# Optimization experiments

Measured on AMD Instinct MI355X. Metric: run time of the kernel, lower is better.

## Reference

```python
"""Hybrid bidirectional diffusion / flow-matching backbone over latent tokens with an un-noised context prefix.

Inputs:
  x      (BATCH, SEQ, D_MODEL)      noisy latent tokens, flattened grid: row = t // GRID_W, col = t % GRID_W
  c      (BATCH, D_MODEL)           per-sample conditioning (timestep + pooled condition)
  ctx    (BATCH, CTX_LEN, D_MODEL)  context tokens (no grid, no position)
  c_ctx  (D_MODEL,)                 learned conditioning vector used for the context tokens
  plus per-layer weights (stacked over even / odd layers).
Even layers: GQA (per-head q/k RMSNorm, 2-D axial rotary) and MLA (low-rank q and kv, decoupled
  2-D axial rotary key) as parallel head groups of one combined input projection.
Odd layers: bidirectional chunked GLA (low-rank forget gates, one scan per direction) and FNet-style
  2-D Fourier mixing of channel groups, as parallel groups of one combined input projection.
Every branch output is multiplied by a SiLU gate path, concatenated, and sent through one output projection.
Output: (BATCH, SEQ, D_MODEL) latent stream after the final RMSNorm.
"""
import jax
import jax.numpy as jnp
from jax import lax
import numpy as np

D_MODEL = 4096
BATCH = 2
SEQ = 8192
DEPTH = 2

GRID_W = 64
CTX_LEN = 256
ROPE_THETA = 10000.0
Q_BLOCK = 128
EPS = 1e-6

GQA_HEADS = 16
GQA_KV_HEADS = 4
GQA_HEAD_DIM = 128
MLA_HEADS = 16
MLA_Q_LORA = 1024
MLA_KV_LORA = 512
MLA_NOPE = 128
MLA_ROPE = 64
MLA_V = 128
ATT_MIX = GQA_HEADS * GQA_HEAD_DIM + MLA_HEADS * MLA_V
ATT_SIZES = [GQA_HEADS * GQA_HEAD_DIM, GQA_KV_HEADS * GQA_HEAD_DIM, GQA_KV_HEADS * GQA_HEAD_DIM,
             MLA_Q_LORA, MLA_KV_LORA, MLA_ROPE]
ATT_IN = sum(ATT_SIZES) + ATT_MIX

GLA_HEADS = 6
GLA_DK = 256
GLA_DV = 512
GLA_GATE_RANK = 16
GLA_GATE_TAU = 16.0
GLA_CHUNK = 64
FNET_GROUPS = 4
FNET_DIM = 256
REC_MIX = GLA_HEADS * GLA_DV + FNET_GROUPS * FNET_DIM
REC_SIZES = [GLA_HEADS * GLA_DK, GLA_HEADS * GLA_DK, GLA_HEADS * GLA_DV,
             GLA_GATE_RANK, GLA_GATE_RANK, FNET_GROUPS * FNET_DIM]
REC_IN = sum(REC_SIZES) + REC_MIX

N_EVEN = (DEPTH + 1) // 2
N_ODD = DEPTH // 2


F32 = jnp.float32


def rms_norm(x, g):
    xf = x.astype(F32)
    y = xf * lax.rsqrt(jnp.mean(xf * xf, axis=-1, keepdims=True) + EPS)
    return (y * g.astype(F32)).astype(x.dtype)


def split_cols(p, sizes):
    return jnp.split(p, [int(s) for s in np.cumsum(sizes)], axis=-1)


def axial_rope(n, rot_dim):
    rows = n // GRID_W
    row = jnp.repeat(jnp.arange(rows, dtype=F32), GRID_W)
    col = jnp.tile(jnp.arange(GRID_W, dtype=F32), rows)
    quarter = rot_dim // 4
    inv_freq = ROPE_THETA ** (-jnp.arange(quarter, dtype=F32) / quarter)
    ang = jnp.concatenate([row[:, None] * inv_freq, col[:, None] * inv_freq], axis=-1)
    return jnp.cos(ang), jnp.sin(ang)


def apply_rope(x, rope):
    if rope is None:
        return x
    cos, sin = rope
    cos = cos[None, :, None, :]
    sin = sin[None, :, None, :]
    x1, x2 = jnp.split(x.astype(F32), 2, axis=-1)
    return jnp.concatenate([x1 * cos - x2 * sin, x1 * sin + x2 * cos], axis=-1).astype(x.dtype)


def block_attention(q, k, v, scale):
    b, sq, hkv, grp, dh = q.shape
    nb = sq // Q_BLOCK
    qb = q.reshape(b, nb, Q_BLOCK, hkv, grp, dh).transpose(1, 0, 2, 3, 4, 5)

    def one_block(qblk):
        s = jnp.einsum('bqhgd,bkhd->bhgqk', qblk, k, preferred_element_type=F32) * scale
        p = jax.nn.softmax(s, axis=-1).astype(v.dtype)
        return jnp.einsum('bhgqk,bkhd->bqhgd', p, v)

    o = lax.map(one_block, qb)
    return o.transpose(1, 0, 2, 3, 4, 5).reshape(b, sq, hkv * grp * v.shape[-1])


def attn_prep(h, w_in, qn_g, kn_g, cq_g, ckv_g, w_uq, w_ukv, rope_a, rope_b):
    b, s, _ = h.shape
    qa, ka, va, cq, ckv, kr, gate = split_cols(h @ w_in, ATT_SIZES)
    qa = apply_rope(rms_norm(qa.reshape(b, s, GQA_HEADS, GQA_HEAD_DIM), qn_g), rope_a)
    ka = apply_rope(rms_norm(ka.reshape(b, s, GQA_KV_HEADS, GQA_HEAD_DIM), kn_g), rope_a)
    va = va.reshape(b, s, GQA_KV_HEADS, GQA_HEAD_DIM)
    qb = (rms_norm(cq, cq_g) @ w_uq).reshape(b, s, MLA_HEADS, MLA_NOPE + MLA_ROPE)
    qb = jnp.concatenate([qb[..., :MLA_NOPE], apply_rope(qb[..., MLA_NOPE:], rope_b)], axis=-1)
    kv = (rms_norm(ckv, ckv_g) @ w_ukv).reshape(b, s, MLA_HEADS, MLA_NOPE + MLA_V)
    kr = apply_rope(kr.reshape(b, s, 1, MLA_ROPE), rope_b)
    kb = jnp.concatenate([kv[..., :MLA_NOPE], jnp.broadcast_to(kr, (b, s, MLA_HEADS, MLA_ROPE))], axis=-1)
    vb = kv[..., MLA_NOPE:]
    return qa, ka, va, qb, kb, vb, gate


def attn_mixer(h_lat, h_ctx, w_in, qn_g, kn_g, cq_g, ckv_g, w_uq, w_ukv, w_out, need_ctx):
    n = h_lat.shape[1]
    rope_a = axial_rope(n, GQA_HEAD_DIM)
    rope_b = axial_rope(n, MLA_ROPE)
    qa, ka, va, qb, kb, vb, g = attn_prep(h_lat, w_in, qn_g, kn_g, cq_g, ckv_g, w_uq, w_ukv, rope_a, rope_b)
    qa_c, ka_c, va_c, qb_c, kb_c, vb_c, g_c = attn_prep(h_ctx, w_in, qn_g, kn_g, cq_g, ckv_g, w_uq, w_ukv, None, None)
    group = GQA_HEADS // GQA_KV_HEADS

    def mix(qa, qb, ka, va, kb, vb, g):
        b, s = qa.shape[:2]
        oa = block_attention(qa.reshape(b, s, GQA_KV_HEADS, group, GQA_HEAD_DIM), ka, va, GQA_HEAD_DIM ** -0.5)
        ob = block_attention(qb.reshape(b, s, MLA_HEADS, 1, MLA_NOPE + MLA_ROPE), kb, vb,
                             (MLA_NOPE + MLA_ROPE) ** -0.5)
        y = jnp.concatenate([oa, ob], axis=-1) * jax.nn.silu(g)
        return y @ w_out

    out_lat = mix(qa, qb,
                  jnp.concatenate([ka, ka_c], axis=1), jnp.concatenate([va, va_c], axis=1),
                  jnp.concatenate([kb, kb_c], axis=1), jnp.concatenate([vb, vb_c], axis=1), g)
    out_ctx = mix(qa_c, qb_c, ka_c, va_c, kb_c, vb_c, g_c) if need_ctx else None
    return out_lat, out_ctx


def rec_prep(h, w_in, wg_f, bg_f, wg_b, bg_b):
    b, s, _ = h.shape
    q, k, v, gdf, gdb, u, gate = split_cols(h @ w_in, REC_SIZES)
    q = q.reshape(b, s, GLA_HEADS, GLA_DK) * (GLA_DK ** -0.5)
    k = k.reshape(b, s, GLA_HEADS, GLA_DK)
    v = v.reshape(b, s, GLA_HEADS, GLA_DV)

    def log_gate(gd, w, bias):
        z = (gd @ w + bias).astype(F32)
        return (jax.nn.log_sigmoid(z) / GLA_GATE_TAU).reshape(b, s, GLA_HEADS, GLA_DK)

    lf = log_gate(gdf, wg_f, bg_f)
    lb = log_gate(gdb, wg_b, bg_b)
    u = u.reshape(b, s, FNET_GROUPS, FNET_DIM)
    return q, k, v, lf, lb, u, gate


def gla_scan(q, k, v, lg, s0):
    b, s, h, dk = q.shape
    dv = v.shape[-1]
    nc = s // GLA_CHUNK

    def chunks(t):
        return t.reshape(b, nc, GLA_CHUNK, h, t.shape[-1]).transpose(1, 0, 3, 2, 4)

    mask = jnp.tril(jnp.ones((GLA_CHUNK, GLA_CHUNK), dtype=bool))

    def step(state, inp):
        qc, kc, vc, gc = inp
        qf = qc.astype(F32)
        kf = kc.astype(F32)
        vf = vc.astype(F32)
        cum = jnp.cumsum(gc, axis=2)
        o_inter = jnp.einsum('bhcd,bhde->bhce', qf * jnp.exp(cum), state)
        decay = jnp.exp(jnp.where(mask[:, :, None], cum[:, :, :, None, :] - cum[:, :, None, :, :], -jnp.inf))
        att = jnp.einsum('bhid,bhjd,bhijd->bhij', qf, kf, decay)
        o_intra = jnp.einsum('bhij,bhje->bhie', att, vf)
        last = cum[:, :, -1, :]
        state = jnp.exp(last)[..., None] * state + jnp.einsum(
            'bhcd,bhce->bhde', kf * jnp.exp(last[:, :, None, :] - cum), vf)
        return state, o_inter + o_intra

    state, o = lax.scan(step, s0, (chunks(q), chunks(k), chunks(v), chunks(lg)))
    o = o.transpose(1, 0, 3, 2, 4).reshape(b, s, h, dv).astype(v.dtype)
    return o, state


def gla_bidir(q, k, v, lf, lb, sf0, sb0):
    of, sf = gla_scan(q, k, v, lf, sf0)
    ob, sb = gla_scan(jnp.flip(q, 1), jnp.flip(k, 1), jnp.flip(v, 1), jnp.flip(lb, 1), sb0)
    return of + jnp.flip(ob, 1), sf, sb


def fourier_mix(u):
    return jnp.fft.fft2(u.astype(F32), axes=(1, 3), norm='ortho').real.astype(u.dtype)


def rec_mixer(h_lat, h_ctx, w_in, wg_f, bg_f, wg_b, bg_b, on_g, w_out, need_ctx):
    q, k, v, lf, lb, u, g = rec_prep(h_lat, w_in, wg_f, bg_f, wg_b, bg_b)
    qc, kc, vc, lfc, lbc, uc, gc = rec_prep(h_ctx, w_in, wg_f, bg_f, wg_b, bg_b)
    zero = jnp.zeros((h_ctx.shape[0], GLA_HEADS, GLA_DK, GLA_DV), F32)
    o_ctx, s_f, s_b = gla_bidir(qc, kc, vc, lfc, lbc, zero, zero)
    o_lat, _, _ = gla_bidir(q, k, v, lf, lb, s_f, s_b)

    def finish(o, u, g):
        b, s = o.shape[:2]
        o = rms_norm(o, on_g).reshape(b, s, GLA_HEADS * GLA_DV)
        f = fourier_mix(u).reshape(b, s, FNET_GROUPS * FNET_DIM)
        return (jnp.concatenate([o, f], axis=-1) * jax.nn.silu(g)) @ w_out

    out_lat = finish(o_lat, u, g)
    out_ctx = finish(o_ctx, uc, gc) if need_ctx else None
    return out_lat, out_ctx


def setup_inputs(seed: int = 0) -> dict:
    key = jax.random.key(seed)
    ks = iter(jax.random.split(key, 32))
    D = D_MODEL

    def nrm(shape, std):
        return jax.random.normal(next(ks), shape, jnp.float32) * std

    def gain(shape):
        return 1.0 + nrm(shape, 0.02)

    return {
        'x': nrm((BATCH, SEQ, D), 1.0),
        'c': nrm((BATCH, D), 1.0),
        'ctx': nrm((BATCH, CTX_LEN, D), 1.0),
        'c_ctx': nrm((D,), 1.0),
        'norm_g': gain((DEPTH, D)),
        'ada_w': nrm((DEPTH, D, 3 * D), 0.5 * D ** -0.5),
        'ada_b': nrm((DEPTH, 3 * D), 0.02),
        'att_w_in': nrm((N_EVEN, D, ATT_IN), D ** -0.5),
        'att_qn_g': gain((N_EVEN, GQA_HEAD_DIM)),
        'att_kn_g': gain((N_EVEN, GQA_HEAD_DIM)),
        'mla_cq_g': gain((N_EVEN, MLA_Q_LORA)),
        'mla_ckv_g': gain((N_EVEN, MLA_KV_LORA)),
        'mla_w_uq': nrm((N_EVEN, MLA_Q_LORA, MLA_HEADS * (MLA_NOPE + MLA_ROPE)), MLA_Q_LORA ** -0.5),
        'mla_w_ukv': nrm((N_EVEN, MLA_KV_LORA, MLA_HEADS * (MLA_NOPE + MLA_V)), MLA_KV_LORA ** -0.5),
        'att_w_out': nrm((N_EVEN, ATT_MIX, D), ATT_MIX ** -0.5),
        'rec_w_in': nrm((N_ODD, D, REC_IN), D ** -0.5),
        'gla_wg_f': nrm((N_ODD, GLA_GATE_RANK, GLA_HEADS * GLA_DK), GLA_GATE_RANK ** -0.5),
        'gla_bg_f': nrm((N_ODD, GLA_HEADS * GLA_DK), 0.1),
        'gla_wg_b': nrm((N_ODD, GLA_GATE_RANK, GLA_HEADS * GLA_DK), GLA_GATE_RANK ** -0.5),
        'gla_bg_b': nrm((N_ODD, GLA_HEADS * GLA_DK), 0.1),
        'gla_on_g': gain((N_ODD, GLA_DV)),
        'rec_w_out': nrm((N_ODD, REC_MIX, D), REC_MIX ** -0.5),
        'final_g': gain((D,)),
    }


def reference(x, c, ctx, c_ctx, norm_g, ada_w, ada_b, att_w_in, att_qn_g, att_kn_g, mla_cq_g, mla_ckv_g,
              mla_w_uq, mla_w_ukv, att_w_out, rec_w_in, gla_wg_f, gla_bg_f, gla_wg_b, gla_bg_b, gla_on_g,
              rec_w_out, final_g):
    x_ctx = ctx
    for layer in range(DEPTH):
        need_ctx = layer < DEPTH - 1
        mod = jax.nn.silu(c) @ ada_w[layer] + ada_b[layer]
        shift, scale, gate = jnp.split(mod[:, None, :], 3, axis=-1)
        mod_c = jax.nn.silu(c_ctx) @ ada_w[layer] + ada_b[layer]
        shift_c, scale_c, gate_c = jnp.split(mod_c, 3, axis=-1)
        h = rms_norm(x, norm_g[layer]) * (1.0 + scale) + shift
        hc = rms_norm(x_ctx, norm_g[layer]) * (1.0 + scale_c) + shift_c
        i = layer // 2
        if layer % 2 == 0:
            y, yc = attn_mixer(h, hc, att_w_in[i], att_qn_g[i], att_kn_g[i], mla_cq_g[i], mla_ckv_g[i],
                               mla_w_uq[i], mla_w_ukv[i], att_w_out[i], need_ctx)
        else:
            y, yc = rec_mixer(h, hc, rec_w_in[i], gla_wg_f[i], gla_bg_f[i], gla_wg_b[i], gla_bg_b[i],
                              gla_on_g[i], rec_w_out[i], need_ctx)
        x = x + gate * y
        if need_ctx:
            x_ctx = x_ctx + gate_c * yc
    return rms_norm(x, final_g)
```

## Files before the change

### kernel.hip

```cpp
#define MODE 4
#define ATT_PP 0
#include <hip/hip_runtime.h>
#include <cstdio>
#include <cstdint>
namespace fk {
#define LAS __attribute__((address_space(3)))
#define GAS __attribute__((address_space(1)))
typedef unsigned short bf16_t;
typedef short bf16x8 __attribute__((ext_vector_type(8)));
typedef short s16x4 __attribute__((ext_vector_type(4)));
typedef float f32x2 __attribute__((ext_vector_type(2)));
typedef float f32x4 __attribute__((ext_vector_type(4)));
typedef float f32x8 __attribute__((ext_vector_type(8)));
typedef float f32x16 __attribute__((ext_vector_type(16)));
typedef unsigned u32x2 __attribute__((ext_vector_type(2)));
typedef unsigned u32x4 __attribute__((ext_vector_type(4)));

constexpr int NWAVES = 8, NTHR = 512;
constexpr int D = 4096, NB = 2, S = 8192, CTX = 256, SB = S + CTX  , M = NB * SB  , NPANEL = M / 256  , PPB = SB / 256  ;
constexpr float EPS = 1e-6f;

__device__ __forceinline__ unsigned cvt_pk_bf16(float lo, float hi) { unsigned r; asm volatile("v_cvt_pk_bf16_f32 %0, %1, %2" : "=v"(r) : "v"(lo), "v"(hi)); return r; }
__device__ __forceinline__ float bf_lo(unsigned w) { return __uint_as_float(w << 16); }
__device__ __forceinline__ float bf_hi(unsigned w) { return __uint_as_float(w & 0xffff0000u); }
__device__ __forceinline__ float bf2f(bf16_t b) { return __uint_as_float(((unsigned)b) << 16); }
__device__ __forceinline__ float fast_silu(float x) { return x * __builtin_amdgcn_rcpf(1.f + __expf(-x)); }
__device__ __forceinline__ float wave_sum(float v) {
#pragma unroll
    for (int o = 1; o < 64; o <<= 1) v += __shfl_xor(v, o);
    return v;
}
#define LDS_WAIT() asm volatile("s_waitcnt lgkmcnt(0)" ::: "memory")
#define VM_WAIT() asm volatile("s_waitcnt vmcnt(0)" ::: "memory")

#define XB_TMO      128
#define XB_XCNT(j)  (256  + 64 * (j))
#define XB_XSUB(j)  (1280 + 64 * (j))
#define XB_XGEN(j)  (2304 + 64 * (j))
#define XB_TOP      3328
#define XB_TOPGEN   3392
#define XCD_BAR_WORDS 3456
#define XB_SPIN_CAP (1u << 24)
__device__ __forceinline__ unsigned xb_ld(unsigned* p)              { return __hip_atomic_load(p, __ATOMIC_RELAXED, __HIP_MEMORY_SCOPE_AGENT); }
__device__ __forceinline__ unsigned xb_add(unsigned* p, unsigned v) { return __hip_atomic_fetch_add(p, v, __ATOMIC_RELAXED, __HIP_MEMORY_SCOPE_AGENT); }
__device__ __forceinline__ unsigned xb_xcc_id() { return (unsigned)__builtin_amdgcn_s_getreg((3 << 11) | 20) & 0xFu; }
#define XB_SPIN(cond, bar) do { unsigned _sp = 0; while (cond) { __builtin_amdgcn_s_sleep(1); \
    if ((++_sp & 255u) == 0u) { if (xb_ld(&(bar)[XB_TMO])) break; if (_sp > XB_SPIN_CAP) { atomicAdd(&(bar)[XB_TMO], 1u); break; } } } } while (0)
struct XcdBarrier { unsigned* bar; unsigned x; volatile LAS unsigned* st; };
__device__ __forceinline__ XcdBarrier xcd_barrier_post(unsigned* bar, volatile LAS unsigned* st) {
    XcdBarrier b; b.bar = bar; b.x = xb_xcc_id(); b.st = st;
    if (threadIdx.x == 0) (void)xb_add(&bar[XB_XCNT(b.x)], 1u);
    return b;
}
__device__ __forceinline__ void xcd_barrier_complete(unsigned* bar, unsigned x, unsigned& nloc, unsigned& nx) {
    const unsigned G = gridDim.x * gridDim.y * gridDim.z;
    unsigned sum, cnt, mine, sp = 0u;
    for (;;) {
        sum = 0u; cnt = 0u; mine = 0u;
#pragma unroll
        for (unsigned j = 0; j < 16; ++j) { const unsigned c = xb_ld(&bar[XB_XCNT(j)]); sum += c; cnt += (c > 0u) ? 1u : 0u; mine = (j == x) ? c : mine; }
        if (sum == G) break;
        __builtin_amdgcn_s_sleep(1);
        if ((++sp & 255u) == 0u) { if (xb_ld(&bar[XB_TMO])) break; if (sp > XB_SPIN_CAP) { atomicAdd(&bar[XB_TMO], 1u); break; } }
    }
    nloc = mine > 0u ? mine : 1u; nx = cnt > 0u ? cnt : 1u;
}
__device__ __forceinline__ void xcd_barrier(const XcdBarrier& b) {
    asm volatile("s_waitcnt vmcnt(0)" ::: "memory");
    __syncthreads();
    if (threadIdx.x == 0) {
        unsigned* bar = b.bar;
        __builtin_amdgcn_s_waitcnt(0);
        unsigned nloc = b.st[0], nx = b.st[1];
        if (nloc == 0u) { xcd_barrier_complete(bar, b.x, nloc, nx); b.st[0] = nloc; b.st[1] = nx; }
        const unsigned old = xb_add(&bar[XB_XSUB(b.x)], 1u);
        const unsigned gen = old / nloc;
        if (old + 1u == (gen + 1u) * nloc) {
            __builtin_amdgcn_fence(__ATOMIC_RELEASE, "agent");
            asm volatile("s_waitcnt vmcnt(0)" ::: "memory");
            const unsigned og = xb_add(&bar[XB_TOP], 1u);
            const unsigned tg = og / nx;
            if (og + 1u == (tg + 1u) * nx) xb_add(&bar[XB_TOPGEN], 1u);
            else XB_SPIN(xb_ld(&bar[XB_TOPGEN]) == tg, bar);
            __builtin_amdgcn_fence(__ATOMIC_ACQUIRE, "agent");
            xb_add(&bar[XB_XGEN(b.x)], 1u);
            asm volatile("s_waitcnt vmcnt(0)" ::: "memory");
        } else {
            XB_SPIN(xb_ld(&bar[XB_XGEN(b.x)]) == gen, bar);
            __builtin_amdgcn_fence(__ATOMIC_ACQUIRE, "agent");
            asm volatile("s_waitcnt vmcnt(0)" ::: "memory");
        }
    }
    __syncthreads();
}

constexpr int BM = 256, BK = 64, HALF = 128, HTB = HALF * BK * 2, STAGE_BYTES = 8 * HTB, NXCD = 8, WGM = 8;
__host__ __device__ __forceinline__ int lds_byte(int r, int c) { const int st = (r >> 4) * 2 + (c >> 5), rr = r & 15, cc = c & 31, ob = rr * 64 + cc * 2; return st * 1024 + (ob ^ (((ob >> 9) & 1) << 5)); }
__host__ __device__ __forceinline__ void stage_rc(int b, int& R, int& C) { const int st = b / 1024, sb = b % 1024, swz = sb ^ (((sb >> 9) & 1) << 5); R = (st >> 1) * 16 + swz / 64; C = (st & 1) * 32 + (swz % 64) / 2; }
__host__ __device__ __forceinline__ int perm32(int rho) { const int n = rho >> 4, i = rho & 15; return 8 * (i >> 2) + 4 * n + (i & 3); }
struct Unit { int pm, pn, ko; };
struct Gemm { const bf16_t* A; const bf16_t* Bt; int K, lda, ldb; };
struct Order {
    int nM, nN, nwg, G, c, skip;
    __device__ void init(int nM_, int nN_, int G_, int c_, int skip_) { nM = nM_; nN = nN_; nwg = nM * nN; G = G_; c = c_; skip = skip_; }
    __device__ bool next(int i, Unit& u) const {
        const long L = (long)i * G + c; if (L >= nwg) return false;
        int wgid = (int)L; { const int q = nwg / NXCD, r = nwg % NXCD, xcd = wgid % NXCD, off = wgid / NXCD; wgid = (xcd < r ? xcd * (q + 1) : r * (q + 1) + (xcd - r) * q) + off; }
        const int nig = WGM * nN, gid = wgid / nig, fm = gid * WGM, gsz = (nM - fm) < WGM ? (nM - fm) : WGM;
        int pm = fm + ((wgid % nig) % gsz); if (skip && pm >= 32) pm += 1;
        u.pm = pm; u.pn = (wgid % nig) / gsz; u.ko = 0; return true;
    }
};
struct OrderKr {
    int bid;
    __device__ bool next(int i, Unit& u) const {
        int L; if (bid >= 196) { if (i >= 8) return false; L = (bid - 196) * 8 + i; } else { if (i >= 1 || bid >= 48) return false; L = 480 + bid; }
        u.pm = L >> 3; u.pn = 0; u.ko = (L & 7) * 512; return true;
    }
};
struct OrderL0t {
    Order base; int G, c;
    __device__ bool next(int i, Unit& u) const { const int L = i * G + c; if (L < 2244) return base.next(i, u); if (L < 2304) { u.pm = L - 2244; u.pn = 34; u.ko = 0; return true; } return false; }
};
struct OrderKr6 {
    int bid;
    __device__ bool next(int i, Unit& u) const { if (i >= 1 || bid >= 48) return false; u.pm = 60 + (bid >> 3); u.pn = 0; u.ko = (bid & 7) * 512; return true; }
};
struct OrderCtx {
    int bid;
    __device__ bool next(int i, Unit& u) const { if (i >= 1) return false; u.pm = 32 + 33 * (bid >> 7); u.pn = (bid >> 3) & 15; u.ko = (bid & 7) * 512; return true; }
};
template <class Epi, class Sched>
__device__ __forceinline__ void gemm_phase(LAS unsigned char* lds, const Gemm g, const Sched& S, const Epi& E) {
    const int tid = threadIdx.x, wid = __builtin_amdgcn_readfirstlane(tid >> 6), lane = tid & 63, wr = wid >> 2, wc = wid & 3, fr = lane & 15, fq = lane >> 4;
    const int K = g.K, nt = K / BK;
    unsigned voffA[2], voffB[2];
#pragma unroll
    for (int i = 0; i < 2; ++i) { int R, C; stage_rc(tid * 16 + i * 8192, R, C); const int Rb = Epi::PERM ? ((R & ~31) + perm32(R & 31)) : R;
        voffA[i] = (unsigned)(R * g.lda + C) * 2u; voffB[i] = (unsigned)(Rb * g.ldb + C) * 2u; }
    const size_t kstep = (size_t)(BK * 2);
    const size_t hstepA = (size_t)HALF * g.lda * 2, hstepB = (size_t)HALF * g.ldb * 2;
    const size_t tstepA = 2 * hstepA, tstepB = 2 * hstepB;
    const unsigned ldsw = (unsigned)wid * 1024u;
    const int aoff = lds_byte(wr * 64 + fr, fq * 8), boff = lds_byte(wc * 32 + fr, fq * 8);
#define PG8_SA(b, h) (((b) * 2 + (h)) * HTB)
#define PG8_SB(b, h) ((4 + (b) * 2 + (h)) * HTB)
#define PG8_STAGE(bufoff, gbase, voff) do { _Pragma("unroll") for (int _i = 0; _i < 2; ++_i) \
        __builtin_amdgcn_global_load_lds((const unsigned*)((const char*)(gbase) + (voff)[_i]), (LAS unsigned*)(lds + (bufoff) + ldsw + _i * 8192), 16, 0, 0); } while (0)
#define PG8_LDA(dst, b, h) do { _Pragma("unroll") for (int m = 0; m < 4; ++m) _Pragma("unroll") for (int k = 0; k < 2; ++k) dst[m][k] = *(const LAS bf16x8*)(lds + PG8_SA(b, h) + aoff + m * 2048 + k * 1024); } while (0)
#define PG8_LDB(dst, b, h) do { _Pragma("unroll") for (int n = 0; n < 2; ++n) _Pragma("unroll") for (int k = 0; k < 2; ++k) dst[n][k] = *(const LAS bf16x8*)(lds + PG8_SB(b, h) + boff + n * 2048 + k * 1024); } while (0)
#define PG8_MMA(ai, bj, At, Bt) do { __builtin_amdgcn_s_setprio(1); _Pragma("unroll") for (int m = 0; m < 4; ++m) _Pragma("unroll") for (int n = 0; n < 2; ++n) _Pragma("unroll") for (int k = 0; k < 2; ++k) \
        acc[ai][bj][m][n] = __builtin_amdgcn_mfma_f32_16x16x32_bf16(Bt[n][k], At[m][k], acc[ai][bj][m][n], 0, 0, 0); __builtin_amdgcn_s_setprio(0); } while (0)
#define PG8_WAIT_V(n) asm volatile("s_waitcnt vmcnt(" #n ")" ::: "memory")
#define PG8_WAIT_L(n) asm volatile("s_waitcnt lgkmcnt(" #n ")" ::: "memory")
#define PG8_BAR __builtin_amdgcn_s_barrier()
#define PG8_SCHED __builtin_amdgcn_sched_barrier(0)
    Unit cur, nxt; int ui = 0;
    if (!S.next(0, cur)) return;
    f32x4 acc[2][2][4][2];
#pragma unroll
    for (int a = 0; a < 2; ++a)
#pragma unroll
        for (int b = 0; b < 2; ++b)
#pragma unroll
            for (int m = 0; m < 4; ++m)
#pragma unroll
                for (int n = 0; n < 2; ++n) acc[a][b][m][n] = (f32x4){0.f, 0.f, 0.f, 0.f};
    bf16x8 At[4][2], B0[2][2], B1[2][2];
    const char* cA = (const char*)g.A + (size_t)cur.pm * tstepA + (size_t)cur.ko * 2; const char* cB = (const char*)g.Bt + (size_t)cur.pn * tstepB + (size_t)cur.ko * 2;
    PG8_STAGE(PG8_SB(0, 0), cB, voffB); PG8_STAGE(PG8_SB(0, 1), cB + hstepB, voffB); PG8_STAGE(PG8_SA(0, 0), cA, voffA); PG8_STAGE(PG8_SA(0, 1), cA + hstepA, voffA);
    if (wr == 1) PG8_BAR;
    PG8_WAIT_V(2); PG8_BAR;
    PG8_STAGE(PG8_SB(1, 0), cB + kstep, voffB); PG8_STAGE(PG8_SA(1, 0), cA + kstep, voffA); PG8_STAGE(PG8_SB(1, 1), cB + hstepB + kstep, voffB);
    PG8_WAIT_V(6); PG8_BAR;
    for (;;) {
        const bool has_next = S.next(ui + 1, nxt);
        const char* nA = has_next ? (const char*)g.A + (size_t)nxt.pm * tstepA + (size_t)nxt.ko * 2 : cA; const char* nB = has_next ? (const char*)g.Bt + (size_t)nxt.pn * tstepB + (size_t)nxt.ko * 2 : cB;
        for (int t = 0; t < nt; t += 2) {
            const bool last = (t == nt - 2);
            const char* a1 = cA + (size_t)(t + 1) * kstep;
            const char* a2 = last ? nA : cA + (size_t)(t + 2) * kstep; const char* b2 = last ? nB : cB + (size_t)(t + 2) * kstep;
            const char* a3 = a2 + kstep; const char* b3 = b2 + kstep;
            PG8_LDB(B0, 0, 0); PG8_LDB(B1, 0, 1); PG8_SCHED; PG8_LDA(At, 0, 0); PG8_STAGE(PG8_SA(1, 1), a1 + hstepA, voffA);
            PG8_WAIT_V(8); PG8_WAIT_L(0); PG8_BAR; PG8_MMA(0, 0, At, B0); PG8_MMA(0, 1, At, B1); PG8_BAR; PG8_SCHED;
            PG8_LDA(At, 0, 1); PG8_STAGE(PG8_SB(0, 0), b2, voffB); PG8_STAGE(PG8_SB(0, 1), b2 + hstepB, voffB); PG8_STAGE(PG8_SA(0, 0), a2, voffA);
            PG8_WAIT_V(8); PG8_WAIT_L(0); PG8_BAR; PG8_MMA(1, 0, At, B0); PG8_MMA(1, 1, At, B1); PG8_BAR; PG8_SCHED;
            PG8_LDB(B0, 1, 0); PG8_LDB(B1, 1, 1); PG8_SCHED; PG8_LDA(At, 1, 0); PG8_STAGE(PG8_SA(0, 1), a2 + hstepA, voffA);
            PG8_WAIT_V(8); PG8_WAIT_L(0); PG8_BAR; PG8_MMA(0, 0, At, B0); PG8_MMA(0, 1, At, B1); PG8_BAR; PG8_SCHED;
            PG8_LDA(At, 1, 1); PG8_STAGE(PG8_SB(1, 0), b3, voffB); PG8_STAGE(PG8_SB(1, 1), b3 + hstepB, voffB); PG8_STAGE(PG8_SA(1, 0), a3, voffA);
            PG8_WAIT_V(8); PG8_WAIT_L(0); PG8_BAR; PG8_MMA(1, 0, At, B0); PG8_MMA(1, 1, At, B1); PG8_BAR; PG8_SCHED;
        }
        if (wr == 0) PG8_BAR;
        E(acc, cur, wr, wc, fr, fq);
        if (!has_next) break;
#pragma unroll
        for (int a = 0; a < 2; ++a)
#pragma unroll
            for (int b = 0; b < 2; ++b)
#pragma unroll
                for (int m = 0; m < 4; ++m)
#pragma unroll
                    for (int n = 0; n < 2; ++n) acc[a][b][m][n] = (f32x4){0.f, 0.f, 0.f, 0.f};
        cur = nxt; cA = nA; cB = nB; ++ui;
        if (wr == 1) PG8_BAR;
    }
    PG8_WAIT_V(0);
    PG8_BAR;
#undef PG8_SA
#undef PG8_SB
#undef PG8_STAGE
#undef PG8_LDA
#undef PG8_LDB
#undef PG8_MMA
#undef PG8_WAIT_V
#undef PG8_WAIT_L
#undef PG8_BAR
#undef PG8_SCHED
}
}
namespace fk {
constexpr size_t MiB = 1u << 20;
constexpr size_t WS_CTL = 0;
constexpr size_t WS_MOD = 1 * MiB;
constexpr size_t WS_ROPEA = 2 * MiB;
constexpr size_t WS_ROPEB = 2 * MiB + 64 * 1024;
constexpr size_t WS_CS = 2 * MiB + 128 * 1024;
constexpr size_t WS_SSQ = 3 * MiB;
constexpr size_t WS_KR = 4 * MiB;
constexpr size_t WS_GD = 7 * MiB;
constexpr size_t WS_GAM = 1391 * MiB;
constexpr size_t WS_AT = 14 * MiB;
constexpr size_t WS_W1T = 40 * MiB;
constexpr size_t WS_WUQ = 110 * MiB;
constexpr size_t WS_WUKV = 116 * MiB;
constexpr size_t WS_WO = 120 * MiB;
constexpr size_t WS_W4T = 152 * MiB;
constexpr size_t WS_WO2 = 242 * MiB;
constexpr size_t WS_DM = 274 * MiB;
constexpr size_t WS_H = 402 * MiB;
constexpr size_t WS_L = 534 * MiB;
constexpr size_t WS_A1 = WS_L;
constexpr size_t WS_CQKV = WS_L + 99 * MiB;
constexpr size_t WS_G0 = WS_L + 149 * MiB;
constexpr size_t WS_QB = WS_L + 281 * MiB;
constexpr size_t WS_KVB = WS_L + 380 * MiB;
constexpr size_t WS_Y0 = WS_L + 512 * MiB;
constexpr size_t WS_QK1 = WS_L;
constexpr size_t WS_V1 = WS_L + 99 * MiB;
constexpr size_t WS_U1 = WS_L + 198 * MiB;
constexpr size_t WS_G1 = WS_L + 231 * MiB;
constexpr size_t WS_QT = WS_L + 363 * MiB;
constexpr size_t WS_KT = WS_L + 462 * MiB;
constexpr size_t WS_VT = WS_L + 561 * MiB;
constexpr size_t WS_AB = WS_L + 660 * MiB;
constexpr size_t WS_VTF = WS_L + 726 * MiB;
constexpr size_t WS_O00 = WS_QK1, WS_O01 = WS_V1;
constexpr size_t WS_O10 = WS_L + 758 * MiB, WS_O11 = WS_H;
constexpr size_t WS_BF = 1398 * MiB;
constexpr size_t WS_PCS = WS_VTF;
constexpr size_t WS_F4096 = WS_SSQ;
constexpr size_t WS_Y1 = WS_QT;
constexpr size_t WS_LEND = WS_L + 758 * MiB;
constexpr size_t WS_PART = WS_L + 660 * MiB;
constexpr size_t WS_X1C = 1448 * MiB;
constexpr size_t WS_TOTAL = 1456 * MiB;
static_assert(WS_O10 + 99 * MiB <= WS_GAM && WS_GAM + 7 * MiB <= WS_BF && WS_BF + 34 * MiB <= WS_X1C && WS_QT + 132 * MiB <= WS_VT, "ws map");
constexpr int CW_BAR = 4096;

constexpr int LDS_STAGE = 0;
constexpr int LDS_X = 151552;
constexpr int LDS_MISC = 159744;
constexpr int LDS_BYTES = 160256;

struct Args { const float* in[23]; float* out; unsigned char* ws; int ph_lo, ph_hi, var, pad; };

struct Frame { LAS unsigned char* lds; int tid, lane, wave, G, bid; };

__device__ __forceinline__ int map_w1(int n) {
    if (n < 2560) { const int h = n >> 7, p = n & 127; return h * 128 + (p >> 1) + 64 * (p & 1); }
    if (n < 4608) return n;
    if (n < 8704) return 4672 + (n - 4608);
    if (n < 8768) { const int p = n - 8704; return 4608 + (p >> 1) + 32 * (p & 1); }
    return -1;
}
__device__ __forceinline__ int map_uq(int n) { const int h = n / 192, w = n % 192; if (w < 128) return n; const int p = w - 128; return h * 192 + 128 + (p >> 1) + 32 * (p & 1); }
__device__ __forceinline__ int map_w4(int n) {
    if (n < 6144) return n;
    if (n < 7168) return 6176 + (n - 6144);
    if (n < 11264) return 7200 + (n - 7168);
    if (n < 11296) return 6144 + (n - 11264);
    return -1;
}
__device__ __forceinline__ void tr_item(const float* W, int K, int Nsrc, bf16_t* WT, LAS float* scr, int k0, int n0, int lane, int srccol, const float* kscale, float cscale) {
#pragma unroll
    for (int i = 0; i < 32; ++i) { const int kk = 2 * i + (lane >> 5); float v = srccol >= 0 ? W[(size_t)(k0 + kk) * Nsrc + srccol] : 0.f;
        v *= kscale ? cscale * kscale[k0 + kk] : cscale; scr[kk * 33 + (lane & 31)] = v; }
    LDS_WAIT(); asm volatile("" ::: "memory");
    const int c = lane & 7;
#pragma unroll
    for (int j = 0; j < 4; ++j) { const int n = (lane >> 3) + 8 * j; const LAS float* s = scr + (8 * c) * 33 + n;
        u32x4 o; o.x = cvt_pk_bf16(s[0 * 33], s[1 * 33]); o.y = cvt_pk_bf16(s[2 * 33], s[3 * 33]); o.z = cvt_pk_bf16(s[4 * 33], s[5 * 33]); o.w = cvt_pk_bf16(s[6 * 33], s[7 * 33]);
        *(u32x4*)(WT + (size_t)(n0 + n) * K + k0 + 8 * c) = o; }
    LDS_WAIT(); asm volatile("" ::: "memory");
}
__device__ __forceinline__ void mod_gemv(const Frame& F, const Args& a, int l0, int nl, int wg0, int nwg) {
    if (F.bid < wg0) return;
    LAS float* sc = (LAS float*)(F.lds + 72 * 1024);
    LAS float* red = (LAS float*)(F.lds + 120 * 1024);
    __syncthreads();
    for (int i = F.tid; i < 3 * D; i += NTHR) { const float v = i < 2 * D ? a.in[1][i] : a.in[3][i - 2 * D]; sc[i] = v / (1.f + expf(-v)); }
    __syncthreads();
    float* mod = (float*)(a.ws + WS_MOD);
    const int rsub = F.lane >> 3, c4 = (F.lane & 7) * 4;
    for (int u = F.bid - wg0; u < 384 * nl; u += nwg) {
        const int l = l0 + u / 384, n0 = (u % 384) * 32;
        const float* W = a.in[5] + (size_t)l * D * 12288 + n0 + c4;
        f32x4 a0 = {0.f, 0.f, 0.f, 0.f}, a1 = a0, a2 = a0;
        const int kb = F.wave * 512 + rsub;
#pragma unroll 8
        for (int k = kb; k < kb + 512; k += 8) { const f32x4 w = *(const f32x4*)(W + (size_t)k * 12288); a0 += w * sc[k]; a1 += w * sc[D + k]; a2 += w * sc[2 * D + k]; }
#pragma unroll
        for (int o = 8; o < 64; o <<= 1) {
#pragma unroll
            for (int i = 0; i < 4; ++i) { a0[i] += __shfl_xor(a0[i], o); a1[i] += __shfl_xor(a1[i], o); a2[i] += __shfl_xor(a2[i], o); } }
        if (F.lane < 8) { *(LAS f32x4*)(red + (F.wave * 3 + 0) * 32 + c4) = a0; *(LAS f32x4*)(red + (F.wave * 3 + 1) * 32 + c4) = a1; *(LAS f32x4*)(red + (F.wave * 3 + 2) * 32 + c4) = a2; }
        __syncthreads();
        if (F.tid < 96) { const int r = F.tid >> 5, cl = F.tid & 31; float sm = 0.f;
#pragma unroll
            for (int w = 0; w < 8; ++w) sm += red[(w * 3 + r) * 32 + cl];
            mod[(l * 3 + r) * 12288 + n0 + cl] = sm + a.in[6][l * 12288 + n0 + cl]; }
        __syncthreads();
    }
}
__device__ __forceinline__ void p0_prologue(const Frame& F, const Args& a) {
    unsigned char* ws = a.ws;
    mod_gemv(F, a, 0, 2, 0, F.G);
    __syncthreads();
    {
        LAS float* scr = (LAS float*)(F.lds + F.wave * 8448);
        const int gw = F.bid * NWAVES + F.wave, NGW = F.G * NWAVES;
        constexpr int I0 = 64 * 280, I1 = 16 * 96, I2 = 8 * 128;
        constexpr int NIT = I0 + I1 + I2;
        for (int it = gw; it < NIT; it += NGW) {
            int r = it; const int cl = F.lane & 31;
            if (r < I0) { const int nb = r % 280, kb = r / 280; tr_item(a.in[7], 4096, 8768, (bf16_t*)(ws + WS_W1T), scr, kb * 64, nb * 32, F.lane, map_w1(nb * 32 + cl), nullptr, 1.f); continue; } r -= I0;
            if (r < I1) { const int nb = r % 96, kb = r / 96; tr_item(a.in[12], 1024, 3072, (bf16_t*)(ws + WS_WUQ), scr, kb * 64, nb * 32, F.lane, map_uq(nb * 32 + cl), a.in[10], 1.f); continue; } r -= I1;
            { const int nb = r % 128, kb = r / 128; tr_item(a.in[13], 512, 4096, (bf16_t*)(ws + WS_WUKV), scr, kb * 64, nb * 32, F.lane, nb * 32 + cl, a.in[11], 1.f); }
        }
    }
    {
        const int gt = F.bid * NTHR + F.tid, NGT = F.G * NTHR;
        f32x2* ra = (f32x2*)(ws + WS_ROPEA); f32x2* rb = (f32x2*)(ws + WS_ROPEB); bf16_t* cs = (bf16_t*)(ws + WS_CS);
        for (int i = gt; i < 128 * 32; i += NGT) { const int pos = i >> 5, fi = i & 31; const float ang = (float)pos * powf(10000.f, -(float)fi / 32.f); ra[i] = (f32x2){cosf(ang), sinf(ang)}; }
        for (int i = gt; i < 128 * 16; i += NGT) { const int pos = i >> 4, fi = i & 15; const float ang = (float)pos * powf(10000.f, -(float)fi / 16.f); rb[i] = (f32x2){cosf(ang), sinf(ang)}; }
        for (int i = gt; i < 512 * 256; i += NGT) { const int m = i >> 8, c = i & 255, l = m & 255; const float x = (float)((l * c) & 255) * (2.f / 256.f);
            const float v = (m < 256) ? cospif(x) : sinpif(x); cs[i] = (bf16_t)(cvt_pk_bf16(v, 0.f) & 0xffffu); }
    }
}
__device__ __forceinline__ void late_convert(const Frame& F, const Args& a, int w0, int nw, int which) {
    const int gw = F.bid * NWAVES + F.wave - w0; if (gw < 0) return;
    LAS float* scr = (LAS float*)(F.lds + F.wave * 8448);
    constexpr int I3 = 64 * 128, I4 = 64 * 360;
    if (which == 0) { for (int it = gw; it < I3; it += nw) { const int nb = it % 128, kb = it / 128; tr_item(a.in[14], 4096, 4096, (bf16_t*)(a.ws + WS_WO), scr, kb * 64, nb * 32, F.lane, nb * 32 + (F.lane & 31), nullptr, 1.f); } }
    else { for (int it = gw; it < I4; it += nw) { const int nb = it % 360, kb = it / 360; tr_item(a.in[15], 4096, 11296, (bf16_t*)(a.ws + WS_W4T), scr, kb * 64, nb * 32, F.lane, map_w4(nb * 32 + (F.lane & 31)), nullptr, nb * 32 < 1536 ? 0.0625f : 1.f); } }
}
__device__ __forceinline__ void wo2_convert(const Frame& F, const Args& a, int w0, int nw) {
    __syncthreads();
    LAS float* scr = (LAS float*)(F.lds + F.wave * 8448);
    const int gw = F.bid * NWAVES + F.wave - w0;
    for (int it = gw; it < 64 * 128; it += nw) { const int nb = it % 128, kb = it / 128; tr_item(a.in[21], 4096, 4096, (bf16_t*)(a.ws + WS_WO2), scr, kb * 64, nb * 32, F.lane, nb * 32 + (F.lane & 31), nullptr, 1.f); }
}
constexpr int FKP = 4224;
__device__ __forceinline__ void dm_gen(const Frame& F, bf16_t* dm, int w0, int nw) {
    for (int r = w0; r < 8192; r += nw) { const int half = r >> 12, k = r & 4095;
        for (int q = F.tid; q < FKP / 8; q += NTHR) { float v[8];
#pragma unroll
            for (int j = 0; j < 8; ++j) { const int kk = q * 8 + j; const float x = (float)((k * kk) & 8191) * (1.f / 8192.f);
                v[j] = half == 0 ? (kk <= 4096 ? __builtin_amdgcn_cosf(x) : 0.f) : ((kk >= 1 && kk <= 4095) ? __builtin_amdgcn_sinf(x) : 0.f); }
            u32x4 o; o.x = cvt_pk_bf16(v[0], v[1]); o.y = cvt_pk_bf16(v[2], v[3]); o.z = cvt_pk_bf16(v[4], v[5]); o.w = cvt_pk_bf16(v[6], v[7]);
            *(u32x4*)(dm + (size_t)r * FKP + q * 8) = o; }
    }
}
__device__ __forceinline__ void hnorm_phase(const Frame& F, const float* xlat, const float* xctx, const float* g, const float* modl, bf16_t* H) {
    LAS f32x4* MA = (LAS f32x4*)F.lds;
    __syncthreads();
    for (int i = F.tid; i < 3 * 1024; i += NTHR) { const int r = i >> 10, n4 = i & 1023;
        const f32x4 gg = *((const f32x4*)g + n4), scl = *((const f32x4*)(modl + (size_t)r * 12288 + D) + n4), sh = *((const f32x4*)(modl + (size_t)r * 12288) + n4);
        MA[(r * 2 + 0) * 1024 + n4] = gg * (scl + 1.f); MA[(r * 2 + 1) * 1024 + n4] = sh; }
    __syncthreads();
    const int base = F.bid * (M / 256);
    for (int i0 = F.wave; i0 < M / 256; i0 += 16) {
        const int rot = (F.bid * 5) % (M / 256);
        const bool hasB = (i0 + 8) < M / 256;
        const int mA = base + (i0 + rot) % (M / 256), mB = base + (i0 + 8 + rot) % (M / 256);
        const int bA = mA / SB, rA = mA % SB, bB = hasB ? mB / SB : bA, rB = hasB ? mB % SB : rA;
        const float* srcA = rA < S ? xlat + ((size_t)bA * S + rA) * D : xctx + ((size_t)bA * CTX + (rA - S)) * D;
        const float* srcB = rB < S ? xlat + ((size_t)bB * S + rB) * D : xctx + ((size_t)bB * CTX + (rB - S)) * D;
        const LAS f32x4* mA_ = MA + (rA < S ? bA : 2) * 2048 + F.lane; const LAS f32x4* mB_ = MA + (rB < S ? bB : 2) * 2048 + F.lane;
        const f32x4* xa = (const f32x4*)srcA + F.lane; const f32x4* xb = (const f32x4*)srcB + F.lane;
        f32x4 va[16], vb[16]; float sa = 0.f, sb = 0.f;
#pragma unroll
        for (int j = 0; j < 16; ++j) va[j] = __builtin_nontemporal_load(xa + 64 * j);
#pragma unroll
        for (int j = 0; j < 16; ++j) vb[j] = __builtin_nontemporal_load(xb + 64 * j);
#pragma unroll
        for (int j = 0; j < 16; ++j) sa += (va[j].x * va[j].x + va[j].y * va[j].y) + (va[j].z * va[j].z + va[j].w * va[j].w);
#pragma unroll
        for (int j = 0; j < 16; ++j) sb += (vb[j].x * vb[j].x + vb[j].y * vb[j].y) + (vb[j].z * vb[j].z + vb[j].w * vb[j].w);
        const float rsa = 1.0f / sqrtf(wave_sum(sa) * (1.f / D) + EPS), rsb = 1.0f / sqrtf(wave_sum(sb) * (1.f / D) + EPS);
        u32x2* oa = (u32x2*)(H + (size_t)mA * D) + F.lane; u32x2* ob = (u32x2*)(H + (size_t)(hasB ? mB : mA) * D) + F.lane;
#pragma unroll
        for (int j = 0; j < 16; ++j) {
            { const f32x4 h = va[j] * rsa * mA_[64 * j] + mA_[1024 + 64 * j]; u32x2 w; w.x = cvt_pk_bf16(h.x, h.y); w.y = cvt_pk_bf16(h.z, h.w); oa[64 * j] = w; }
            if (hasB) { const f32x4 h = vb[j] * rsb * mB_[64 * j] + mB_[1024 + 64 * j]; u32x2 w; w.x = cvt_pk_bf16(h.x, h.y); w.y = cvt_pk_bf16(h.z, h.w); ob[64 * j] = w; } }
    }
    __syncthreads();
}
__device__ __forceinline__ u32x4 pack8(const f32x4 a, const f32x4 b) { u32x4 w; w.x = cvt_pk_bf16(a[0], a[1]); w.y = cvt_pk_bf16(a[2], a[3]); w.z = cvt_pk_bf16(b[0], b[1]); w.w = cvt_pk_bf16(b[2], b[3]); return w; }
__device__ __forceinline__ f32x4 rope2(const f32x4 v, const f32x4 cs) {
    return (f32x4){v[0] * cs[0] - v[1] * cs[1], v[0] * cs[1] + v[1] * cs[0], v[2] * cs[2] - v[3] * cs[3], v[2] * cs[3] + v[3] * cs[2]};
}
struct EpiL0 {
    static constexpr bool PERM = true;
    bf16_t* A1; bf16_t* CQKV; bf16_t* G0; bf16_t* KRb; float* SSQ; const float* qn_g; const float* kn_g; const float* ropeA; const float* ropeB; LAS float* X;
    __device__ __forceinline__ void operator()(const f32x4 (&acc)[2][2][4][2], const Unit& u, int wr, int wc, int fr, int fq) const {
        const int pn = u.pn, pb = u.pm % PPB; const bool lat = pb < 32;
        const int rowl0 = wr * 64 + fr; const size_t row0 = (size_t)u.pm * 256 + rowl0; const int cl = wc * 32 + 8 * fq;
        if (pn < 10) {
            const float* g = pn < 8 ? qn_g : kn_g; f32x4 gv[2];
#pragma unroll
            for (int n = 0; n < 2; ++n)
#pragma unroll
                for (int i = 0; i < 4; ++i) { const int p = cl + 4 * n + i; gv[n][i] = g[(p >> 1) + 64 * (p & 1)]; }
#pragma unroll
            for (int ai = 0; ai < 2; ++ai)
#pragma unroll
                for (int m = 0; m < 4; ++m)
#pragma unroll
                    for (int bj = 0; bj < 2; ++bj) { const f32x4 x0 = acc[ai][bj][m][0], x1 = acc[ai][bj][m][1];
                        float s = (x0[0] * x0[0] + x0[1] * x0[1]) + (x0[2] * x0[2] + x0[3] * x0[3]) + (x1[0] * x1[0] + x1[1] * x1[1]) + (x1[2] * x1[2] + x1[3] * x1[3]);
                        s += __shfl_xor(s, 16); s += __shfl_xor(s, 32);
                        if (fq == 0) X[((ai * 128 + rowl0 + 16 * m) * 2 + bj) * 4 + wc] = s; }
            LDS_WAIT(); __builtin_amdgcn_s_barrier(); asm volatile("" ::: "memory");
#pragma unroll
            for (int ai = 0; ai < 2; ++ai)
#pragma unroll
                for (int m = 0; m < 4; ++m) { const int rowl = ai * 128 + rowl0 + 16 * m; const int grow = 4 * pb + 2 * ai + wr, gcol = 16 * m + fr;
                    const int pos = wc < 2 ? grow : gcol;
#pragma unroll
                    for (int bj = 0; bj < 2; ++bj) { const f32x4 p4 = *(const LAS f32x4*)&X[(rowl * 2 + bj) * 4];
                        const float rs = 1.0f / sqrtf(((p4[0] + p4[1]) + (p4[2] + p4[3])) * (1.f / 128.f) + EPS);
                        f32x4 v0 = acc[ai][bj][m][0] * rs * gv[0], v1 = acc[ai][bj][m][1] * rs * gv[1];
                        if (lat) { const int fi = (16 * wc + 4 * fq) & 31; const f32x4 c0 = *(const f32x4*)(ropeA + (pos * 32 + fi) * 2), c1 = *(const f32x4*)(ropeA + (pos * 32 + fi + 2) * 2);
                            v0 = rope2(v0, c0); v1 = rope2(v1, c1); }
                        *(u32x4*)(A1 + (row0 + ai * 128 + 16 * m) * 3072 + pn * 256 + bj * 128 + cl) = pack8(v0, v1); } }
        } else if (pn < 12) {
#pragma unroll
            for (int ai = 0; ai < 2; ++ai)
#pragma unroll
                for (int m = 0; m < 4; ++m)
#pragma unroll
                    for (int bj = 0; bj < 2; ++bj) *(u32x4*)(A1 + (row0 + ai * 128 + 16 * m) * 3072 + pn * 256 + bj * 128 + cl) = pack8(acc[ai][bj][m][0], acc[ai][bj][m][1]);
        } else if (pn < 18) {
#pragma unroll
            for (int ai = 0; ai < 2; ++ai)
#pragma unroll
                for (int m = 0; m < 4; ++m) { float s = 0.f;
#pragma unroll
                    for (int bj = 0; bj < 2; ++bj) { const f32x4 x0 = acc[ai][bj][m][0], x1 = acc[ai][bj][m][1];
                        s += (x0[0] * x0[0] + x0[1] * x0[1]) + (x0[2] * x0[2] + x0[3] * x0[3]) + (x1[0] * x1[0] + x1[1] * x1[1]) + (x1[2] * x1[2] + x1[3] * x1[3]);
                        *(u32x4*)(CQKV + (row0 + ai * 128 + 16 * m) * 1536 + (pn - 12) * 256 + bj * 128 + cl) = pack8(x0, x1); }
                    s += __shfl_xor(s, 16); s += __shfl_xor(s, 32);
                    if (fq == 0) X[(ai * 128 + rowl0 + 16 * m) * 4 + wc] = s; }
            LDS_WAIT(); __builtin_amdgcn_s_barrier(); asm volatile("" ::: "memory");
            if (wc == 0 && fq == 0) {
#pragma unroll
                for (int ai = 0; ai < 2; ++ai)
#pragma unroll
                    for (int m = 0; m < 4; ++m) { const f32x4 p4 = *(const LAS f32x4*)&X[(ai * 128 + rowl0 + 16 * m) * 4];
                        SSQ[(row0 + ai * 128 + 16 * m) * 8 + (pn - 12)] = (p4[0] + p4[1]) + (p4[2] + p4[3]); } }
        } else if (pn < 34) {
#pragma unroll
            for (int ai = 0; ai < 2; ++ai)
#pragma unroll
                for (int m = 0; m < 4; ++m)
#pragma unroll
                    for (int bj = 0; bj < 2; ++bj) { f32x4 x0 = acc[ai][bj][m][0], x1 = acc[ai][bj][m][1];
#pragma unroll
                        for (int i = 0; i < 4; ++i) { x0[i] = fast_silu(x0[i]); x1[i] = fast_silu(x1[i]); }
                        *(u32x4*)(G0 + (row0 + ai * 128 + 16 * m) * 4096 + (pn - 18) * 256 + bj * 128 + cl) = pack8(x0, x1); }
        } else {
            if (wc < 2) {
#pragma unroll
                for (int ai = 0; ai < 2; ++ai)
#pragma unroll
                    for (int m = 0; m < 4; ++m) { const int grow = 4 * pb + 2 * ai + wr, gcol = 16 * m + fr; const int pos = wc < 1 ? grow : gcol;
                        f32x4 v0 = acc[ai][0][m][0], v1 = acc[ai][0][m][1];
                        if (lat) { const int fi = (4 * fq) & 15; const f32x4 c0 = *(const f32x4*)(ropeB + (pos * 16 + fi) * 2), c1 = *(const f32x4*)(ropeB + (pos * 16 + fi + 2) * 2);
                            v0 = rope2(v0, c0); v1 = rope2(v1, c1); }
                        *(u32x4*)(KRb + (row0 + ai * 128 + 16 * m) * 64 + cl) = pack8(v0, v1); } }
        }
    }
};
template <int UPM> struct EpiUp {
    static constexpr bool PERM = true;
    bf16_t* O; int ld; const float* SSQ; const float* ropeB;
    __device__ __forceinline__ void operator()(const f32x4 (&acc)[2][2][4][2], const Unit& u, int wr, int wc, int fr, int fq) const {
        const int pb = u.pm % PPB; const bool lat = pb < 32;
        const int rowl0 = wr * 64 + fr; const size_t row0 = (size_t)u.pm * 256 + rowl0;
#pragma unroll
        for (int ai = 0; ai < 2; ++ai)
#pragma unroll
            for (int m = 0; m < 4; ++m) { const size_t row = row0 + ai * 128 + 16 * m; float rs;
                if (UPM == 0) { const f32x4 p4 = *(const f32x4*)(SSQ + row * 8); rs = 1.0f / sqrtf(((p4[0] + p4[1]) + (p4[2] + p4[3])) * (1.f / 1024.f) + EPS); }
                else { const f32x2 p2 = *(const f32x2*)(SSQ + row * 8 + 4); rs = 1.0f / sqrtf((p2[0] + p2[1]) * (1.f / 512.f) + EPS); }
                const int grow = 4 * pb + 2 * ai + wr, gcol = 16 * m + fr;
#pragma unroll
                for (int bj = 0; bj < 2; ++bj) { const int c0 = u.pn * 256 + bj * 128 + wc * 32 + 8 * fq;
                    f32x4 v0 = acc[ai][bj][m][0] * rs, v1 = acc[ai][bj][m][1] * rs;
                    if (UPM == 0) { const int w = c0 % 192;
                        if (lat && w >= 128) { const int p = w - 128; const int pos = p < 32 ? grow : gcol; const int fi = (p >> 1) & 15;
                            const f32x4 c0v = *(const f32x4*)(ropeB + (pos * 16 + fi) * 2), c1v = *(const f32x4*)(ropeB + (pos * 16 + fi + 2) * 2);
                            v0 = rope2(v0, c0v); v1 = rope2(v1, c1v); } }
                    *(u32x4*)(O + row * ld + c0) = pack8(v0, v1); } }
    }
};
struct EpiPartKr {
    static constexpr bool PERM = true;
    float* P;
    __device__ __forceinline__ void operator()(const f32x4 (&acc)[2][2][4][2], const Unit& u, int wr, int wc, int fr, int fq) const {
        if (wc >= 2) return;
        float* base = P + ((size_t)(u.ko >> 9) * M + (size_t)u.pm * 256 + wr * 64 + fr) * 64 + wc * 32 + 8 * fq;
#pragma unroll
        for (int ai = 0; ai < 2; ++ai)
#pragma unroll
            for (int m = 0; m < 4; ++m) { float* p = base + (size_t)(ai * 128 + 16 * m) * 64; *(f32x4*)p = acc[ai][0][m][0]; *(f32x4*)(p + 4) = acc[ai][0][m][1]; }
    }
};
struct EpiPartCtx {
    static constexpr bool PERM = false;
    float* P;
    __device__ __forceinline__ void operator()(const f32x4 (&acc)[2][2][4][2], const Unit& u, int wr, int wc, int fr, int fq) const {
        float* base = P + ((size_t)(u.ko >> 9) * 512 + (size_t)(u.pm / PPB) * 256 + wr * 64 + fr) * D + u.pn * 256 + wc * 32 + 4 * fq;
#pragma unroll
        for (int ai = 0; ai < 2; ++ai)
#pragma unroll
            for (int m = 0; m < 4; ++m)
#pragma unroll
                for (int bj = 0; bj < 2; ++bj)
#pragma unroll
                    for (int n = 0; n < 2; ++n) *(f32x4*)(base + (size_t)(ai * 128 + 16 * m) * D + bj * 128 + n * 16) = acc[ai][bj][m][n];
    }
};
__device__ __forceinline__ void kr_finalize(const Frame& F, const float* P, const float* ropeB, bf16_t* KRb, int m0, int nrows) {
    for (int it = F.bid * NTHR + F.tid; it < nrows * 8; it += F.G * NTHR) {
        const int m = m0 + (it >> 3), c8 = it & 7; f32x4 v0 = {0.f, 0.f, 0.f, 0.f}, v1 = v0;
#pragma unroll
        for (int ks = 0; ks < 8; ++ks) { const float* p = P + ((size_t)ks * M + m) * 64 + c8 * 8; v0 += *(const f32x4*)p; v1 += *(const f32x4*)(p + 4); }
        const int r = m % SB;
        if (r < S) { const int pos = c8 < 4 ? (r >> 6) : (r & 63), fi = (4 * c8) & 15;
            v0 = rope2(v0, *(const f32x4*)(ropeB + (pos * 16 + fi) * 2)); v1 = rope2(v1, *(const f32x4*)(ropeB + (pos * 16 + fi + 2) * 2)); }
        *(u32x4*)(KRb + (size_t)m * 64 + c8 * 8) = pack8(v0, v1);
    }
}
struct EpiRes {
    static constexpr bool PERM = false;
    const float* xlat; const float* xctx; const float* modl; float* olat; float* octx;
    __device__ __forceinline__ void operator()(const f32x4 (&acc)[2][2][4][2], const Unit& u, int wr, int wc, int fr, int fq) const {
        const int b = u.pm / PPB, pb = u.pm % PPB; const bool lat = pb < 32;
        const size_t r0 = lat ? ((size_t)b * S + 256 * pb) : ((size_t)b * CTX);
        const float* src = (lat ? xlat : xctx) + r0 * D; float* dst = (lat ? olat : octx) + r0 * D;
        const float* gt = modl + (size_t)(lat ? b : 2) * 12288 + 2 * D;
        const int rowl0 = wr * 64 + fr, col0 = u.pn * 256 + wc * 32 + 4 * fq;
        f32x4 gv[2][2];
#pragma unroll
        for (int bj = 0; bj < 2; ++bj)
#pragma unroll
            for (int n = 0; n < 2; ++n) gv[bj][n] = *(const f32x4*)(gt + col0 + bj * 128 + n * 16);
#pragma unroll
        for (int ai = 0; ai < 2; ++ai)
#pragma unroll
            for (int m = 0; m < 4; ++m) { const size_t off = (size_t)(ai * 128 + rowl0 + 16 * m) * D + col0;
#pragma unroll
                for (int bj = 0; bj < 2; ++bj)
#pragma unroll
                    for (int n = 0; n < 2; ++n) { const f32x4 xs = *(const f32x4*)(src + off + bj * 128 + n * 16);
                        *(f32x4*)(dst + off + bj * 128 + n * 16) = xs + gv[bj][n] * acc[ai][bj][m][n]; }
                if (m & 1) asm volatile("" ::: "memory"); }
    }
};

struct EpiResB {
    static constexpr bool PERM = false;
    const float* xlat; const float* modl; bf16_t* o;
    __device__ __forceinline__ void operator()(const f32x4 (&acc)[2][2][4][2], const Unit& u, int wr, int wc, int fr, int fq) const {
        const int b = u.pm / PPB, pb = u.pm % PPB;
        const size_t r0 = (size_t)b * S + 256 * pb;
        const float* src = xlat + r0 * D; bf16_t* dst = o + r0 * D;
        const float* gt = modl + (size_t)b * 12288 + 2 * D;
        const int rowl0 = wr * 64 + fr, col0 = u.pn * 256 + wc * 32 + 4 * fq;
        f32x4 gv[2][2];
#pragma unroll
        for (int bj = 0; bj < 2; ++bj)
#pragma unroll
            for (int n = 0; n < 2; ++n) gv[bj][n] = *(const f32x4*)(gt + col0 + bj * 128 + n * 16);
#pragma unroll
        for (int ai = 0; ai < 2; ++ai)
#pragma unroll
            for (int m = 0; m < 4; ++m) { const size_t off = (size_t)(ai * 128 + rowl0 + 16 * m) * D + col0;
#pragma unroll
                for (int bj = 0; bj < 2; ++bj)
#pragma unroll
                    for (int n = 0; n < 2; ++n) { const f32x4 xs = *(const f32x4*)(src + off + bj * 128 + n * 16); const f32x4 h = xs + gv[bj][n] * acc[ai][bj][m][n];
                        u32x2 w; w.x = cvt_pk_bf16(h.x, h.y); w.y = cvt_pk_bf16(h.z, h.w); *(u32x2*)(dst + off + bj * 128 + n * 16) = w; }
                if (m & 1) asm volatile("" ::: "memory"); }
    }
};

#ifndef ATT_PVSM_A
#define ATT_PVSM_A 0
#endif
#ifndef ATT_PVSM_B
#define ATT_PVSM_B 0
#endif
#ifndef ATT_PRIO
#define ATT_PRIO 0
#endif
namespace att {
using bf16 = unsigned short;
constexpr int   D = 128, NW = 8, QBLK = 32, KVBLK = 64;
constexpr float THR = 8.f;
constexpr size_t SHM_V = KVBLK * D * 2;
#define KSWZ(row, colB) ((row) * 256 + ((colB) ^ (((row) & 7) << 4)))
#define SBAR() __builtin_amdgcn_sched_barrier(0)
#define PIN(x) asm volatile("" : "+v"(x))
__device__ __forceinline__ int crow(int r, int hi) { return (r & 3) + 8 * (r >> 2) + 4 * hi; }
__device__ __forceinline__ unsigned cvtpk(float lo, float hi) {
  unsigned r; asm volatile("v_cvt_pk_bf16_f32 %0, %1, %2" : "=v"(r) : "v"(lo), "v"(hi)); return r;
}
template <typename TIn> struct Stage;
template <> struct Stage<bf16>  { using T = bf16x8;
  __device__ static __forceinline__ T ld8(const bf16* p) { return *reinterpret_cast<const bf16x8*>(p); }
  __device__ static __forceinline__ bf16x8 tobf(T x) { return x; } };
template <> struct Stage<float> { using T = f32x8;
  __device__ static __forceinline__ T ld8(const float* p) { return *reinterpret_cast<const f32x8*>(p); }
  __device__ static __forceinline__ bf16x8 tobf(T x) {
    u32x4 w = {cvtpk(x[0], x[1]), cvtpk(x[2], x[3]), cvtpk(x[4], x[5]), cvtpk(x[6], x[7])}; return *reinterpret_cast<bf16x8*>(&w); } };

template <int DQK> __device__ __forceinline__ void partialSM(f32x16& p0, f32x16& p1, float& m_reg, float& mn, float& alpha) {
  constexpr float SCALE = DQK == 128 ? 0.088388347648318440f : 0.072168783648703220f;
  constexpr float C = SCALE * 1.4426950408889634f;
  float pmax = p0[0]; for (int r = 1; r < 16; ++r) pmax = fmaxf(pmax, p0[r]); for (int r = 0; r < 16; ++r) pmax = fmaxf(pmax, p1[r]);
  { auto rr = __builtin_amdgcn_permlane32_swap(__float_as_uint(pmax), __float_as_uint(pmax), false, false);
    pmax = fmaxf(__uint_as_float(rr[0]), __uint_as_float(rr[1])); }
  if (__builtin_expect(__all(pmax - m_reg <= THR / SCALE), 1)) { mn = m_reg; alpha = 1.f; }
  else { mn = fmaxf(m_reg, pmax); alpha = __builtin_amdgcn_exp2f((m_reg - mn) * C); m_reg = mn; }
  float mnC = -mn * C;
  for (int r = 0; r < 16; ++r) p0[r] = fmaf(p0[r], C, mnC); for (int r = 0; r < 16; ++r) p1[r] = fmaf(p1[r], C, mnC);
  for (int r = 0; r < 16; ++r) p0[r] = __builtin_amdgcn_exp2f(p0[r]);
}
__device__ __forceinline__ void finishSM(f32x16& p0, f32x16& p1, float alpha, float& l_reg, bf16x8& pa0, bf16x8& pa1, bf16x8& pa2, bf16x8& pa3) {
  for (int r = 0; r < 16; ++r) p1[r] = __builtin_amdgcn_exp2f(p1[r]);
  float ps = 0; for (int r = 0; r < 16; ++r) ps += p0[r]; for (int r = 0; r < 16; ++r) ps += p1[r];
  { auto rr = __builtin_amdgcn_permlane32_swap(__float_as_uint(ps), __float_as_uint(ps), false, false);
    ps = __uint_as_float(rr[0]) + __uint_as_float(rr[1]); }
  l_reg = l_reg * alpha + ps;
#define PK4(P, BASE, OUT) do { unsigned a0 = cvtpk(P[BASE + 0], P[BASE + 1]), a1 = cvtpk(P[BASE + 2], P[BASE + 3]);   \
    unsigned b0 = cvtpk(P[BASE + 4], P[BASE + 5]), b1 = cvtpk(P[BASE + 6], P[BASE + 7]);                              \
    auto r0 = __builtin_amdgcn_permlane32_swap(a0, b0, false, false); auto r1 = __builtin_amdgcn_permlane32_swap(a1, b1, false, false); \
    u32x4 w = {r0[0], r1[0], r0[1], r1[1]}; OUT = *reinterpret_cast<bf16x8*>(&w); } while (0)
  PK4(p0, 0, pa0); PK4(p0, 8, pa1); PK4(p1, 0, pa2); PK4(p1, 8, pa3);
#undef PK4
}
__device__ __forceinline__ void fin_nop(f32x16& p0, f32x16& p1, bf16x8& pa0, bf16x8& pa1, bf16x8& pa2, bf16x8& pa3) {
#define PK4(P, BASE, OUT) do { unsigned a0 = cvtpk(P[BASE + 0], P[BASE + 1]), a1 = cvtpk(P[BASE + 2], P[BASE + 3]);   \
    unsigned b0 = cvtpk(P[BASE + 4], P[BASE + 5]), b1 = cvtpk(P[BASE + 6], P[BASE + 7]);                              \
    auto r0 = __builtin_amdgcn_permlane32_swap(a0, b0, false, false); auto r1 = __builtin_amdgcn_permlane32_swap(a1, b1, false, false); \
    u32x4 w = {r0[0], r1[0], r0[1], r1[1]}; OUT = *reinterpret_cast<bf16x8*>(&w); } while (0)
  PK4(p0, 0, pa0); PK4(p0, 8, pa1); PK4(p1, 0, pa2); PK4(p1, 8, pa3);
#undef PK4
}
#ifndef ATT_KSW15
#define ATT_KSW15 1
#endif
#define KSWZK(row, KP) (ATT_KSW15 ? ((KP) == 256 ? ((row) & 15) : (((row) >> 1) & 7)) : ((row) & 7))
#define KSWZP(row, colB, KP) ((row) * (KP) + ((colB) ^ (KSWZK(row, KP) << 4)))
template <int DQK, int NQR> __device__ __forceinline__ void qkt(f32x16& p0, f32x16& p1, const bf16* Ks, const bf16x8* qr, int r32, int hi, const char* qx) {
  p0 = f32x16{}; p1 = f32x16{};
  for (int d0 = NQR; d0 < DQK / 16; ++d0) { int cb = (d0 * 16 + hi * 8) * 2;
    bf16x8 qv = *reinterpret_cast<const bf16x8*>(qx + (d0 - NQR) * 1024);
    bf16x8 b0 = *reinterpret_cast<const bf16x8*>((const char*)Ks + KSWZP(r32, cb, DQK * 2));
    bf16x8 b1 = *reinterpret_cast<const bf16x8*>((const char*)Ks + KSWZP(32 + r32, cb, DQK * 2));
    p0 = __builtin_amdgcn_mfma_f32_32x32x16_bf16(b0, qv, p0, 0, 0, 0);
    p1 = __builtin_amdgcn_mfma_f32_32x32x16_bf16(b1, qv, p1, 0, 0, 0); }
  for (int d0 = 0; d0 < NQR; ++d0) { int cb = (d0 * 16 + hi * 8) * 2;
    bf16x8 b0 = *reinterpret_cast<const bf16x8*>((const char*)Ks + KSWZP(r32, cb, DQK * 2));
    bf16x8 b1 = *reinterpret_cast<const bf16x8*>((const char*)Ks + KSWZP(32 + r32, cb, DQK * 2));
    p0 = __builtin_amdgcn_mfma_f32_32x32x16_bf16(b0, qr[d0], p0, 0, 0, 0);
    p1 = __builtin_amdgcn_mfma_f32_32x32x16_bf16(b1, qr[d0], p1, 0, 0, 0); }
}
__device__ __forceinline__ int v_st(int k, int c) { const int kk = (k & ~0xC) | ((k & 4) << 1) | ((k & 8) >> 1); return ((kk >> 3) * 4 + (c >> 5)) * 512 + ((kk & 7) * 32 + (c & 31)) * 2; }
__device__ __forceinline__ int v_rd_base(int lane) { return ((lane & 3) << 3) | (((lane >> 2) & 3) << 6) | (((lane >> 4) & 1) << 5) | (((lane >> 5) & 1) << 8); }
constexpr int v_rd_off(int d0, int ks, int half) { return d0 * 512 + ks * 4096 + half * 2048; }
template <int OFF> __device__ __forceinline__ s16x4 tr_read(int vb) {
  s16x4 r; asm volatile("ds_read_b64_tr_b16 %0, %1 offset:%2" : "=&v"(r) : "v"(vb), "i"(OFF) : "memory"); return r;
}
template <int D0> __device__ __forceinline__ void pv_one(f32x16& od, int vb, bf16x8 pa0, bf16x8 pa1, bf16x8 pa2, bf16x8 pa3) {
  const s16x4 l0 = tr_read<v_rd_off(D0, 0, 0)>(vb), h0 = tr_read<v_rd_off(D0, 0, 1)>(vb), l1 = tr_read<v_rd_off(D0, 1, 0)>(vb), h1 = tr_read<v_rd_off(D0, 1, 1)>(vb);
  const s16x4 l2 = tr_read<v_rd_off(D0, 2, 0)>(vb), h2 = tr_read<v_rd_off(D0, 2, 1)>(vb), l3 = tr_read<v_rd_off(D0, 3, 0)>(vb), h3 = tr_read<v_rd_off(D0, 3, 1)>(vb);
  asm volatile("s_waitcnt lgkmcnt(0)" ::: "memory"); SBAR();
#define PK(L, H) (bf16x8){L[0], L[1], L[2], L[3], H[0], H[1], H[2], H[3]}
#if ATT_PRIO
  __builtin_amdgcn_s_setprio(1);
#endif
  od = __builtin_amdgcn_mfma_f32_32x32x16_bf16(pa0, PK(l0, h0), od, 0, 0, 0);
  od = __builtin_amdgcn_mfma_f32_32x32x16_bf16(pa1, PK(l1, h1), od, 0, 0, 0);
  od = __builtin_amdgcn_mfma_f32_32x32x16_bf16(pa2, PK(l2, h2), od, 0, 0, 0);
  od = __builtin_amdgcn_mfma_f32_32x32x16_bf16(pa3, PK(l3, h3), od, 0, 0, 0);
#if ATT_PRIO
  __builtin_amdgcn_s_setprio(0);
#endif
#undef PK
}
__device__ __forceinline__ void pv_d0(f32x16* o, int vb, bf16x8 pa0, bf16x8 pa1, bf16x8 pa2, bf16x8 pa3) {
  pv_one<0>(o[0], vb, pa0, pa1, pa2, pa3); pv_one<1>(o[1], vb, pa0, pa1, pa2, pa3); pv_one<2>(o[2], vb, pa0, pa1, pa2, pa3); pv_one<3>(o[3], vb, pa0, pa1, pa2, pa3);
}

struct VFrag { s16x4 l0, h0, l1, h1, l2, h2, l3, h3; };
template <int D0> __device__ __forceinline__ void pv_rd(VFrag& f, int vb) {
  f.l0 = tr_read<v_rd_off(D0, 0, 0)>(vb); f.h0 = tr_read<v_rd_off(D0, 0, 1)>(vb); f.l1 = tr_read<v_rd_off(D0, 1, 0)>(vb); f.h1 = tr_read<v_rd_off(D0, 1, 1)>(vb);
  f.l2 = tr_read<v_rd_off(D0, 2, 0)>(vb); f.h2 = tr_read<v_rd_off(D0, 2, 1)>(vb); f.l3 = tr_read<v_rd_off(D0, 3, 0)>(vb); f.h3 = tr_read<v_rd_off(D0, 3, 1)>(vb);
}
__device__ __forceinline__ void pv_mm(f32x16& od, const VFrag& f, bf16x8 pa0, bf16x8 pa1, bf16x8 pa2, bf16x8 pa3) {
#define PK(L, H) (bf16x8){L[0], L[1], L[2], L[3], H[0], H[1], H[2], H[3]}
  od = __builtin_amdgcn_mfma_f32_32x32x16_bf16(pa0, PK(f.l0, f.h0), od, 0, 0, 0);
  od = __builtin_amdgcn_mfma_f32_32x32x16_bf16(pa1, PK(f.l1, f.h1), od, 0, 0, 0);
  od = __builtin_amdgcn_mfma_f32_32x32x16_bf16(pa2, PK(f.l2, f.h2), od, 0, 0, 0);
  od = __builtin_amdgcn_mfma_f32_32x32x16_bf16(pa3, PK(f.l3, f.h3), od, 0, 0, 0);
#undef PK
}
#define PVWAIT() do { asm volatile("s_waitcnt lgkmcnt(0)" ::: "memory"); SBAR(); } while (0)
template <int DQK> __device__ __forceinline__ void pv_sm(f32x16* o, int vb, bf16x8 pa0, bf16x8 pa1, bf16x8 pa2, bf16x8 pa3, f32x16& p0, f32x16& p1, float& m_reg, float& mn, float& alpha) {
  constexpr float SCALE = DQK == 128 ? 0.088388347648318440f : 0.072168783648703220f;
  constexpr float C = SCALE * 1.4426950408889634f;
  VFrag f;
  pv_rd<0>(f, vb); PVWAIT();
  pv_mm(o[0], f, pa0, pa1, pa2, pa3); pv_rd<1>(f, vb);
  float pmax = p0[0]; for (int r = 1; r < 16; ++r) pmax = fmaxf(pmax, p0[r]); for (int r = 0; r < 16; ++r) pmax = fmaxf(pmax, p1[r]);
  { auto rr = __builtin_amdgcn_permlane32_swap(__float_as_uint(pmax), __float_as_uint(pmax), false, false);
    pmax = fmaxf(__uint_as_float(rr[0]), __uint_as_float(rr[1])); }
  if (__builtin_expect(__all(pmax - m_reg <= THR / SCALE), 1)) { mn = m_reg; alpha = 1.f; }
  else { mn = fmaxf(m_reg, pmax); alpha = __builtin_amdgcn_exp2f((m_reg - mn) * C); m_reg = mn; }
  float mnC = -mn * C; PIN(mnC); PIN(alpha);
  PVWAIT();
  pv_mm(o[1], f, pa0, pa1, pa2, pa3); pv_rd<2>(f, vb);
  { const f32x2 CC = {C, C}, MM = {mnC, mnC};
    for (int r = 0; r < 8; ++r) { f32x2 t = {p0[2 * r], p0[2 * r + 1]}; t = t * CC + MM; PIN(t); p0[2 * r] = t[0]; p0[2 * r + 1] = t[1]; }
    for (int r = 0; r < 8; ++r) { f32x2 t = {p1[2 * r], p1[2 * r + 1]}; t = t * CC + MM; PIN(t); p1[2 * r] = t[0]; p1[2 * r + 1] = t[1]; } }
  PVWAIT();
  pv_mm(o[2], f, pa0, pa1, pa2, pa3); pv_rd<3>(f, vb);
  for (int r = 0; r < 8; ++r) { float t = __builtin_amdgcn_exp2f(p0[r]); PIN(t); p0[r] = t; }
  PVWAIT();
  pv_mm(o[3], f, pa0, pa1, pa2, pa3);
  for (int r = 8; r < 16; ++r) { float t = __builtin_amdgcn_exp2f(p0[r]); PIN(t); p0[r] = t; }
  SBAR();
}

template <typename TQ, int LDQ, int LDK, int LDO, int DQK, int LDK2, int SDEPTH, int NQR, int PRB = 0>
__device__ __forceinline__ void attn_dense_body(const TQ* __restrict__ Qb, const bf16* __restrict__ Kh, const bf16* __restrict__ K2h, const bf16* __restrict__ Vh,
                                                bf16* __restrict__ Ob, const bf16* __restrict__ Gb, int seq, char* lds) {
  constexpr size_t SHM_K = 64 * DQK * 2; constexpr bool X = DQK == 192; constexpr bool PVSM = X ? (ATT_PVSM_B != 0) : (ATT_PVSM_A != 0);
  using St = Stage<bf16>; using SQ = Stage<TQ>;
  int tid_o = threadIdx.x; asm volatile("" : "+v"(tid_o));
  const int tid = tid_o, wid = __builtin_amdgcn_readfirstlane(tid >> 6), lane = tid & 63, r32 = lane & 31, hi = lane >> 5;
  bf16* V_lds = (bf16*)lds; bf16* K_lds = (bf16*)(lds + 2 * SHM_V);
  float* ws = (float*)(lds + 2 * SHM_V + 2 * SHM_K) + wid * 64; float* li_l = ws; float* al_l = ws + 32;
  float m_reg = -1e30f, l_reg = 0; f32x16 o[4] = {}; bf16x8 qr[NQR]; char* qx = lds + 2 * SHM_V + 2 * SHM_K + 2048 + wid * ((DQK / 16 - NQR) * 1024) + lane * 16;
  const TQ* Qw = Qb + (long)(wid * QBLK + r32) * LDQ + hi * 8;
#pragma unroll
  for (int d0 = 0; d0 < NQR; ++d0) qr[d0] = SQ::tobf(SQ::ld8(Qw + d0 * 16));
#pragma unroll
  for (int d0 = NQR; d0 < DQK / 16; ++d0) *reinterpret_cast<bf16x8*>(qx + (d0 - NQR) * 1024) = SQ::tobf(SQ::ld8(Qw + d0 * 16));
  const int sr = tid >> 4, sc = (tid & 15) * 8, vst0 = v_st(sr, sc), vst1 = v_st(32 + sr, sc);
  const int vb0 = (int)(uintptr_t)V_lds + v_rd_base(lane);
  const int sr2 = tid >> 3, sc2 = (tid & 7) * 8;
  struct { typename St::T vs0, vs1, ks0, ks1, ks2; } sr_[SDEPTH];
  constexpr int LDKP = (PRB & 32) ? 128 : LDK;
  const unsigned voff = (unsigned)(sr * LDKP + sc) * 2u, k2off = (unsigned)(sr2 * LDK2 + sc2) * 2u;
#define SLOAD(i, k0) do { const char* vb_ = (const char*)Vh + (size_t)(k0) * (LDKP * 2) + ((PRB & 32) ? (size_t)(k0) * 256 : 0); const char* kb_ = (const char*)Kh + (size_t)(k0) * (LDKP * 2); \
    sr_[i].vs0 = *(const bf16x8*)(vb_ + voff); sr_[i].vs1 = *(const bf16x8*)(vb_ + 32 * LDKP * 2 + voff); \
    sr_[i].ks0 = *(const bf16x8*)(kb_ + voff); sr_[i].ks1 = *(const bf16x8*)(kb_ + 32 * LDKP * 2 + voff); \
    if constexpr (X) sr_[i].ks2 = *(const bf16x8*)((const char*)K2h + (size_t)(k0) * (LDK2 * 2) + k2off); } while (0)
#define SWRITE(b, i) do { *(bf16x8*)((char*)V_lds + (b) * SHM_V + vst0) = St::tobf(sr_[i].vs0);          \
    *(bf16x8*)((char*)V_lds + (b) * SHM_V + vst1) = St::tobf(sr_[i].vs1); int kc = sc * 2;               \
    *(bf16x8*)((char*)K_lds + (b) * SHM_K + KSWZP(sr, kc, DQK * 2)) = St::tobf(sr_[i].ks0);                       \
    *(bf16x8*)((char*)K_lds + (b) * SHM_K + KSWZP(32 + sr, kc, DQK * 2)) = St::tobf(sr_[i].ks1); \
    if constexpr (X) *(bf16x8*)((char*)K_lds + (b) * SHM_K + KSWZP(sr2, 256 + sc2 * 2, DQK * 2)) = St::tobf(sr_[i].ks2); } while (0)
#define SWAIT() do { if constexpr (SDEPTH == 2) { if constexpr (X) asm volatile("s_waitcnt vmcnt(5)" ::: "memory"); else asm volatile("s_waitcnt vmcnt(4)" ::: "memory"); } else asm volatile("s_waitcnt vmcnt(0)" ::: "memory"); } while (0)
#define RESC(a) do { if (__any((a) < 1.f)) { if (hi == 0) al_l[r32] = (a); asm volatile("s_waitcnt lgkmcnt(0)" ::: "memory"); \
    for (int d = 0; d < 4; ++d) for (int r = 0; r < 16; ++r) o[d][r] *= al_l[crow(r, hi)]; } } while (0)
#define QKT_(P0, P1, KS) do { if constexpr ((PRB & 8) != 0) { P0 = f32x16{}; P1 = f32x16{}; for (int r_ = 0; r_ < 16; ++r_) { float t0_ = P0[r_], t1_ = P1[r_]; PIN(t0_); PIN(t1_); P0[r_] = t0_; P1[r_] = t1_; } } \
    else qkt<DQK, NQR>(P0, P1, KS, qr, r32, hi, qx); } while (0)
#define FIN_(P0, P1, AL) do { if constexpr ((PRB & 1) != 0) fin_nop(P0, P1, pa0, pa1, pa2, pa3); else finishSM(P0, P1, AL, l_reg, pa0, pa1, pa2, pa3); } while (0)
#define PVS_(VB, P0, P1, MN, AL) do { \
    if constexpr ((PRB & 4) != 0) { if constexpr ((PRB & 1) != 0) { MN = 0.f; AL = 1.f; } else partialSM<DQK>(P0, P1, m_reg, MN, AL); } \
    else if constexpr ((PRB & 1) != 0) { pv_d0(o, VB, pa0, pa1, pa2, pa3); MN = 0.f; AL = 1.f; } \
    else if constexpr (PVSM) pv_sm<DQK>(o, VB, pa0, pa1, pa2, pa3, P0, P1, m_reg, MN, AL); \
    else { pv_d0(o, VB, pa0, pa1, pa2, pa3); partialSM<DQK>(P0, P1, m_reg, MN, AL); } } while (0)
#define WGB_() do { if constexpr ((PRB & 2) == 0) __syncthreads(); } while (0)
#define SLD_(i, k0) do { if constexpr ((PRB & 16) == 0) SLOAD(i, k0); } while (0)
#define SWR_(bb, i) do { if constexpr ((PRB & 16) == 0) { SWAIT(); SWRITE(bb, i); } } while (0)
  f32x16 pA0, pA1, pB0, pB1; float mnA, mnB, alA, alB; bf16x8 pa0, pa1, pa2, pa3; const int NT = seq / KVBLK;
  constexpr int SE = 0, SO = SDEPTH - 1;
  SLOAD(SE, 0); asm volatile("s_waitcnt vmcnt(0)" ::: "memory"); SWRITE(0, SE); __syncthreads();
  qkt<DQK, NQR>(pA0, pA1, K_lds, qr, r32, hi, qx); partialSM<DQK>(pA0, pA1, m_reg, mnA, alA);
  SLOAD(SO, KVBLK); if constexpr (SDEPTH == 2) { if (2 < NT) SLOAD(SE, 2 * KVBLK); }
  SWAIT(); SWRITE(1, SO); __syncthreads();
  for (int j = 1; j + 1 < NT; j += 2) {
    SBAR(); QKT_(pB0, pB1, (bf16*)((char*)K_lds + SHM_K));
    FIN_(pA0, pA1, alA); SBAR();
    SLD_(SO, (j + SDEPTH) * KVBLK); SBAR();
    PVS_(vb0, pB0, pB1, mnB, alB);
    WGB_(); SWR_(0, SE);
    RESC(alB); WGB_();
    SBAR(); QKT_(pA0, pA1, K_lds);
    FIN_(pB0, pB1, alB); SBAR();
    if (SDEPTH == 1 || j + 3 < NT) SLD_(SE, (j + 1 + SDEPTH) * KVBLK); SBAR();
    PVS_(vb0 + (int)SHM_V, pA0, pA1, mnA, alA);
    WGB_(); SWR_(1, SO);
    RESC(alA); WGB_();
  }
  SBAR(); qkt<DQK, NQR>(pB0, pB1, (bf16*)((char*)K_lds + SHM_K), qr, r32, hi, qx);
  finishSM(pA0, pA1, alA, l_reg, pa0, pa1, pa2, pa3); SBAR();
  if constexpr (PVSM) pv_sm<DQK>(o, vb0, pa0, pa1, pa2, pa3, pB0, pB1, m_reg, mnB, alB); else { pv_d0(o, vb0, pa0, pa1, pa2, pa3); partialSM<DQK>(pB0, pB1, m_reg, mnB, alB); }
  __syncthreads(); RESC(alB);
  finishSM(pB0, pB1, alB, l_reg, pa0, pa1, pa2, pa3); SBAR();
  pv_d0(o, vb0 + (int)SHM_V, pa0, pa1, pa2, pa3);
  if (hi == 0) li_l[r32] = l_reg; asm volatile("s_waitcnt lgkmcnt(0)" ::: "memory");
  float rli[16];
#pragma unroll
  for (int r = 0; r < 16; ++r) rli[r] = __builtin_amdgcn_rcpf(li_l[crow(r, hi)]);
  __syncthreads();
  {
    char* ep = lds + wid * 8704;
    int lane_e = hi * 4 * 272 + r32 * 2; asm volatile("" : "+v"(lane_e));
#pragma unroll
    for (int r = 0; r < 16; ++r) { const int ro = ((r & 3) + 8 * (r >> 2)) * 272;
#pragma unroll
      for (int d0 = 0; d0 < 4; ++d0) *(unsigned short*)(ep + lane_e + ro + d0 * 64) = (unsigned short)(cvtpk(o[d0][r] * rli[r], 0.f) & 0xffffu); }
    asm volatile("s_waitcnt lgkmcnt(0)" ::: "memory");
    int lane_q = lane; asm volatile("" : "+v"(lane_q));
    const int row0 = lane_q >> 4, ch = lane_q & 15;
    unsigned short* Yw = Ob + (long)(wid * QBLK + row0) * LDO + ch * 8; const unsigned short* Gw = Gb + (long)(wid * QBLK + row0) * LDO + ch * 8;
#pragma unroll
    for (int hf = 0; hf < 2; ++hf) { u32x4 gv[4], ov[4];
#pragma unroll
      for (int i = 0; i < 4; ++i) gv[i] = *(const u32x4*)(Gw + (long)(4 * (4 * hf + i)) * LDO);
#pragma unroll
      for (int i = 0; i < 4; ++i) ov[i] = *(const u32x4*)(ep + (row0 + 4 * (4 * hf + i)) * 272 + ch * 16);
#pragma unroll
      for (int i = 0; i < 4; ++i) { u32x4 w;
#pragma unroll
        for (int j = 0; j < 4; ++j) { const float lo = __uint_as_float(ov[i][j] << 16) * __uint_as_float(gv[i][j] << 16), hi2 = __uint_as_float(ov[i][j] & 0xffff0000u) * __uint_as_float(gv[i][j] & 0xffff0000u); w[j] = cvtpk(lo, hi2); }
        *(u32x4*)(Yw + (long)(4 * (4 * hf + i)) * LDO) = w; }
      asm volatile("" ::: "memory"); }
  }
  __syncthreads();
#undef SLOAD
#undef SWRITE
#undef SWAIT
#undef RESC
#undef QKT_
#undef FIN_
#undef PVS_
#undef WGB_
#undef SLD_
#undef SWR_
}

template <typename TQ, int LDQ, int LDK, int LDO, int DQK, int LDK2, int SDEPTH, int NQR>
__device__ __forceinline__ void attn_dense_body3(const TQ* __restrict__ Qb, const bf16* __restrict__ Kh, const bf16* __restrict__ K2h, const bf16* __restrict__ Vh,
                                                bf16* __restrict__ Ob, const bf16* __restrict__ Gb, int seq, char* lds) {
  constexpr size_t SHM_K = 64 * DQK * 2; constexpr bool X = DQK == 192;
  using St = Stage<bf16>; using SQ = Stage<TQ>;
  int tid_o = threadIdx.x; asm volatile("" : "+v"(tid_o));
  const int tid = tid_o, wid = __builtin_amdgcn_readfirstlane(tid >> 6), lane = tid & 63, r32 = lane & 31, hi = lane >> 5;
  bf16* V_lds = (bf16*)lds; bf16* K_lds = (bf16*)(lds + 3 * SHM_V);
  float* ws = (float*)(lds + 3 * SHM_V + 3 * SHM_K) + wid * 64; float* li_l = ws; float* al_l = ws + 32;
  float m_reg = -1e30f, l_reg = 0; f32x16 o[4] = {}; bf16x8 qr[NQR]; char* qx = lds + 3 * SHM_V + 3 * SHM_K + 2048 + wid * ((DQK / 16 - NQR) * 1024) + lane * 16;
  const TQ* Qw = Qb + (long)(wid * QBLK + r32) * LDQ + hi * 8;
#pragma unroll
  for (int d0 = 0; d0 < NQR; ++d0) qr[d0] = SQ::tobf(SQ::ld8(Qw + d0 * 16));
#pragma unroll
  for (int d0 = NQR; d0 < DQK / 16; ++d0) *reinterpret_cast<bf16x8*>(qx + (d0 - NQR) * 1024) = SQ::tobf(SQ::ld8(Qw + d0 * 16));
  const int sr = tid >> 4, sc = (tid & 15) * 8, vst0 = v_st(sr, sc), vst1 = v_st(32 + sr, sc);
  const int vb0 = (int)(uintptr_t)V_lds + v_rd_base(lane);
  const int sr2 = tid >> 3, sc2 = (tid & 7) * 8;
  struct { typename St::T vs0, vs1, ks0, ks1, ks2; } sr_[SDEPTH];
  const unsigned voff = (unsigned)(sr * LDK + sc) * 2u, k2off = (unsigned)(sr2 * LDK2 + sc2) * 2u;
#define SLOAD(i, k0) do { const char* vb_ = (const char*)Vh + (size_t)(k0) * (LDK * 2); const char* kb_ = (const char*)Kh + (size_t)(k0) * (LDK * 2); \
    sr_[i].vs0 = *(const bf16x8*)(vb_ + voff); sr_[i].vs1 = *(const bf16x8*)(vb_ + 32 * LDK * 2 + voff); \
    sr_[i].ks0 = *(const bf16x8*)(kb_ + voff); sr_[i].ks1 = *(const bf16x8*)(kb_ + 32 * LDK * 2 + voff); \
    if constexpr (X) sr_[i].ks2 = *(const bf16x8*)((const char*)K2h + (size_t)(k0) * (LDK2 * 2) + k2off); } while (0)
#define SWRITE(b, i) do { *(bf16x8*)((char*)V_lds + (b) * SHM_V + vst0) = St::tobf(sr_[i].vs0);          \
    *(bf16x8*)((char*)V_lds + (b) * SHM_V + vst1) = St::tobf(sr_[i].vs1); int kc = sc * 2;               \
    *(bf16x8*)((char*)K_lds + (b) * SHM_K + KSWZP(sr, kc, DQK * 2)) = St::tobf(sr_[i].ks0);                       \
    *(bf16x8*)((char*)K_lds + (b) * SHM_K + KSWZP(32 + sr, kc, DQK * 2)) = St::tobf(sr_[i].ks1); \
    if constexpr (X) *(bf16x8*)((char*)K_lds + (b) * SHM_K + KSWZP(sr2, 256 + sc2 * 2, DQK * 2)) = St::tobf(sr_[i].ks2); } while (0)
#define SWAIT() do { if constexpr (SDEPTH == 2) { if constexpr (X) asm volatile("s_waitcnt vmcnt(5)" ::: "memory"); else asm volatile("s_waitcnt vmcnt(4)" ::: "memory"); } else asm volatile("s_waitcnt vmcnt(0)" ::: "memory"); } while (0)
#define RESC(a) do { if (__any((a) < 1.f)) { if (hi == 0) al_l[r32] = (a); asm volatile("s_waitcnt lgkmcnt(0)" ::: "memory"); \
    for (int d = 0; d < 4; ++d) for (int r = 0; r < 16; ++r) o[d][r] *= al_l[crow(r, hi)]; } } while (0)
  f32x16 pA0, pA1, pB0, pB1; float mnA, mnB, alA, alB; bf16x8 pa0, pa1, pa2, pa3; const int NT = seq / KVBLK;
  SLOAD(0, 0); asm volatile("s_waitcnt vmcnt(0)" ::: "memory"); SWRITE(0, 0);
  SLOAD(0, KVBLK); asm volatile("s_waitcnt vmcnt(0)" ::: "memory"); SWRITE(1, 0); __syncthreads();
  qkt<DQK, NQR>(pA0, pA1, K_lds, qr, r32, hi, qx); partialSM<DQK>(pA0, pA1, m_reg, mnA, alA);
  if (2 < NT) SLOAD(0, 2 * KVBLK);
  if constexpr (SDEPTH == 2) { if (3 < NT) SLOAD(1, 3 * KVBLK); }
  int cur = 0, nxt = 1, wr = 2;
#define HALF(t, SL, PC0, PC1, ALC, PN0, PN1, MNN, ALN) do { \
    if ((t) + 2 < NT) { if (SDEPTH == 2 && (t) + 3 < NT) SWAIT(); else asm volatile("s_waitcnt vmcnt(0)" ::: "memory"); SWRITE(wr, SL); if ((t) + 2 + SDEPTH < NT) SLOAD(SL, ((t) + 2 + SDEPTH) * KVBLK); } \
    SBAR(); if ((t) + 1 < NT) qkt<DQK, NQR>(PN0, PN1, (bf16*)((char*)K_lds + nxt * SHM_K), qr, r32, hi, qx); \
    finishSM(PC0, PC1, ALC, l_reg, pa0, pa1, pa2, pa3); SBAR(); \
    pv_d0(o, vb0 + cur * (int)SHM_V, pa0, pa1, pa2, pa3); \
    if ((t) + 1 < NT) { partialSM<DQK>(PN0, PN1, m_reg, MNN, ALN); RESC(ALN); } \
    __syncthreads(); { const int c_ = cur; cur = nxt; nxt = wr; wr = c_; } } while (0)
  for (int t = 0; t < NT; t += 2) {
    HALF(t, 0, pA0, pA1, alA, pB0, pB1, mnB, alB);
    HALF(t + 1, (SDEPTH - 1), pB0, pB1, alB, pA0, pA1, mnA, alA);
  }
#undef HALF
  if (hi == 0) li_l[r32] = l_reg; asm volatile("s_waitcnt lgkmcnt(0)" ::: "memory");
  float rli[16];
#pragma unroll
  for (int r = 0; r < 16; ++r) rli[r] = __builtin_amdgcn_rcpf(li_l[crow(r, hi)]);
  __syncthreads();
  {
    char* ep = lds + wid * 8704;
    int lane_e = hi * 4 * 272 + r32 * 2; asm volatile("" : "+v"(lane_e));
#pragma unroll
    for (int r = 0; r < 16; ++r) { const int ro = ((r & 3) + 8 * (r >> 2)) * 272;
#pragma unroll
      for (int d0 = 0; d0 < 4; ++d0) *(unsigned short*)(ep + lane_e + ro + d0 * 64) = (unsigned short)(cvtpk(o[d0][r] * rli[r], 0.f) & 0xffffu); }
    asm volatile("s_waitcnt lgkmcnt(0)" ::: "memory");
    int lane_q = lane; asm volatile("" : "+v"(lane_q));
    const int row0 = lane_q >> 4, ch = lane_q & 15;
    unsigned short* Yw = Ob + (long)(wid * QBLK + row0) * LDO + ch * 8; const unsigned short* Gw = Gb + (long)(wid * QBLK + row0) * LDO + ch * 8;
#pragma unroll
    for (int hf = 0; hf < 2; ++hf) { u32x4 gv[4], ov[4];
#pragma unroll
      for (int i = 0; i < 4; ++i) gv[i] = *(const u32x4*)(Gw + (long)(4 * (4 * hf + i)) * LDO);
#pragma unroll
      for (int i = 0; i < 4; ++i) ov[i] = *(const u32x4*)(ep + (row0 + 4 * (4 * hf + i)) * 272 + ch * 16);
#pragma unroll
      for (int i = 0; i < 4; ++i) { u32x4 w;
#pragma unroll
        for (int j = 0; j < 4; ++j) { const float lo = __uint_as_float(ov[i][j] << 16) * __uint_as_float(gv[i][j] << 16), hi2 = __uint_as_float(ov[i][j] & 0xffff0000u) * __uint_as_float(gv[i][j] & 0xffff0000u); w[j] = cvtpk(lo, hi2); }
        *(u32x4*)(Yw + (long)(4 * (4 * hf + i)) * LDO) = w; }
      asm volatile("" ::: "memory"); }
  }
  __syncthreads();
#undef SLOAD
#undef SWRITE
#undef SWAIT
#undef RESC
}

template <typename TQ, int LDQ, int LDK, int LDO, int DQK, int LDK2, int SDEPTH, int NQR>
__device__ __forceinline__ void attn_dense_body_dma(const TQ* __restrict__ Qb, const bf16* __restrict__ Kh, const bf16* __restrict__ K2h, const bf16* __restrict__ Vh,
                                                bf16* __restrict__ Ob, const bf16* __restrict__ Gb, int seq, char* lds) {
  constexpr size_t SHM_K = 64 * DQK * 2; constexpr bool X = DQK == 192; constexpr bool PVSM = X ? (ATT_PVSM_B != 0) : (ATT_PVSM_A != 0);
  using St = Stage<bf16>; using SQ = Stage<TQ>;
  int tid_o = threadIdx.x; asm volatile("" : "+v"(tid_o));
  const int tid = tid_o, wid = __builtin_amdgcn_readfirstlane(tid >> 6), lane = tid & 63, r32 = lane & 31, hi = lane >> 5;
  bf16* V_lds = (bf16*)lds; bf16* K_lds = (bf16*)(lds + 3 * SHM_V);
  float* ws = (float*)(lds + 3 * SHM_V + 4 * SHM_K) + wid * 64; float* li_l = ws; float* al_l = ws + 32;
  float m_reg = -1e30f, l_reg = 0; f32x16 o[4] = {}; bf16x8 qr[NQR]; char* qx = lds + 3 * SHM_V + 4 * SHM_K + 2048 + wid * ((DQK / 16 - NQR) * 1024) + lane * 16;
  const TQ* Qw = Qb + (long)(wid * QBLK + r32) * LDQ + hi * 8;
#pragma unroll
  for (int d0 = 0; d0 < NQR; ++d0) qr[d0] = SQ::tobf(SQ::ld8(Qw + d0 * 16));
#pragma unroll
  for (int d0 = NQR; d0 < DQK / 16; ++d0) *reinterpret_cast<bf16x8*>(qx + (d0 - NQR) * 1024) = SQ::tobf(SQ::ld8(Qw + d0 * 16));
  const int vb0 = (int)(uintptr_t)V_lds + v_rd_base(lane);
  const unsigned ldsK = (unsigned)(uintptr_t)K_lds + wid * 1024u, ldsV = (unsigned)(uintptr_t)V_lds + wid * 1024u;
  const char* kg = (const char*)Kh; const char* vg = (const char*)Vh;
  unsigned koff = 0; const char* kp[3] = {nullptr, nullptr, nullptr}; unsigned kst[3] = {0, 0, 0};
  if constexpr (!X) { const int krow = 4 * wid + (lane >> 4); koff = (unsigned)(krow * (LDK * 2) + (((lane & 15) ^ KSWZK(krow, 256)) << 4)); }
  else {
#pragma unroll
    for (int i = 0; i < 3; ++i) { const int P = (wid + 8 * i) * 64 + lane, row = P / 24, slot = P - row * 24, cb = slot ^ KSWZK(row, 384);
      if (cb < 16) { kp[i] = (const char*)Kh + (size_t)row * (LDK * 2) + cb * 16; kst[i] = 64 * LDK * 2; }
      else { kp[i] = (const char*)K2h + (size_t)row * (LDK2 * 2) + (cb - 16) * 16; kst[i] = 64 * LDK2 * 2; } } }
  unsigned voff; { const int st = 2 * wid + (lane >> 5), kk = (st >> 2) * 8 + ((lane & 31) >> 2), k = (kk & ~0xC) | ((kk & 4) << 1) | ((kk & 8) >> 1), c = (st & 3) * 32 + (lane & 3) * 8;
    voff = (unsigned)(k * (LDK * 2) + c * 2); }
#define GLDS(g, l) __builtin_amdgcn_global_load_lds((const unsigned*)(g), (LAS unsigned*)(l), 16, 0, 0)
#define DMAK(bi) do { const unsigned kd_ = ldsK + (bi) * (unsigned)SHM_K; \
    if constexpr (!X) { GLDS(kg + koff, kd_); GLDS(kg + 32 * LDK * 2 + koff, kd_ + 8192); kg += 64 * LDK * 2; } \
    else { _Pragma("unroll") for (int i_ = 0; i_ < 3; ++i_) { GLDS(kp[i_], kd_ + i_ * 8192); kp[i_] += kst[i_]; } } } while (0)
#define DMAV(bi) do { const unsigned vd_ = ldsV + (bi) * (unsigned)SHM_V; GLDS(vg + voff, vd_); GLDS(vg + 32 * LDK * 2 + voff, vd_ + 8192); vg += 64 * LDK * 2; } while (0)
#define RESC(a) do { if (__any((a) < 1.f)) { if (hi == 0) al_l[r32] = (a); asm volatile("s_waitcnt lgkmcnt(0)" ::: "memory"); \
    for (int d = 0; d < 4; ++d) for (int r = 0; r < 16; ++r) o[d][r] *= al_l[crow(r, hi)]; } } while (0)
  f32x16 pA0, pA1, pB0, pB1; float mnA, mnB, alA, alB; bf16x8 pa0, pa1, pa2, pa3; const int NT = seq / KVBLK;
  DMAK(0); DMAV(0); DMAK(1); DMAV(1); DMAK(2); asm volatile("s_waitcnt vmcnt(0)" ::: "memory"); __syncthreads();
  qkt<DQK, NQR>(pA0, pA1, K_lds, qr, r32, hi, qx); partialSM<DQK>(pA0, pA1, m_reg, mnA, alA);
  int vcur = 0, vnxt = 1, vwr = 2;
#define HALF(t, FULL, PC0, PC1, ALC, PN0, PN1, MNN, ALN) do { \
    if (FULL || (t) + 3 < NT) DMAK(((t) + 3) & 3); if (FULL || (t) + 2 < NT) DMAV(vwr); \
    SBAR(); if (FULL || (t) + 1 < NT) qkt<DQK, NQR>(PN0, PN1, (bf16*)((char*)K_lds + (((t) + 1) & 3) * SHM_K), qr, r32, hi, qx); \
    finishSM(PC0, PC1, ALC, l_reg, pa0, pa1, pa2, pa3); SBAR(); \
    pv_d0(o, vb0 + vcur * (int)SHM_V, pa0, pa1, pa2, pa3); \
    if (FULL || (t) + 1 < NT) { partialSM<DQK>(PN0, PN1, m_reg, MNN, ALN); RESC(ALN); } \
    if (FULL || (t) + 3 < NT) { if constexpr (X) asm volatile("s_waitcnt vmcnt(5)" ::: "memory"); else asm volatile("s_waitcnt vmcnt(4)" ::: "memory"); } \
    else if ((t) + 2 < NT) asm volatile("s_waitcnt vmcnt(2)" ::: "memory"); else asm volatile("s_waitcnt vmcnt(0)" ::: "memory"); \
    __syncthreads(); { const int c_ = vcur; vcur = vnxt; vnxt = vwr; vwr = c_; } } while (0)
  int t = 0;
  for (; t + 5 < NT; t += 2) {
    HALF(t, 1, pA0, pA1, alA, pB0, pB1, mnB, alB);
    HALF(t + 1, 1, pB0, pB1, alB, pA0, pA1, mnA, alA);
  }
  for (; t < NT; t += 2) {
    HALF(t, 0, pA0, pA1, alA, pB0, pB1, mnB, alB);
    HALF(t + 1, 0, pB0, pB1, alB, pA0, pA1, mnA, alA);
  }
#undef HALF
  if (hi == 0) li_l[r32] = l_reg; asm volatile("s_waitcnt lgkmcnt(0)" ::: "memory");
  float rli[16];
#pragma unroll
  for (int r = 0; r < 16; ++r) rli[r] = __builtin_amdgcn_rcpf(li_l[crow(r, hi)]);
  __syncthreads();
  {
    char* ep = lds + wid * 8704;
    int lane_e = hi * 4 * 272 + r32 * 2; asm volatile("" : "+v"(lane_e));
#pragma unroll
    for (int r = 0; r < 16; ++r) { const int ro = ((r & 3) + 8 * (r >> 2)) * 272;
#pragma unroll
      for (int d0 = 0; d0 < 4; ++d0) *(unsigned short*)(ep + lane_e + ro + d0 * 64) = (unsigned short)(cvtpk(o[d0][r] * rli[r], 0.f) & 0xffffu); }
    asm volatile("s_waitcnt lgkmcnt(0)" ::: "memory");
    int lane_q = lane; asm volatile("" : "+v"(lane_q));
    const int row0 = lane_q >> 4, ch = lane_q & 15;
    unsigned short* Yw = Ob + (long)(wid * QBLK + row0) * LDO + ch * 8; const unsigned short* Gw = Gb + (long)(wid * QBLK + row0) * LDO + ch * 8;
#pragma unroll
    for (int hf = 0; hf < 2; ++hf) { u32x4 gv[4], ov[4];
#pragma unroll
      for (int i = 0; i < 4; ++i) gv[i] = *(const u32x4*)(Gw + (long)(4 * (4 * hf + i)) * LDO);
#pragma unroll
      for (int i = 0; i < 4; ++i) ov[i] = *(const u32x4*)(ep + (row0 + 4 * (4 * hf + i)) * 272 + ch * 16);
#pragma unroll
      for (int i = 0; i < 4; ++i) { u32x4 w;
#pragma unroll
        for (int j = 0; j < 4; ++j) { const float lo = __uint_as_float(ov[i][j] << 16) * __uint_as_float(gv[i][j] << 16), hi2 = __uint_as_float(ov[i][j] & 0xffff0000u) * __uint_as_float(gv[i][j] & 0xffff0000u); w[j] = cvtpk(lo, hi2); }
        *(u32x4*)(Yw + (long)(4 * (4 * hf + i)) * LDO) = w; }
      asm volatile("" ::: "memory"); }
  }
  __syncthreads();
#undef DMAK
#undef DMAV
#undef GLDS
#undef RESC
}

template <typename TQ, int LDQ, int LDK, int LDO, int DQK, int LDK2, int SDEPTH, int NQR>
__device__ __forceinline__ void attn_dense_body_pp(const TQ* __restrict__ Qb, const bf16* __restrict__ Kh, const bf16* __restrict__ K2h, const bf16* __restrict__ Vh,
                                                bf16* __restrict__ Ob, const bf16* __restrict__ Gb, int seq, char* lds) {
  constexpr size_t SHM_K = 64 * DQK * 2; constexpr bool X = DQK == 192; constexpr bool PVSM = X ? (ATT_PVSM_B != 0) : (ATT_PVSM_A != 0);
  using St = Stage<bf16>; using SQ = Stage<TQ>;
  int tid_o = threadIdx.x; asm volatile("" : "+v"(tid_o));
  const int tid = tid_o, wid = __builtin_amdgcn_readfirstlane(tid >> 6), lane = tid & 63, r32 = lane & 31, hi = lane >> 5;
  bf16* V_lds = (bf16*)lds; bf16* K_lds = (bf16*)(lds + 3 * SHM_V);
  float* ws = (float*)(lds + 3 * SHM_V + 4 * SHM_K) + wid * 64; float* li_l = ws; float* al_l = ws + 32;
  float m_reg = -1e30f, l_reg = 0; f32x16 o[4] = {}; bf16x8 qr[NQR]; char* qx = lds + 3 * SHM_V + 4 * SHM_K + 2048 + wid * ((DQK / 16 - NQR) * 1024) + lane * 16;
  const TQ* Qw = Qb + (long)(wid * QBLK + r32) * LDQ + hi * 8;
#pragma unroll
  for (int d0 = 0; d0 < NQR; ++d0) qr[d0] = SQ::tobf(SQ::ld8(Qw + d0 * 16));
#pragma unroll
  for (int d0 = NQR; d0 < DQK / 16; ++d0) *reinterpret_cast<bf16x8*>(qx + (d0 - NQR) * 1024) = SQ::tobf(SQ::ld8(Qw + d0 * 16));
  const int vb0 = (int)(uintptr_t)V_lds + v_rd_base(lane);
  const unsigned ldsK = (unsigned)(uintptr_t)K_lds + wid * 1024u, ldsV = (unsigned)(uintptr_t)V_lds + wid * 1024u;
  const char* kg = (const char*)Kh; const char* vg = (const char*)Vh;
  unsigned koff = 0; const char* kp[3] = {nullptr, nullptr, nullptr}; unsigned kst[3] = {0, 0, 0};
  if constexpr (!X) { const int krow = 4 * wid + (lane >> 4); koff = (unsigned)(krow * (LDK * 2) + (((lane & 15) ^ KSWZK(krow, 256)) << 4)); }
  else {
#pragma unroll
    for (int i = 0; i < 3; ++i) { const int P = (wid + 8 * i) * 64 + lane, row = P / 24, slot = P - row * 24, cb = slot ^ KSWZK(row, 384);
      if (cb < 16) { kp[i] = (const char*)Kh + (size_t)row * (LDK * 2) + cb * 16; kst[i] = 64 * LDK * 2; }
      else { kp[i] = (const char*)K2h + (size_t)row * (LDK2 * 2) + (cb - 16) * 16; kst[i] = 64 * LDK2 * 2; } } }
  unsigned voff; { const int st = 2 * wid + (lane >> 5), kk = (st >> 2) * 8 + ((lane & 31) >> 2), k = (kk & ~0xC) | ((kk & 4) << 1) | ((kk & 8) >> 1), c = (st & 3) * 32 + (lane & 3) * 8;
    voff = (unsigned)(k * (LDK * 2) + c * 2); }
#define GLDS(g, l) __builtin_amdgcn_global_load_lds((const unsigned*)(g), (LAS unsigned*)(l), 16, 0, 0)
#define DMAK(bi) do { const unsigned kd_ = ldsK + (bi) * (unsigned)SHM_K; \
    if constexpr (!X) { GLDS(kg + koff, kd_); GLDS(kg + 32 * LDK * 2 + koff, kd_ + 8192); kg += 64 * LDK * 2; } \
    else { _Pragma("unroll") for (int i_ = 0; i_ < 3; ++i_) { GLDS(kp[i_], kd_ + i_ * 8192); kp[i_] += kst[i_]; } } } while (0)
#define DMAV(bi) do { const unsigned vd_ = ldsV + (bi) * (unsigned)SHM_V; GLDS(vg + voff, vd_); GLDS(vg + 32 * LDK * 2 + voff, vd_ + 8192); vg += 64 * LDK * 2; } while (0)
#define RESC(a) do { if (__any((a) < 1.f)) { if (hi == 0) al_l[r32] = (a); asm volatile("s_waitcnt lgkmcnt(0)" ::: "memory"); \
    for (int d = 0; d < 4; ++d) for (int r = 0; r < 16; ++r) o[d][r] *= al_l[crow(r, hi)]; } } while (0)
  f32x16 p0, p1; float mn, al; bf16x8 pa0, pa1, pa2, pa3; const int NT = seq / KVBLK; const int grp = wid >> 2;
  DMAK(0); DMAV(0); DMAK(1); DMAV(1); DMAK(2); asm volatile("s_waitcnt vmcnt(0)" ::: "memory"); __syncthreads();
  qkt<DQK, NQR>(p0, p1, K_lds, qr, r32, hi, qx);
  partialSM<DQK>(p0, p1, m_reg, mn, al); finishSM(p0, p1, al, l_reg, pa0, pa1, pa2, pa3);
  if (grp) __syncthreads();
  int vcur = 0, vnxt = 1, vwr = 2;
#define MSEG(t, FULL) do { \
    if (FULL || (t) + 3 < NT) DMAK(((t) + 3) & 3); if (FULL || (t) + 2 < NT) DMAV(vwr); \
    SBAR(); if (FULL || (t) + 1 < NT) qkt<DQK, NQR>(p0, p1, (bf16*)((char*)K_lds + (((t) + 1) & 3) * SHM_K), qr, r32, hi, qx); \
    pv_d0(o, vb0 + vcur * (int)SHM_V, pa0, pa1, pa2, pa3); \
    if (FULL || (t) + 3 < NT) { if constexpr (X) asm volatile("s_waitcnt vmcnt(5)" ::: "memory"); else asm volatile("s_waitcnt vmcnt(4)" ::: "memory"); } \
    else if ((t) + 2 < NT) asm volatile("s_waitcnt vmcnt(2)" ::: "memory"); else asm volatile("s_waitcnt vmcnt(0)" ::: "memory"); \
    __syncthreads(); { const int c_ = vcur; vcur = vnxt; vnxt = vwr; vwr = c_; } } while (0)
#define SSEG(t, FULL) do { \
    if (FULL || (t) + 1 < NT) { partialSM<DQK>(p0, p1, m_reg, mn, al); RESC(al); finishSM(p0, p1, al, l_reg, pa0, pa1, pa2, pa3); } \
    __syncthreads(); } while (0)
  int t = 0;
  for (; t + 3 < NT; ++t) { MSEG(t, 1); SSEG(t, 1); }
  for (; t < NT; ++t) { MSEG(t, 0); SSEG(t, 0); }
  if (!grp) __syncthreads();
#undef MSEG
#undef SSEG
  if (hi == 0) li_l[r32] = l_reg; asm volatile("s_waitcnt lgkmcnt(0)" ::: "memory");
  float rli[16];
#pragma unroll
  for (int r = 0; r < 16; ++r) rli[r] = __builtin_amdgcn_rcpf(li_l[crow(r, hi)]);
  __syncthreads();
  {
    char* ep = lds + wid * 8704;
    int lane_e = hi * 4 * 272 + r32 * 2; asm volatile("" : "+v"(lane_e));
#pragma unroll
    for (int r = 0; r < 16; ++r) { const int ro = ((r & 3) + 8 * (r >> 2)) * 272;
#pragma unroll
      for (int d0 = 0; d0 < 4; ++d0) *(unsigned short*)(ep + lane_e + ro + d0 * 64) = (unsigned short)(cvtpk(o[d0][r] * rli[r], 0.f) & 0xffffu); }
    asm volatile("s_waitcnt lgkmcnt(0)" ::: "memory");
    int lane_q = lane; asm volatile("" : "+v"(lane_q));
    const int row0 = lane_q >> 4, ch = lane_q & 15;
    unsigned short* Yw = Ob + (long)(wid * QBLK + row0) * LDO + ch * 8; const unsigned short* Gw = Gb + (long)(wid * QBLK + row0) * LDO + ch * 8;
#pragma unroll
    for (int hf = 0; hf < 2; ++hf) { u32x4 gv[4], ov[4];
#pragma unroll
      for (int i = 0; i < 4; ++i) gv[i] = *(const u32x4*)(Gw + (long)(4 * (4 * hf + i)) * LDO);
#pragma unroll
      for (int i = 0; i < 4; ++i) ov[i] = *(const u32x4*)(ep + (row0 + 4 * (4 * hf + i)) * 272 + ch * 16);
#pragma unroll
      for (int i = 0; i < 4; ++i) { u32x4 w;
#pragma unroll
        for (int j = 0; j < 4; ++j) { const float lo = __uint_as_float(ov[i][j] << 16) * __uint_as_float(gv[i][j] << 16), hi2 = __uint_as_float(ov[i][j] & 0xffff0000u) * __uint_as_float(gv[i][j] & 0xffff0000u); w[j] = cvtpk(lo, hi2); }
        *(u32x4*)(Yw + (long)(4 * (4 * hf + i)) * LDO) = w; }
      asm volatile("" ::: "memory"); }
  }
  __syncthreads();
#undef DMAK
#undef DMAV
#undef GLDS
#undef RESC
}

}

#ifndef ATT_DMA_A
#define ATT_DMA_A 0
#endif
#ifndef ATT_DMA_B
#define ATT_DMA_B 0
#endif
#ifndef ATT_PP
#define ATT_PP 1
#endif
#if ATT_PP
#define ATT_BODY attn_dense_body_pp
#ifndef ATT_NQR_A
#define ATT_NQR_A 8
#endif
#elif ATT_DMA_A
#define ATT_BODY attn_dense_body_dma
#ifndef ATT_NQR_A
#define ATT_NQR_A 8
#endif
#else
#define ATT_BODY attn_dense_body
#endif
#if ATT_DMA_B
#define ATT_BODY_B attn_dense_body_dma
#ifndef ATT_NQR_B
#define ATT_NQR_B 11
#endif
#else
#define ATT_BODY_B attn_dense_body
#endif
#ifndef ATT_NQR_A
#define ATT_NQR_A 6
#endif
#ifndef ATT_NQR_B
#define ATT_NQR_B 10
#endif
#ifndef ATT_SD_A
#define ATT_SD_A 2
#endif
#ifndef ATT_SD_B
#define ATT_SD_B 1
#endif
__device__ __forceinline__ void attn_phase(const Frame& F, const Args& a, unsigned char* lds_generic) {
    unsigned char* ws = a.ws;
    const bf16_t* A1 = (const bf16_t*)(ws + WS_A1); const bf16_t* QB = (const bf16_t*)(ws + WS_QB); const bf16_t* KVB = (const bf16_t*)(ws + WS_KVB);
    const bf16_t* KRb = (const bf16_t*)(ws + WS_KR); const bf16_t* G0 = (const bf16_t*)(ws + WS_G0); bf16_t* Y0 = (bf16_t*)(ws + WS_Y0);
    char* lds = (char*)lds_generic;
    const int x = F.bid & 7, slot = F.bid >> 3;
    for (int ii = 0; ii < ((a.var & 1) ? 0 : 5); ++ii) {
        int b, hd, q0, kb, seq;
        if (ii < 4) { const int i = (ii & 1) + 4 * (ii >> 1); const int p = i * 8 + x; b = p >> 5; hd = p & 31; q0 = b * SB + slot * 256; kb = b * SB; seq = SB; }
        else { if (F.bid >= 32) break; b = F.bid >> 4; hd = F.bid & 15; q0 = b * SB + S; kb = q0; seq = CTX; }
        att::ATT_BODY<att::bf16, 3072, 3072, 4096, 128, 64, ATT_SD_A, ATT_NQR_A>(A1 + (size_t)q0 * 3072 + hd * 128, A1 + (size_t)kb * 3072 + 2048 + (hd >> 2) * 128, nullptr,
                            A1 + (size_t)kb * 3072 + 2560 + (hd >> 2) * 128, Y0 + (size_t)q0 * 4096 + hd * 128, G0 + (size_t)q0 * 4096 + hd * 128, seq, lds);
        __syncthreads();
    }
#ifdef ATT_PRB
    if (a.var & 4) for (int ii = 0; ii < 4; ++ii) {
        const int i = (ii & 1) + 4 * (ii >> 1); const int p = i * 8 + x; const int b = p >> 5, hd = p & 31, q0 = b * SB + slot * 256, kb = b * SB;
        att::attn_dense_body<att::bf16, 3072, 3072, 4096, 128, 64, ATT_SD_A, ATT_NQR_A, ATT_PRB>(A1 + (size_t)q0 * 3072 + hd * 128, A1 + (size_t)kb * 3072 + 2048 + (hd >> 2) * 128, nullptr,
                            A1 + (size_t)kb * 3072 + 2560 + (hd >> 2) * 128, Y0 + (size_t)q0 * 4096 + hd * 128, G0 + (size_t)q0 * 4096 + hd * 128, SB, lds);
        __syncthreads();
    }
#endif
    for (int ii = 0; ii < ((a.var & 2) ? 0 : 5); ++ii) {
        int b, h, q0, kb, seq;
        if (ii < 4) { const int i = 2 + (ii & 1) + 4 * (ii >> 1); const int p = i * 8 + x; b = p >> 5; h = (p & 31) - 16; q0 = b * SB + slot * 256; kb = b * SB; seq = SB; }
        else { if (F.bid >= 32) break; b = F.bid >> 4; h = F.bid & 15; q0 = b * SB + S; kb = q0; seq = CTX; }
        att::ATT_BODY_B<att::bf16, 3072, 4096, 4096, 192, 64, ATT_SD_B, ATT_NQR_B>(QB + (size_t)q0 * 3072 + h * 192, KVB + (size_t)kb * 4096 + h * 256, KRb + (size_t)kb * 64,
                            KVB + (size_t)kb * 4096 + h * 256 + 128, Y0 + (size_t)q0 * 4096 + 2048 + h * 128, G0 + (size_t)q0 * 4096 + 2048 + h * 128, seq, lds);
        __syncthreads();
    }
}
}
namespace fk {
constexpr int NCH = SB / 64;
constexpr int NC2_ = SB / 32;
struct EpiL1 {
    static constexpr bool PERM = true;
    bf16_t* QK1; bf16_t* VT; bf16_t* U1; bf16_t* G1; float* GD; int skip; LAS unsigned char* vx;
    __device__ __forceinline__ void operator()(const f32x4 (&acc)[2][2][4][2], const Unit& u, int wr, int wc, int fr, int fq) const {
        if (skip) return;
        const int pn = u.pn; const int rowl0 = wr * 64 + fr; const size_t row0 = (size_t)u.pm * 256 + rowl0; const int cl = wc * 32 + 8 * fq;
        if (pn >= 12 && pn < 24) {
            const int b = u.pm / PPB, pb = u.pm % PPB; const int cv = (pn - 12) * 256, h = cv >> 9; const int lane = fq * 16 + fr;
            LAS bf16_t* w = (LAS bf16_t*)(vx + (wr * 4 + wc) * 2048);
#pragma unroll
            for (int ai = 0; ai < 2; ++ai)
#pragma unroll
                for (int bj = 0; bj < 2; ++bj)
#pragma unroll
                    for (int mh = 0; mh < 2; ++mh) {
#pragma unroll
                        for (int mm = 0; mm < 2; ++mm) { const int m = 2 * mh + mm; const f32x4 x0 = acc[ai][bj][m][0], x1 = acc[ai][bj][m][1]; const int tl = 16 * mm + fr;
#pragma unroll
                            for (int j = 0; j < 4; ++j) { w[(8 * fq + j) * 32 + tl] = (bf16_t)(cvt_pk_bf16(x0[j], 0.f) & 0xffffu); w[(8 * fq + 4 + j) * 32 + tl] = (bf16_t)(cvt_pk_bf16(x1[j], 0.f) & 0xffffu); } }
                        LDS_WAIT(); asm volatile("" ::: "memory");
                        const int c32 = pb * 8 + 4 * ai + 2 * wr + mh; const int e0 = (cv & 511) + bj * 128 + wc * 32;
                        bf16_t* dst = VT + ((size_t)((b * 6 + h) * NC2_ + c32) * 512 + e0) * 32;
#pragma unroll
                        for (int i = 0; i < 2; ++i) { const int q = lane + 64 * i, el = q >> 2, tc = q & 3; *(u32x4*)(dst + el * 32 + tc * 8) = *(const LAS u32x4*)(w + el * 32 + tc * 8); }
                        LDS_WAIT(); asm volatile("" ::: "memory");
                    }
        } else if (pn < 28) {
            bf16_t* base; int ld, c0;
            if (pn < 12) { base = QK1; ld = 3072; c0 = pn * 256; } else { base = U1; ld = 1024; c0 = (pn - 24) * 256; }
#pragma unroll
            for (int ai = 0; ai < 2; ++ai)
#pragma unroll
                for (int m = 0; m < 4; ++m)
#pragma unroll
                    for (int bj = 0; bj < 2; ++bj) *(u32x4*)(base + (row0 + ai * 128 + 16 * m) * ld + c0 + bj * 128 + cl) = pack8(acc[ai][bj][m][0], acc[ai][bj][m][1]);
        } else if (pn < 44) {
#pragma unroll
            for (int ai = 0; ai < 2; ++ai)
#pragma unroll
                for (int m = 0; m < 4; ++m)
#pragma unroll
                    for (int bj = 0; bj < 2; ++bj) { f32x4 x0 = acc[ai][bj][m][0], x1 = acc[ai][bj][m][1];
#pragma unroll
                        for (int i = 0; i < 4; ++i) { x0[i] = fast_silu(x0[i]); x1[i] = fast_silu(x1[i]); }
                        *(u32x4*)(G1 + (row0 + ai * 128 + 16 * m) * 4096 + (pn - 28) * 256 + bj * 128 + cl) = pack8(x0, x1); }
        } else {
            if (wc == 0) {
#pragma unroll
                for (int ai = 0; ai < 2; ++ai)
#pragma unroll
                    for (int m = 0; m < 4; ++m) { float* g = GD + (row0 + ai * 128 + 16 * m) * 32 + 8 * fq; *(f32x4*)g = acc[ai][0][m][0]; *(f32x4*)(g + 4) = acc[ai][0][m][1]; } }
        }
    }
};
struct EpiPlain {
    static constexpr bool PERM = true;
    bf16_t* O; int ld;
    __device__ __forceinline__ void operator()(const f32x4 (&acc)[2][2][4][2], const Unit& u, int wr, int wc, int fr, int fq) const {
        const size_t row0 = (size_t)u.pm * 256 + wr * 64 + fr; const int c0 = u.pn * 256 + wc * 32 + 8 * fq;
#pragma unroll
        for (int ai = 0; ai < 2; ++ai)
#pragma unroll
            for (int m = 0; m < 4; ++m)
#pragma unroll
                for (int bj = 0; bj < 2; ++bj) *(u32x4*)(O + (row0 + ai * 128 + 16 * m) * ld + c0 + bj * 128) = pack8(acc[ai][bj][m][0], acc[ai][bj][m][1]);
    }
};
struct OrderFn {
    int bid;
    __device__ bool next(int i, Unit& u) const { if (i >= 1) return false; const int half = bid >> 7, t = bid & 127; u.pm = (t >> 3) + 16 * half; u.pn = (t & 7) + 8 * half; u.ko = 0; return true; }
};
struct EpiPcs {
    static constexpr bool PERM = true;
    bf16_t* P; float scale;
    __device__ __forceinline__ void operator()(const f32x4 (&acc)[2][2][4][2], const Unit& u, int wr, int wc, int fr, int fq) const {
        const size_t row0 = (size_t)(u.pm >> 4) * 4096 + (size_t)(u.pm & 15) * 256 + wr * 64 + fr; const int c0 = (u.pn & 7) * 256 + wc * 32 + 8 * fq;
#pragma unroll
        for (int ai = 0; ai < 2; ++ai)
#pragma unroll
            for (int m = 0; m < 4; ++m)
#pragma unroll
                for (int bj = 0; bj < 2; ++bj) *(u32x4*)(P + (row0 + ai * 128 + 16 * m) * 2048 + c0 + bj * 128) = pack8(acc[ai][bj][m][0] * scale, acc[ai][bj][m][1] * scale);
    }
};
__device__ __forceinline__ void fold_phase(const Frame& F, const bf16_t* AB, bf16_t* BF, int w0, int nw) {
    const int gw = F.bid * NWAVES + F.wave - w0; if (gw < 0 || gw >= nw) return;
    LAS float* scr = (LAS float*)(F.lds + 4096 + F.wave * (64 * 65 * 4));
    const int lane = F.lane, rr = lane >> 3, c8 = (lane & 7) * 8;
    for (int it = gw; it < 2 * 2 * 66 * 16; it += nw) {
        const int half = it / 2112, r0 = it % 2112, b = r0 / 1056, r = r0 % 1056, kb = r / 16, cb = r % 16;
        const int ch = cb * 64 + c8, g = ch >> 8, l = ch & 255;
        const bf16_t* base = AB + (size_t)b * SB * 2048 + g * 512 + half * 256 + l;
        u32x4 p0[8], p1[8];
#pragma unroll
        for (int jj = 0; jj < 8; ++jj) { const int kk = kb * 64 + jj * 8 + rr; const u32x4 z = {0u, 0u, 0u, 0u};
            const bool v0 = half == 0 ? (kk <= 4096) : (kk >= 1 && kk <= 4095), v1 = (kk >= 1 && kk <= 4095);
            p0[jj] = v0 ? *(const u32x4*)(base + (size_t)kk * 2048) : z; p1[jj] = v1 ? *(const u32x4*)(base + (size_t)(8192 - kk) * 2048) : z; }
        const float sg = half == 0 ? 1.f : -1.f;
#pragma unroll
        for (int jj = 0; jj < 8; ++jj) { const int j = jj * 8 + rr; LAS float* dst = scr + j * 65 + c8;
            const unsigned a[4] = {p0[jj].x, p0[jj].y, p0[jj].z, p0[jj].w}, m[4] = {p1[jj].x, p1[jj].y, p1[jj].z, p1[jj].w};
#pragma unroll
            for (int i = 0; i < 4; ++i) { dst[2 * i] = bf_lo(a[i]) + sg * bf_lo(m[i]); dst[2 * i + 1] = bf_hi(a[i]) + sg * bf_hi(m[i]); } }
        LDS_WAIT(); asm volatile("" ::: "memory");
#pragma unroll
        for (int t = 0; t < 8; ++t) { const int cr = (lane >> 3) + 8 * t, k8 = (lane & 7) * 8; float v[8];
#pragma unroll
            for (int i = 0; i < 8; ++i) v[i] = scr[(k8 + i) * 65 + cr];
            u32x4 o; o.x = cvt_pk_bf16(v[0], v[1]); o.y = cvt_pk_bf16(v[2], v[3]); o.z = cvt_pk_bf16(v[4], v[5]); o.w = cvt_pk_bf16(v[6], v[7]);
            *(u32x4*)(BF + ((size_t)half * 2048 + b * 1024 + cb * 64 + cr) * FKP + kb * 64 + k8) = o; }
        LDS_WAIT(); asm volatile("" ::: "memory");
    }
}
__device__ __forceinline__ void f4096_phase(const Frame& F, const bf16_t* AB, float* F4, int item, float scale) {
    const int b = item >> 4, cb = item & 15, lane = F.lane, rr = lane >> 3, c8 = (lane & 7) * 8;
    const int ch = cb * 64 + c8, g = ch >> 8, l = ch & 255;
    const bf16_t* base = AB + ((size_t)b * SB + F.wave * 1024 + rr) * 2048 + g * 512 + l;
    float acc[8] = {0.f, 0.f, 0.f, 0.f, 0.f, 0.f, 0.f, 0.f};
#pragma unroll 8
    for (int i = 0; i < 128; ++i) { const u32x4 v = *(const u32x4*)(base + (size_t)(8 * i) * 2048);
        acc[0] += bf_lo(v.x); acc[1] += bf_hi(v.x); acc[2] += bf_lo(v.y); acc[3] += bf_hi(v.y); acc[4] += bf_lo(v.z); acc[5] += bf_hi(v.z); acc[6] += bf_lo(v.w); acc[7] += bf_hi(v.w); }
    const float sg = (rr & 1) ? -1.f : 1.f;
#pragma unroll
    for (int i = 0; i < 8; ++i) { float v = acc[i] * sg; v += __shfl_xor(v, 8); v += __shfl_xor(v, 16); v += __shfl_xor(v, 32); acc[i] = v; }
    LAS float* red = (LAS float*)F.lds;
    __syncthreads();
    if (lane < 8) {
#pragma unroll
        for (int i = 0; i < 8; ++i) red[F.wave * 64 + lane * 8 + i] = acc[i]; }
    __syncthreads();
    if (F.tid < 64) { float s = 0.f;
#pragma unroll
        for (int w = 0; w < 8; ++w) s += red[w * 64 + F.tid];
        F4[b * 1024 + cb * 64 + F.tid] = s * scale; }
    __syncthreads();
}
__device__ __forceinline__ void fnet_finish_phase(const Frame& F, const bf16_t* PCS, const float* F4, const bf16_t* G1, bf16_t* Y1) {
    const int gw = F.bid * NWAVES + F.wave, NGW = F.G * NWAVES; const int ch = F.lane * 16;
    for (int it = gw; it < 2 * 1024; it += NGW) { const int b = it >> 10, k0 = (it & 1023) * 4;
        u32x4 pc[4][2], ps[4][2], ga[4][2], gb[4][2];
#pragma unroll
        for (int i = 0; i < 4; ++i) { const int k = k0 + i; const int km = k ? 8192 - k : 0;
#pragma unroll
            for (int hh = 0; hh < 2; ++hh) { pc[i][hh] = *(const u32x4*)(PCS + (size_t)k * 2048 + b * 1024 + ch + hh * 8); ps[i][hh] = *(const u32x4*)(PCS + (size_t)(4096 + k) * 2048 + b * 1024 + ch + hh * 8);
                ga[i][hh] = *(const u32x4*)(G1 + ((size_t)b * SB + k) * 4096 + 3072 + ch + hh * 8); gb[i][hh] = *(const u32x4*)(G1 + ((size_t)b * SB + km) * 4096 + 3072 + ch + hh * 8); } }
#pragma unroll
        for (int i = 0; i < 4; ++i) { const int k = k0 + i; const size_t ya = ((size_t)b * SB + k) * 4096 + 3072 + ch, yb = ((size_t)b * SB + (8192 - k)) * 4096 + 3072 + ch;
#pragma unroll
            for (int hh = 0; hh < 2; ++hh) { u32x4 oa, ob;
#pragma unroll
                for (int j = 0; j < 4; ++j) { const float cl = bf_lo(pc[i][hh][j]), chh = bf_hi(pc[i][hh][j]), sl = bf_lo(ps[i][hh][j]), sh = bf_hi(ps[i][hh][j]);
                    oa[j] = cvt_pk_bf16((cl - sl) * bf_lo(ga[i][hh][j]), (chh - sh) * bf_hi(ga[i][hh][j])); ob[j] = cvt_pk_bf16((cl + sl) * bf_lo(gb[i][hh][j]), (chh + sh) * bf_hi(gb[i][hh][j])); }
                *(u32x4*)(Y1 + ya + hh * 8) = oa; if (k) *(u32x4*)(Y1 + yb + hh * 8) = ob; } }
    }
    if (gw < 2) { const int b = gw; const size_t ya = ((size_t)b * SB + 4096) * 4096 + 3072 + ch;
#pragma unroll
        for (int hh = 0; hh < 2; ++hh) { const u32x4 g = *(const u32x4*)(G1 + ya + hh * 8); const f32x4 f0 = *(const f32x4*)(F4 + b * 1024 + ch + hh * 8), f1 = *(const f32x4*)(F4 + b * 1024 + ch + hh * 8 + 4);
            f32x4 x0 = f0, x1 = f1; x0[0] *= bf_lo(g.x); x0[1] *= bf_hi(g.x); x0[2] *= bf_lo(g.y); x0[3] *= bf_hi(g.y); x1[0] *= bf_lo(g.z); x1[1] *= bf_hi(g.z); x1[2] *= bf_lo(g.w); x1[3] *= bf_hi(g.w);
            *(u32x4*)(Y1 + ya + hh * 8) = pack8(x0, x1); } }
}
__device__ __forceinline__ void gla_finish_phase(const Frame& F, const bf16_t* O0, const bf16_t* O1, const bf16_t* O2, const bf16_t* O3, const bf16_t* G1, const float* on_g, bf16_t* Y1) {
    const int base = F.bid * (NB * S / 256);
    const f32x4 o0 = *(const f32x4*)(on_g + F.lane * 8), o1 = *(const f32x4*)(on_g + F.lane * 8 + 4);
    for (int i0 = F.wave; i0 < NB * S / 256; i0 += 8) {
        const int ml = base + i0; const size_t row = (size_t)(ml / S) * SB + (ml % S);
        u32x4 pa[6], pb[6], pc[6], pd[6], gg[6];
#pragma unroll
        for (int h = 0; h < 6; ++h) { const size_t ix = row * 3072 + h * 512 + F.lane * 8;
            pa[h] = *(const u32x4*)(O0 + ix); pb[h] = *(const u32x4*)(O1 + ix); pc[h] = *(const u32x4*)(O2 + ix); pd[h] = *(const u32x4*)(O3 + ix);
            gg[h] = *(const u32x4*)(G1 + row * 4096 + h * 512 + F.lane * 8); }
#pragma unroll
        for (int h = 0; h < 6; ++h) { float v[8];
#pragma unroll
            for (int j = 0; j < 4; ++j) { v[2 * j] = (bf_lo(pa[h][j]) + bf_lo(pb[h][j])) + (bf_lo(pc[h][j]) + bf_lo(pd[h][j])); v[2 * j + 1] = (bf_hi(pa[h][j]) + bf_hi(pb[h][j])) + (bf_hi(pc[h][j]) + bf_hi(pd[h][j])); }
            float ss = 0.f;
#pragma unroll
            for (int i = 0; i < 8; ++i) ss += v[i] * v[i];
            const float rs = 1.0f / sqrtf(wave_sum(ss) * (1.f / 512.f) + EPS);
            f32x4 x0 = (f32x4){v[0], v[1], v[2], v[3]} * rs * o0, x1 = (f32x4){v[4], v[5], v[6], v[7]} * rs * o1; const u32x4 g = gg[h];
            x0[0] *= bf_lo(g.x); x0[1] *= bf_hi(g.x); x0[2] *= bf_lo(g.y); x0[3] *= bf_hi(g.y); x1[0] *= bf_lo(g.z); x1[1] *= bf_hi(g.z); x1[2] *= bf_lo(g.w); x1[3] *= bf_hi(g.w);
            *(u32x4*)(Y1 + row * 4096 + h * 512 + F.lane * 8) = pack8(x0, x1); }
    }
}
__device__ __forceinline__ void final_norm_b_phase(const Frame& F, const bf16_t* src, float* out, const float* fg) {
    const int base = F.bid * (NB * S / 256);
    for (int i0 = F.wave; i0 < NB * S / 256; i0 += 16) {
        const int rot = (F.bid * 5) & 63;
        const size_t ra = (size_t)(base + ((i0 + rot) & 63)) * D, rb = (size_t)(base + ((i0 + 8 + rot) & 63)) * D;
        const u32x2* xa = (const u32x2*)(src + ra) + F.lane; const u32x2* xb = (const u32x2*)(src + rb) + F.lane;
        u32x2 wa[16], wb[16]; float sa = 0.f, sb = 0.f;
#pragma unroll
        for (int j = 0; j < 16; ++j) wa[j] = __builtin_nontemporal_load(xa + 64 * j);
#pragma unroll
        for (int j = 0; j < 16; ++j) wb[j] = __builtin_nontemporal_load(xb + 64 * j);
#pragma unroll
        for (int j = 0; j < 16; ++j) { const float a0 = bf_lo(wa[j].x), a1 = bf_hi(wa[j].x), a2 = bf_lo(wa[j].y), a3 = bf_hi(wa[j].y); sa += (a0 * a0 + a1 * a1) + (a2 * a2 + a3 * a3); }
#pragma unroll
        for (int j = 0; j < 16; ++j) { const float a0 = bf_lo(wb[j].x), a1 = bf_hi(wb[j].x), a2 = bf_lo(wb[j].y), a3 = bf_hi(wb[j].y); sb += (a0 * a0 + a1 * a1) + (a2 * a2 + a3 * a3); }
        const float rsa = 1.0f / sqrtf(wave_sum(sa) * (1.f / D) + EPS), rsb = 1.0f / sqrtf(wave_sum(sb) * (1.f / D) + EPS);
        f32x4* oa = (f32x4*)(out + ra) + F.lane; f32x4* ob = (f32x4*)(out + rb) + F.lane;
#pragma unroll
        for (int j = 0; j < 16; ++j) { const f32x4 gg = *(const f32x4*)(fg + 4 * (F.lane + 64 * j));
            const f32x4 va = {bf_lo(wa[j].x), bf_hi(wa[j].x), bf_lo(wa[j].y), bf_hi(wa[j].y)}, vb = {bf_lo(wb[j].x), bf_hi(wb[j].x), bf_lo(wb[j].y), bf_hi(wb[j].y)};
            __builtin_nontemporal_store(va * rsa * gg, oa + 64 * j); __builtin_nontemporal_store(vb * rsb * gg, ob + 64 * j); }
    }
}
__device__ __forceinline__ void final_norm_phase(const Frame& F, float* out, const float* fg) {
    const int base = F.bid * (NB * S / 256);
    for (int i0 = F.wave; i0 < NB * S / 256; i0 += 16) {
        const int rot = (F.bid * 5) & 63;
        f32x4* xa = (f32x4*)(out + (size_t)(base + ((i0 + rot) & 63)) * D) + F.lane; f32x4* xb = (f32x4*)(out + (size_t)(base + ((i0 + 8 + rot) & 63)) * D) + F.lane;
        f32x4 va[16], vb[16]; float sa = 0.f, sb = 0.f;
#pragma unroll
        for (int j = 0; j < 16; ++j) va[j] = __builtin_nontemporal_load(xa + 64 * j);
#pragma unroll
        for (int j = 0; j < 16; ++j) vb[j] = __builtin_nontemporal_load(xb + 64 * j);
#pragma unroll
        for (int j = 0; j < 16; ++j) sa += (va[j].x * va[j].x + va[j].y * va[j].y) + (va[j].z * va[j].z + va[j].w * va[j].w);
#pragma unroll
        for (int j = 0; j < 16; ++j) sb += (vb[j].x * vb[j].x + vb[j].y * vb[j].y) + (vb[j].z * vb[j].z + vb[j].w * vb[j].w);
        const float rsa = 1.0f / sqrtf(wave_sum(sa) * (1.f / D) + EPS), rsb = 1.0f / sqrtf(wave_sum(sb) * (1.f / D) + EPS);
#pragma unroll
        for (int j = 0; j < 16; ++j) { const f32x4 gg = *(const f32x4*)(fg + 4 * (F.lane + 64 * j)); __builtin_nontemporal_store(va[j] * rsa * gg, xa + 64 * j); __builtin_nontemporal_store(vb[j] * rsb * gg, xb + 64 * j); }
    }
}
}
namespace fk {
constexpr int NC2 = SB / 32;
__device__ __forceinline__ size_t gla_idx2(int dir, int b, int h, int c) { return (size_t)(((dir * 2 + b) * 6 + h) * NC2 + c); }
__device__ __forceinline__ int swz4(int x) { return (0x1320 >> (4 * x)) & 3; }
__device__ __forceinline__ void gla_prep_unit(const Frame& F, const Args& a, int b, int h, int ci) {
    unsigned char* ws = a.ws;
    const bf16_t* QK1 = (const bf16_t*)(ws + WS_QK1); const float* GD = (const float*)(ws + WS_GD);
    bf16_t* QT = (bf16_t*)(ws + WS_QT); bf16_t* KT = (bf16_t*)(ws + WS_KT); bf16_t* AT = (bf16_t*)(ws + WS_AT); float* GAM = (float*)(ws + WS_GAM);
    const int tid = F.tid, lane = F.lane, wid = F.wave;
    const size_t r0 = (size_t)b * SB + 64 * ci;
    LAS float* gds = (LAS float*)(F.lds);
    LAS bf16_t* qs = (LAS bf16_t*)(F.lds + 8192);
    LAS bf16_t* ks = (LAS bf16_t*)(F.lds + 8192 + 33792);
    LAS bf16_t* ktl = (LAS bf16_t*)(F.lds + 8192 + 2 * 33792);
    __syncthreads();
    *(LAS f32x4*)(gds + tid * 4) = *(const f32x4*)(GD + (r0 + (tid >> 3)) * 32 + (tid & 7) * 4);
    __syncthreads();
    if (a.var & 8) return;
    const int r32 = lane & 31, hi = lane >> 5, d = 32 * wid + r32;
#pragma unroll
    for (int dir = 0; dir < 2; ++dir) {
        constexpr float L2E = 1.4426950408889634f;
        const float* wg = a.in[dir ? 18 : 16] + h * 256 + d; const float bias = a.in[dir ? 19 : 17][h * 256 + d] * L2E;
        float wgv[8];
#pragma unroll
        for (int kk = 0; kk < 8; ++kk) wgv[kk] = wg[(2 * kk + hi) * 1536] * L2E;
        u32x4 rq[4], rk[4];
#pragma unroll
        for (int i = 0; i < 4; ++i) { const int q = tid + 512 * i, tok = q >> 5, dc = q & 31; const bf16_t* src = QK1 + (r0 + tok) * 3072 + h * 256 + dc * 8;
            rq[i] = *(const u32x4*)src; rk[i] = *(const u32x4*)(src + 1536); }
        float cum[2][16], last[2];
#pragma unroll
        for (int tt = 0; tt < 2; ++tt) {
            f32x16 z;
#pragma unroll
            for (int r = 0; r < 16; ++r) z[r] = bias;
            const LAS float* gp = gds + (tt * 32 + r32) * 32 + 16 * dir + hi;
#pragma unroll
            for (int kk = 0; kk < 8; ++kk) z = __builtin_amdgcn_mfma_f32_32x32x2f32(gp[2 * kk], wgv[kk], z, 0, 0, 0);
            float lg[16];
#pragma unroll
            for (int r = 0; r < 16; ++r) lg[r] = (fminf(z[r], 0.f) - __builtin_amdgcn_logf(1.f + __builtin_amdgcn_exp2f(-fabsf(z[r])))) * 0.0625f;
            float T[4], PT[4];
#pragma unroll
            for (int q = 0; q < 4; ++q) {
                if (dir == 0) { lg[4 * q + 1] += lg[4 * q]; lg[4 * q + 2] += lg[4 * q + 1]; lg[4 * q + 3] += lg[4 * q + 2]; T[q] = lg[4 * q + 3]; }
                else { lg[4 * q + 2] += lg[4 * q + 3]; lg[4 * q + 1] += lg[4 * q + 2]; lg[4 * q] += lg[4 * q + 1]; T[q] = lg[4 * q]; }
                PT[q] = __shfl_xor(T[q], 32); }
            float offs[4];
            if (dir == 0) { float run = 0.f;
#pragma unroll
                for (int q = 0; q < 4; ++q) { const float t0 = hi ? PT[q] : T[q], t1 = hi ? T[q] : PT[q]; offs[q] = run + (hi ? t0 : 0.f); run += t0 + t1; }
                last[tt] = run; }
            else { float run = 0.f;
#pragma unroll
                for (int q = 3; q >= 0; --q) { const float t0 = hi ? PT[q] : T[q], t1 = hi ? T[q] : PT[q]; offs[q] = run + (hi ? 0.f : t1); run += t0 + t1; }
                last[tt] = run; }
#pragma unroll
            for (int r = 0; r < 16; ++r) cum[tt][r] = lg[r] + offs[r >> 2];
        }
#pragma unroll
        for (int i = 0; i < 4; ++i) { const int q = tid + 512 * i, tok = q >> 5, dc = q & 31; *(LAS u32x4*)(qs + tok * 264 + dc * 8) = rq[i]; *(LAS u32x4*)(ks + tok * 264 + dc * 8) = rk[i]; }
        float el[2];
#pragma unroll
        for (int tt = 0; tt < 2; ++tt) { el[tt] = __builtin_amdgcn_exp2f(last[tt]); if (hi == 0) GAM[gla_idx2(dir, b, h, 2 * ci + tt) * 256 + d] = el[tt]; }
        __syncthreads();
#pragma unroll
        for (int tt = 0; tt < 2; ++tt)
#pragma unroll
            for (int j = 0; j < 8; ++j) { float kh2[2]; const int tl0 = ((2 * j) & 3) + 8 * ((2 * j) >> 2) + 4 * hi;
#pragma unroll
                for (int u = 0; u < 2; ++u) { const int t = 32 * tt + tl0 + u; const float e1 = __builtin_amdgcn_exp2f(cum[tt][2 * j + u]), e2 = __builtin_amdgcn_rcpf(e1);
                    const float qv = bf2f(qs[t * 264 + d]), kv = bf2f(ks[t * 264 + d]); const float kt = kv * e2;
                    qs[t * 264 + d] = (bf16_t)(cvt_pk_bf16(qv * e1, 0.f) & 0xffffu); ks[t * 264 + d] = (bf16_t)(cvt_pk_bf16(kt, 0.f) & 0xffffu); kh2[u] = kt * el[tt]; }
                *(LAS unsigned*)(ktl + (tt * 256 + d) * 34 + tl0) = cvt_pk_bf16(kh2[0], kh2[1]); }
        __syncthreads();
#pragma unroll
        for (int i = 0; i < 4; ++i) { const int q = tid + 512 * i, t2 = q >> 10, rem = q & 1023, dd = rem >> 2, c4 = rem & 3; const LAS unsigned* src = (const LAS unsigned*)(ktl + (t2 * 256 + dd) * 34 + c4 * 8);
            *(u32x4*)(KT + gla_idx2(dir, b, h, 2 * ci + t2) * 8192 + dd * 32 + c4 * 8) = (u32x4){src[0], src[1], src[2], src[3]}; }
#pragma unroll
        for (int i = 0; i < 4; ++i) { const int q = tid + 512 * i, t2 = q >> 10, rem = q & 1023, tl = rem >> 5, pc = rem & 31, blk = pc >> 2, gg = pc & 3;
            const LAS u32x2* s0 = (const LAS u32x2*)(qs + (32 * t2 + tl) * 264 + blk * 32 + 4 * gg); const LAS u32x2* s1 = (const LAS u32x2*)(qs + (32 * t2 + tl) * 264 + blk * 32 + 16 + 4 * gg);
            const u32x2 lo = *s0, hi2 = *s1;
            *(u32x4*)(QT + gla_idx2(dir, b, h, 2 * ci + t2) * 8192 + (blk >> 2) * 4096 + tl * 128 + (pc & 15) * 8) = (u32x4){lo.x, lo.y, hi2.x, hi2.y}; }
        if (wid < 2) { f32x16 acc = {};
#pragma unroll
            for (int kk = 0; kk < 16; ++kk) { const bf16x8 A = *(const LAS bf16x8*)(qs + (wid * 32 + r32) * 264 + kk * 16 + hi * 8), Bv = *(const LAS bf16x8*)(ks + (wid * 32 + r32) * 264 + kk * 16 + hi * 8);
                acc = __builtin_amdgcn_mfma_f32_32x32x16_bf16(A, Bv, acc, 0, 0, 0); }
            bf16_t* at = AT + gla_idx2(dir, b, h, 2 * ci + wid) * 1024;
#pragma unroll
            for (int r = 0; r < 16; ++r) { const int itok = (r & 3) + 8 * (r >> 2) + 4 * hi; const bool keep = dir ? (r32 >= itok) : (r32 <= itok);
                at[itok * 32 + r32] = (bf16_t)(cvt_pk_bf16(keep ? acc[r] : 0.f, 0.f) & 0xffffu); } }
        __syncthreads();
    }
}
__device__ __forceinline__ void gla_prep_phase(const Frame& F, const Args& a) {
    for (int u = F.bid; u < NB * 6 * NCH; u += F.G) { const int ci = u % NCH, bh = u / NCH; gla_prep_unit(F, a, bh / 6, bh % 6, ci); }
}
#ifndef SC_SYNC
#define SC_SYNC 0
#endif
template <int NBE>
__device__ __forceinline__ void gla_scan_wg(const Frame& F, const Args& a, int dir, int b, int h, int dhalf, int esl) {
    constexpr int SC_QT = 0, SC_KT = 8192, SC_VT = 16384, SC_AT = SC_VT + 8192 * NBE, SC_GAM = SC_AT + 2048, SC_STAGE = SC_GAM + 512, SC_NS = NBE == 2 ? 4 : 5, EW = 128 * NBE;
    unsigned char* ws = a.ws;
    const bf16_t* QT = (const bf16_t*)(ws + WS_QT); const bf16_t* KT = (const bf16_t*)(ws + WS_KT); const bf16_t* AT = (const bf16_t*)(ws + WS_AT); const float* GAM = (const float*)(ws + WS_GAM);
    const bf16_t* VT = (const bf16_t*)(ws + WS_VT);
    bf16_t* O = (bf16_t*)(ws + (dir ? (dhalf ? WS_O11 : WS_O10) : (dhalf ? WS_O01 : WS_O00)));
    const int lane = F.lane, wid = F.wave, c = lane & 15, g = lane >> 4;
    LAS unsigned char* lds = F.lds;
    unsigned qsrc, ksrc, vsrc[NBE], asrc;
    { const int P = wid * 64 + lane;
      { const int r = P >> 4, sp = P & 15; qsrc = (unsigned)(dhalf * 4096 + r * 128 + (sp ^ (r & 15)) * 8); }
      { const int dd = P >> 2, sp = P & 3; ksrc = (unsigned)(dhalf * 4096 + dd * 32 + (sp ^ swz4((dd >> 2) & 3)) * 8); }
#pragma unroll
      for (int be = 0; be < NBE; ++be) { const int Pv = (wid + 8 * be) * 64 + lane; const int e = Pv >> 2, sp = Pv & 3; vsrc[be] = (unsigned)((esl * EW + e) * 32 + (sp ^ swz4((e >> 2) & 3)) * 8); }
      { const int i = (P >> 2) & 31, sp = P & 3; asrc = (unsigned)(i * 32 + (sp ^ swz4((i >> 2) & 3)) * 8); } }
    const int sw = swz4(c >> 2);
    const int q_rd = c * 256;
    const int k_rd = SC_KT + c * 64 + ((g ^ sw) * 16);
    const int v_rd = SC_VT + (16 * wid + c) * 64 + ((g ^ sw) * 16);
    const int a_rd = SC_AT + c * 64 + ((g ^ sw) * 16);
    const int g_rd = SC_GAM + 16 * g;
    f32x4 St[NBE][8];
#pragma unroll
    for (int be = 0; be < NBE; ++be)
#pragma unroll
        for (int t = 0; t < 8; ++t) St[be][t] = (f32x4){0.f, 0.f, 0.f, 0.f};
#define SC_CI(s) (dir ? (NC2 - 1 - (s)) : (((s) + 256) % NC2))
#define SC_DMA(slot, ci_) do { const size_t x_ = gla_idx2(dir, b, h, (ci_)); const int so_ = (slot) * SC_STAGE; \
        __builtin_amdgcn_global_load_lds((const unsigned*)(QT + x_ * 8192 + qsrc), (LAS unsigned*)(lds + so_ + SC_QT + wid * 1024), 16, 0, 0); \
        __builtin_amdgcn_global_load_lds((const unsigned*)(KT + x_ * 8192 + ksrc), (LAS unsigned*)(lds + so_ + SC_KT + wid * 1024), 16, 0, 0); \
        _Pragma("unroll") for (int be = 0; be < NBE; ++be) \
            __builtin_amdgcn_global_load_lds((const unsigned*)(VT + ((size_t)((b * 6 + h) * NC2 + (ci_))) * 16384 + vsrc[be]), (LAS unsigned*)(lds + so_ + SC_VT + (wid + 8 * be) * 1024), 16, 0, 0); \
        if (wid < 2) __builtin_amdgcn_global_load_lds((const unsigned*)(AT + x_ * 1024 + asrc), (LAS unsigned*)(lds + so_ + SC_AT + wid * 1024), 16, 0, 0); \
        if (wid == 2) { if (lane < 32) __builtin_amdgcn_global_load_lds((const unsigned*)(GAM + x_ * 256 + dhalf * 128 + lane * 4), (LAS unsigned*)(lds + so_ + SC_GAM), 16, 0, 0); } } while (0)
    __syncthreads();
#pragma unroll
    for (int p = 0; p < SC_NS - 1; ++p) SC_DMA(p, SC_CI(p));
    for (int s = 0; s < NC2; ++s) {
        const int ci = SC_CI(s); const int so = (s % SC_NS) * SC_STAGE;
        if (s < SC_NS || SC_SYNC || (a.var & 56)) __builtin_amdgcn_s_waitcnt(0x0F70);
        else if (NBE == 1) { if (wid < 3) __builtin_amdgcn_s_waitcnt(0x4F74); else __builtin_amdgcn_s_waitcnt(0x4F71); }
        else { if (wid < 3) __builtin_amdgcn_s_waitcnt(0x4F76); else __builtin_amdgcn_s_waitcnt(0x4F74); }
        __builtin_amdgcn_s_barrier(); asm volatile("" ::: "memory");
        if (!(a.var & 8)) { const int sn = s + SC_NS - 1; const int cn = SC_CI(sn < NC2 ? sn : NC2 - 1); SC_DMA(sn % SC_NS, cn); }
        if (a.var & 16) continue;
        bf16x8 vf[NBE], qf[4][2], af[2], kf[8]; f32x4 gmv[8];
#pragma unroll
        for (int be = 0; be < NBE; ++be) vf[be] = *(const LAS bf16x8*)(lds + so + v_rd + be * 8192);
#pragma unroll
        for (int ks = 0; ks < 4; ++ks) { const int chk = ((4 * ks + g) ^ c) * 16;
#pragma unroll
            for (int tt = 0; tt < 2; ++tt) qf[ks][tt] = *(const LAS bf16x8*)(lds + so + SC_QT + q_rd + tt * 4096 + chk); }
        if (dhalf == 0) {
#pragma unroll
            for (int tt = 0; tt < 2; ++tt) af[tt] = *(const LAS bf16x8*)(lds + so + a_rd + tt * 1024); }
#pragma unroll
        for (int t = 0; t < 8; ++t) { kf[t] = *(const LAS bf16x8*)(lds + so + k_rd + t * 1024); gmv[t] = *(const LAS f32x4*)(lds + so + g_rd + t * 64); }
        __builtin_amdgcn_sched_barrier(0);
#pragma unroll
        for (int be = 0; be < NBE; ++be) {
            f32x4 oT[2] = {(f32x4){0.f, 0.f, 0.f, 0.f}, (f32x4){0.f, 0.f, 0.f, 0.f}};
#pragma unroll
            for (int ks = 0; ks < 4; ++ks) {
                u32x4 aw; aw.x = cvt_pk_bf16(St[be][2 * ks][0], St[be][2 * ks][1]); aw.y = cvt_pk_bf16(St[be][2 * ks][2], St[be][2 * ks][3]);
                aw.z = cvt_pk_bf16(St[be][2 * ks + 1][0], St[be][2 * ks + 1][1]); aw.w = cvt_pk_bf16(St[be][2 * ks + 1][2], St[be][2 * ks + 1][3]);
                const bf16x8 Af = *reinterpret_cast<bf16x8*>(&aw);
#pragma unroll
                for (int tt = 0; tt < 2; ++tt) oT[tt] = __builtin_amdgcn_mfma_f32_16x16x32_bf16(Af, qf[ks][tt], oT[tt], 0, 0, 0); }
            if (dhalf == 0) {
#pragma unroll
                for (int tt = 0; tt < 2; ++tt) oT[tt] = __builtin_amdgcn_mfma_f32_16x16x32_bf16(vf[be], af[tt], oT[tt], 0, 0, 0); }
            if (!(a.var & 32)) { bf16_t* orow = O + ((size_t)b * SB + 32 * ci + c) * 3072 + h * 512 + esl * EW + be * 128 + 16 * wid + 4 * g;
#pragma unroll
              for (int tt = 0; tt < 2; ++tt) { u32x2 w; w.x = cvt_pk_bf16(oT[tt][0], oT[tt][1]); w.y = cvt_pk_bf16(oT[tt][2], oT[tt][3]); *(u32x2*)(orow + (size_t)(16 * tt) * 3072) = w; } }
#pragma unroll
            for (int t = 0; t < 8; ++t) St[be][t] = __builtin_amdgcn_mfma_f32_16x16x32_bf16(kf[t], vf[be], St[be][t] * gmv[t], 0, 0, 0);
        }
    }
    __builtin_amdgcn_s_waitcnt(0x0F70); __syncthreads();
#undef SC_CI
#undef SC_DMA
}
}
namespace fk {
constexpr int NPHASE = 14;
#ifndef BF_TAIL
#define BF_TAIL 0
#endif
#ifndef STAGGER
#define STAGGER 0
#endif
__global__ void __launch_bounds__(NTHR, 2) fwd(Args args) {
    extern __shared__ __attribute__((aligned(16))) unsigned char lds_raw[];
    Frame F; F.lds = (LAS unsigned char*)lds_raw; F.tid = threadIdx.x; F.lane = F.tid & 63; F.wave = __builtin_amdgcn_readfirstlane(F.tid >> 6); F.G = gridDim.x; F.bid = blockIdx.x;
    unsigned char* ws = args.ws;
    volatile LAS unsigned* MISC = (volatile LAS unsigned*)(F.lds + LDS_MISC);
    if (F.tid < 64) MISC[F.tid] = 0u;
    __syncthreads();
    const int lo = args.ph_lo, hi = args.ph_hi;
    XcdBarrier bar; bar.bar = (unsigned*)(ws + WS_CTL) + CW_BAR; bar.x = 0; bar.st = MISC + 8;
    if (hi - lo > 1) bar = xcd_barrier_post((unsigned*)(ws + WS_CTL) + CW_BAR, MISC + 8);
#ifndef PHMASK
#define PHMASK 0xFFFF
#endif
#define IN(k) (((PHMASK >> (k)) & 1) && lo <= (k) && (k) < hi)
#define SEAM(k) do { if (IN(k) && IN((k) + 1)) xcd_barrier(bar); } while (0)
    float* mod = (float*)(ws + WS_MOD);
    float* x1c = (float*)(ws + WS_X1C);
    LAS float* XCH = (LAS float*)(F.lds + LDS_X);
    if (IN(0)) { p0_prologue(F, args); }
    SEAM(0);
    if (IN(1)) { hnorm_phase(F, args.in[0], args.in[2], args.in[4], mod, (bf16_t*)(ws + WS_H)); }
    SEAM(1);
    if (IN(2)) {
        Gemm g{(const bf16_t*)(ws + WS_H), (const bf16_t*)(ws + WS_W1T), 4096, 4096, 4096}; Order S_; S_.init(NPANEL, 35, F.G, F.bid, 0);
        EpiL0 E{(bf16_t*)(ws + WS_A1), (bf16_t*)(ws + WS_CQKV), (bf16_t*)(ws + WS_G0), (bf16_t*)(ws + WS_KR), (float*)(ws + WS_SSQ), args.in[8], args.in[9],
                (const float*)(ws + WS_ROPEA), (const float*)(ws + WS_ROPEB), XCH};
        const bool early = STAGGER && F.bid >= 6 && ((F.bid >> 3) & 1);
        if (early) { late_convert(F, args, 6 * NWAVES, (F.G - 6) * NWAVES, 0); __syncthreads(); }
        gemm_phase<EpiL0>(F.lds + LDS_STAGE, g, S_, E);
        if (!early) late_convert(F, args, 6 * NWAVES, (F.G - 6) * NWAVES, 0);
    }
    SEAM(2);
    if (IN(3)) {
        { Gemm g{(const bf16_t*)(ws + WS_CQKV), (const bf16_t*)(ws + WS_WUQ), 1024, 1536, 1024}; Order S_; S_.init(NPANEL, 12, F.G, F.bid, 0);
          EpiUp<0> E{(bf16_t*)(ws + WS_QB), 3072, (const float*)(ws + WS_SSQ), (const float*)(ws + WS_ROPEB)};
          gemm_phase<EpiUp<0>>(F.lds + LDS_STAGE, g, S_, E); }
        { Gemm g{(const bf16_t*)(ws + WS_CQKV) + 1024, (const bf16_t*)(ws + WS_WUKV), 512, 1536, 512}; Order S_; S_.init(NPANEL, 16, F.G, (F.bid + 128) & 255, 0);
          EpiUp<1> E{(bf16_t*)(ws + WS_KVB), 4096, (const float*)(ws + WS_SSQ), (const float*)(ws + WS_ROPEB)};
          gemm_phase<EpiUp<1>>(F.lds + LDS_STAGE, g, S_, E); }
    }
    SEAM(3);
    if (IN(4)) { attn_phase(F, args, lds_raw); }
    SEAM(4);
    if (IN(5)) {
        Gemm g{(const bf16_t*)(ws + WS_Y0), (const bf16_t*)(ws + WS_WO), 4096, 4096, 4096}; Order S_; S_.init(NPANEL, 16, F.G, F.bid, 0);
        EpiRes E{args.in[0], args.in[2], mod, args.out, x1c};
        const bool early = STAGGER && F.bid >= 32 && ((F.bid >> 3) & 1);
        if (early) { late_convert(F, args, 32 * NWAVES, (F.G - 32) * NWAVES, 1); __syncthreads(); }
        gemm_phase<EpiRes>(F.lds + LDS_STAGE, g, S_, E);
        if (!early) late_convert(F, args, 32 * NWAVES, (F.G - 32) * NWAVES, 1);
    }
    SEAM(5);
    const float* mod1 = mod + 3 * 12288;
    if (IN(6)) { hnorm_phase(F, args.out, x1c, args.in[4] + D, mod1, (bf16_t*)(ws + WS_H)); }
    SEAM(6);
    if (IN(7)) {
        Gemm g{(const bf16_t*)(ws + WS_H), (const bf16_t*)(ws + WS_W4T), 4096, 4096, 4096}; Order S_; S_.init(NPANEL, 45, F.G, F.bid, 0);
        EpiL1 E{(bf16_t*)(ws + WS_QK1), (bf16_t*)(ws + WS_VT), (bf16_t*)(ws + WS_U1), (bf16_t*)(ws + WS_G1), (float*)(ws + WS_GD), args.var & 1, F.lds + 131072};
        gemm_phase<EpiL1>(F.lds + LDS_STAGE, g, S_, E);
    }
    SEAM(7);
    if (IN(8)) {
        if (!(args.var & 1)) gla_prep_phase(F, args);
        __syncthreads();
        if (!(args.var & 2)) {
        int k8 = 256; asm volatile("" : "+s"(k8));
        Gemm g{(const bf16_t*)(ws + WS_U1), (const bf16_t*)(ws + WS_CS), k8, 256, 256}; Order S_; S_.init(M * 4 / 256, 2, F.G, F.bid, 0);
        EpiPlain E{(bf16_t*)(ws + WS_AB), 512};
        gemm_phase<EpiPlain>(F.lds + LDS_STAGE, g, S_, E); }
    }
    SEAM(8);
    if (IN(9)) {
#ifndef SCAN_NBE
#define SCAN_NBE 1
#endif
        constexpr int NSCAN = 192 / SCAN_NBE;
        const int x = F.bid & 7, j = F.bid >> 3;
        if (j < NSCAN / 8) { if (!(args.var & 1)) { constexpr int SPC = 8 / SCAN_NBE; const int combo = x * 3 + j / SPC, sub = j % SPC;
            gla_scan_wg<SCAN_NBE>(F, args, combo / 12, (combo % 12) / 6, combo % 6, sub / (SPC / 2), sub % (SPC / 2)); } }
        else { const int fw = F.bid - NSCAN;
            if (!(args.var & 2)) { if (fw < 32) f4096_phase(F, (const bf16_t*)(ws + WS_AB), (float*)(ws + WS_F4096), fw, 1.0f / 1448.1546878700494f);
                fold_phase(F, (const bf16_t*)(ws + WS_AB), (bf16_t*)(ws + WS_BF), NSCAN * NWAVES, (256 - NSCAN) * NWAVES); }
            if (!(args.var & 4)) dm_gen(F, (bf16_t*)(ws + WS_DM), fw, 256 - NSCAN);
            wo2_convert(F, args, NSCAN * NWAVES, (256 - NSCAN) * NWAVES); }
    }
    SEAM(9);
    if (IN(10)) {
        Gemm g{(const bf16_t*)(ws + WS_DM), (const bf16_t*)(ws + WS_BF), FKP, FKP, FKP}; OrderFn S_{F.bid};
        EpiPcs E{(bf16_t*)(ws + WS_PCS), 1.0f / 1448.1546878700494f};
        gemm_phase<EpiPcs>(F.lds + LDS_STAGE, g, S_, E);
        gla_finish_phase(F, (const bf16_t*)(ws + WS_O00), (const bf16_t*)(ws + WS_O01), (const bf16_t*)(ws + WS_O10), (const bf16_t*)(ws + WS_O11), (const bf16_t*)(ws + WS_G1), args.in[20], (bf16_t*)(ws + WS_Y1));
    }
    SEAM(10);
    if (IN(11)) { fnet_finish_phase(F, (const bf16_t*)(ws + WS_PCS), (const float*)(ws + WS_F4096), (const bf16_t*)(ws + WS_G1), (bf16_t*)(ws + WS_Y1)); }
    SEAM(11);
    if (IN(12)) {
        Gemm g{(const bf16_t*)(ws + WS_Y1), (const bf16_t*)(ws + WS_WO2), 4096, 4096, 4096}; Order S_; S_.init(64, 16, F.G, F.bid, 1);
#if BF_TAIL
        EpiResB E{args.out, mod1, (bf16_t*)(ws + WS_H)};
        gemm_phase<EpiResB>(F.lds + LDS_STAGE, g, S_, E);
#else
        EpiRes E{args.out, x1c, mod1, args.out, x1c};
        gemm_phase<EpiRes>(F.lds + LDS_STAGE, g, S_, E);
#endif
    }
    SEAM(12);
#if BF_TAIL
    if (IN(13)) { final_norm_b_phase(F, (const bf16_t*)(ws + WS_H), args.out, args.in[22]); }
#else
    if (IN(13)) { final_norm_phase(F, args.out, args.in[22]); }
#endif
#undef IN
#undef SEAM
}

static int g_state = 0;
static bool host_init(int n_in, size_t ws_size) {
    if (g_state == 0) {
        g_state = -1;
        if (n_in != 23 || ws_size < WS_TOTAL) { fprintf(stderr, "kernel_launch: n_in %d ws %zu (need %zu)\n", n_in, ws_size, (size_t)WS_TOTAL); return false; }
        int dev = 0, cus = 0;
        if (hipGetDevice(&dev) != hipSuccess || hipDeviceGetAttribute(&cus, hipDeviceAttributeMultiprocessorCount, dev) != hipSuccess || cus != 256) { fprintf(stderr, "kernel_launch: needs a 256-CU device (got %d)\n", cus); return false; }
        if (hipFuncSetAttribute((const void*)fwd, hipFuncAttributeMaxDynamicSharedMemorySize, LDS_BYTES) != hipSuccess) { fprintf(stderr, "hipFuncSetAttribute(fwd) failed\n"); return false; }
        int per_cu = 0;
        if (hipOccupancyMaxActiveBlocksPerMultiprocessor(&per_cu, (const void*)fwd, NTHR, LDS_BYTES) != hipSuccess || per_cu < 1) fprintf(stderr, "kernel_launch: occupancy query reports %d blocks per CU\n", per_cu);
        (void)hipGetLastError();
#if MODE != 4 && MODE != 3 && MODE != 5
        if (hipFuncSetAttribute((const void*)orc::k_attn, hipFuncAttributeMaxDynamicSharedMemorySize, 160 * 1024 - 256) != hipSuccess) { fprintf(stderr, "hipFuncSetAttribute(k_attn) failed\n"); return false; }
#endif
        g_state = 1;
    }
    return g_state > 0;
}
static void launch_phases(void* const* d_in, void* d_out, void* d_ws, hipStream_t stream, int lo, int hi, bool one_launch, int var = 0) {
    (void)hipMemsetAsync((char*)d_ws + WS_CTL, 0, MiB, stream);
    Args a{};
    for (int i = 0; i < 23; ++i) a.in[i] = (const float*)d_in[i];
    a.out = (float*)d_out; a.ws = (unsigned char*)d_ws; a.var = var;
    if (one_launch) { a.ph_lo = lo; a.ph_hi = hi; hipLaunchKernelGGL(fwd, dim3(256), dim3(NTHR), LDS_BYTES, stream, a); }
    else for (int p = lo; p < hi; ++p) { a.ph_lo = p; a.ph_hi = p + 1; hipLaunchKernelGGL(fwd, dim3(256), dim3(NTHR), LDS_BYTES, stream, a); }
    const hipError_t le = hipPeekAtLastError();
    if (le != hipSuccess) fprintf(stderr, "kernel_launch: launch failed: %s\n", hipGetErrorName(le));
}
}

#ifndef MODE
#define MODE 1
#endif
extern "C" void kernel_launch(void* const* d_in, const int* in_sizes, int n_in, void* d_out, int out_size, void* d_ws, size_t ws_size, hipStream_t stream) {
    if (!fk::host_init(n_in, ws_size)) return;
#if MODE != 4 && MODE != 3 && MODE != 5
    const orc::Ptrs p = orc::ptrs(d_in); (void)p;
#endif
#if MODE == 0
    orc::setup(p, (unsigned char*)d_ws, stream); orc::layer0(p, (float*)d_out, (unsigned char*)d_ws, stream); orc::layer1(p, (float*)d_out, (unsigned char*)d_ws, stream);
#elif MODE == 1
    fk::launch_phases(d_in, d_out, d_ws, stream, 0, 6, false);
    orc::setup(p, (unsigned char*)d_ws, stream); orc::layer1(p, (float*)d_out, (unsigned char*)d_ws, stream);
#elif MODE == 2
    orc::setup(p, (unsigned char*)d_ws, stream); orc::layer0(p, (float*)d_out, (unsigned char*)d_ws, stream);
    fk::launch_phases(d_in, d_out, d_ws, stream, 0, 1, false); fk::launch_phases(d_in, d_out, d_ws, stream, 6, 14, false);
#elif MODE == 3
    fk::launch_phases(d_in, d_out, d_ws, stream, 0, 14, false);
#elif MODE == 5
    { const int lst[] = {PHLIST}; for (unsigned i = 0; i < sizeof(lst) / sizeof(lst[0]); ++i) fk::launch_phases(d_in, d_out, d_ws, stream, lst[i] % 100, lst[i] % 100 + 1, false, lst[i] / 100); }
#elif MODE == 4
    fk::launch_phases(d_in, d_out, d_ws, stream, 0, 14, true);
#endif
}
```

Before: 7.613 ms.

## Enable ping-pong attention bodies with wave priorities, hoist GLA prep loads, rotate GEMM order

Switches the main attention body to the ping-pong variant and uses it for the second attention body as well. Wave priorities are now set per segment: high for the MFMA/DMA segment, low for the softmax segment. The GLA prep phase loads its q/k registers once, outside the per-direction loop. The block ordering of the phase-8 GEMM is rotated by 128. It also adds a disabled staged-output scan variant, a new ping-pong scan kernel and no-LDS probe paths, which widens register and LDS pressure risk only if enabled.

```diff
diff --git a/kernel.hip b/kernel.hip
--- a/kernel.hip
+++ b/kernel.hip
@@ -1,5 +1,7 @@
 #define MODE 4
-#define ATT_PP 0
+#define ATT_PP 1
+#define ATT_PP_PRIO 3
+#define ATT_PP_PRIO_S 0
 #include <hip/hip_runtime.h>
 #include <cstdio>
 #include <cstdint>
@@ -617,6 +619,12 @@
     }
 };
 
+#ifndef ATT_PP_PRIO
+#define ATT_PP_PRIO 1
+#endif
+#ifndef ATT_PP_PRIO_S
+#define ATT_PP_PRIO_S 0
+#endif
 #ifndef ATT_PVSM_A
 #define ATT_PVSM_A 0
 #endif
@@ -685,7 +693,10 @@
 #endif
 #define KSWZK(row, KP) (ATT_KSW15 ? ((KP) == 256 ? ((row) & 15) : (((row) >> 1) & 7)) : ((row) & 7))
 #define KSWZP(row, colB, KP) ((row) * (KP) + ((colB) ^ (KSWZK(row, KP) << 4)))
-template <int DQK, int NQR> __device__ __forceinline__ void qkt(f32x16& p0, f32x16& p1, const bf16* Ks, const bf16x8* qr, int r32, int hi, const char* qx) {
+template <int DQK, int NQR, int NL = 0> __device__ __forceinline__ void qkt(f32x16& p0, f32x16& p1, const bf16* Ks, const bf16x8* qr, int r32, int hi, const char* qx) {
+  if constexpr (NL != 0) { p0 = f32x16{}; p1 = f32x16{};
+    for (int d0 = 0; d0 < DQK / 16; ++d0) { const bf16x8 kv = qr[d0 % (NQR > 1 ? NQR : 1)], qv = qr[(d0 + 1) % (NQR > 1 ? NQR : 1)];
+      p0 = __builtin_amdgcn_mfma_f32_32x32x16_bf16(kv, qv, p0, 0, 0, 0); p1 = __builtin_amdgcn_mfma_f32_32x32x16_bf16(qv, kv, p1, 0, 0, 0); } return; }
   p0 = f32x16{}; p1 = f32x16{};
   for (int d0 = NQR; d0 < DQK / 16; ++d0) { int cb = (d0 * 16 + hi * 8) * 2;
     bf16x8 qv = *reinterpret_cast<const bf16x8*>(qx + (d0 - NQR) * 1024);
@@ -722,6 +733,9 @@
 #endif
 #undef PK
 }
+__device__ __forceinline__ void pv_d0_nl(f32x16* o, bf16x8 pa0, bf16x8 pa1, bf16x8 pa2, bf16x8 pa3) {
+  for (int d = 0; d < 4; ++d) { o[d] = __builtin_amdgcn_mfma_f32_32x32x16_bf16(pa0, pa1, o[d], 0, 0, 0); o[d] = __builtin_amdgcn_mfma_f32_32x32x16_bf16(pa1, pa2, o[d], 0, 0, 0);
+    o[d] = __builtin_amdgcn_mfma_f32_32x32x16_bf16(pa2, pa3, o[d], 0, 0, 0); o[d] = __builtin_amdgcn_mfma_f32_32x32x16_bf16(pa3, pa0, o[d], 0, 0, 0); } }
 __device__ __forceinline__ void pv_d0(f32x16* o, int vb, bf16x8 pa0, bf16x8 pa1, bf16x8 pa2, bf16x8 pa3) {
   pv_one<0>(o[0], vb, pa0, pa1, pa2, pa3); pv_one<1>(o[1], vb, pa0, pa1, pa2, pa3); pv_one<2>(o[2], vb, pa0, pa1, pa2, pa3); pv_one<3>(o[3], vb, pa0, pa1, pa2, pa3);
 }
@@ -800,10 +814,11 @@
 #define RESC(a) do { if (__any((a) < 1.f)) { if (hi == 0) al_l[r32] = (a); asm volatile("s_waitcnt lgkmcnt(0)" ::: "memory"); \
     for (int d = 0; d < 4; ++d) for (int r = 0; r < 16; ++r) o[d][r] *= al_l[crow(r, hi)]; } } while (0)
 #define QKT_(P0, P1, KS) do { if constexpr ((PRB & 8) != 0) { P0 = f32x16{}; P1 = f32x16{}; for (int r_ = 0; r_ < 16; ++r_) { float t0_ = P0[r_], t1_ = P1[r_]; PIN(t0_); PIN(t1_); P0[r_] = t0_; P1[r_] = t1_; } } \
-    else qkt<DQK, NQR>(P0, P1, KS, qr, r32, hi, qx); } while (0)
+    else qkt<DQK, NQR, (PRB & 64)>(P0, P1, KS, qr, r32, hi, qx); } while (0)
 #define FIN_(P0, P1, AL) do { if constexpr ((PRB & 1) != 0) fin_nop(P0, P1, pa0, pa1, pa2, pa3); else finishSM(P0, P1, AL, l_reg, pa0, pa1, pa2, pa3); } while (0)
 #define PVS_(VB, P0, P1, MN, AL) do { \
     if constexpr ((PRB & 4) != 0) { if constexpr ((PRB & 1) != 0) { MN = 0.f; AL = 1.f; } else partialSM<DQK>(P0, P1, m_reg, MN, AL); } \
+    else if constexpr ((PRB & 64) != 0) { pv_d0_nl(o, pa0, pa1, pa2, pa3); partialSM<DQK>(P0, P1, m_reg, MN, AL); } \
     else if constexpr ((PRB & 1) != 0) { pv_d0(o, VB, pa0, pa1, pa2, pa3); MN = 0.f; AL = 1.f; } \
     else if constexpr (PVSM) pv_sm<DQK>(o, VB, pa0, pa1, pa2, pa3, P0, P1, m_reg, MN, AL); \
     else { pv_d0(o, VB, pa0, pa1, pa2, pa3); partialSM<DQK>(P0, P1, m_reg, MN, AL); } } while (0)
@@ -1098,14 +1113,14 @@
   partialSM<DQK>(p0, p1, m_reg, mn, al); finishSM(p0, p1, al, l_reg, pa0, pa1, pa2, pa3);
   if (grp) __syncthreads();
   int vcur = 0, vnxt = 1, vwr = 2;
-#define MSEG(t, FULL) do { \
+#define MSEG(t, FULL) do { __builtin_amdgcn_s_setprio(ATT_PP_PRIO); \
     if (FULL || (t) + 3 < NT) DMAK(((t) + 3) & 3); if (FULL || (t) + 2 < NT) DMAV(vwr); \
     SBAR(); if (FULL || (t) + 1 < NT) qkt<DQK, NQR>(p0, p1, (bf16*)((char*)K_lds + (((t) + 1) & 3) * SHM_K), qr, r32, hi, qx); \
     pv_d0(o, vb0 + vcur * (int)SHM_V, pa0, pa1, pa2, pa3); \
     if (FULL || (t) + 3 < NT) { if constexpr (X) asm volatile("s_waitcnt vmcnt(5)" ::: "memory"); else asm volatile("s_waitcnt vmcnt(4)" ::: "memory"); } \
     else if ((t) + 2 < NT) asm volatile("s_waitcnt vmcnt(2)" ::: "memory"); else asm volatile("s_waitcnt vmcnt(0)" ::: "memory"); \
     __syncthreads(); { const int c_ = vcur; vcur = vnxt; vnxt = vwr; vwr = c_; } } while (0)
-#define SSEG(t, FULL) do { \
+#define SSEG(t, FULL) do { __builtin_amdgcn_s_setprio(ATT_PP_PRIO_S); \
     if (FULL || (t) + 1 < NT) { partialSM<DQK>(p0, p1, m_reg, mn, al); RESC(al); finishSM(p0, p1, al, l_reg, pa0, pa1, pa2, pa3); } \
     __syncthreads(); } while (0)
   int t = 0;
@@ -1159,7 +1174,7 @@
 #define ATT_DMA_B 0
 #endif
 #ifndef ATT_PP
-#define ATT_PP 1
+#define ATT_PP 0
 #endif
 #if ATT_PP
 #define ATT_BODY attn_dense_body_pp
@@ -1174,7 +1189,15 @@
 #else
 #define ATT_BODY attn_dense_body
 #endif
-#if ATT_DMA_B
+#ifndef ATT_PP_B
+#define ATT_PP_B 1
+#endif
+#if ATT_PP_B
+#define ATT_BODY_B attn_dense_body_pp
+#ifndef ATT_NQR_B
+#define ATT_NQR_B 12
+#endif
+#elif ATT_DMA_B
 #define ATT_BODY_B attn_dense_body_dma
 #ifndef ATT_NQR_B
 #define ATT_NQR_B 11
@@ -1474,6 +1497,10 @@
     __syncthreads();
     if (a.var & 8) return;
     const int r32 = lane & 31, hi = lane >> 5, d = 32 * wid + r32;
+    u32x4 rq[4], rk[4];
+#pragma unroll
+    for (int i = 0; i < 4; ++i) { const int q = tid + 512 * i, tok = q >> 5, dc = q & 31; const bf16_t* src = QK1 + (r0 + tok) * 3072 + h * 256 + dc * 8;
+        rq[i] = *(const u32x4*)src; rk[i] = *(const u32x4*)(src + 1536); }
 #pragma unroll
     for (int dir = 0; dir < 2; ++dir) {
         constexpr float L2E = 1.4426950408889634f;
@@ -1481,10 +1508,6 @@
         float wgv[8];
 #pragma unroll
         for (int kk = 0; kk < 8; ++kk) wgv[kk] = wg[(2 * kk + hi) * 1536] * L2E;
-        u32x4 rq[4], rk[4];
-#pragma unroll
-        for (int i = 0; i < 4; ++i) { const int q = tid + 512 * i, tok = q >> 5, dc = q & 31; const bf16_t* src = QK1 + (r0 + tok) * 3072 + h * 256 + dc * 8;
-            rq[i] = *(const u32x4*)src; rk[i] = *(const u32x4*)(src + 1536); }
         float cum[2][16], last[2];
 #pragma unroll
         for (int tt = 0; tt < 2; ++tt) {
@@ -1556,8 +1579,12 @@
 #ifndef SC_SYNC
 #define SC_SYNC 0
 #endif
+#ifndef SCAN_OSTAGE
+#define SCAN_OSTAGE 0
+#endif
 template <int NBE>
 __device__ __forceinline__ void gla_scan_wg(const Frame& F, const Args& a, int dir, int b, int h, int dhalf, int esl) {
+    constexpr int SC_OST = 136192;
     constexpr int SC_QT = 0, SC_KT = 8192, SC_VT = 16384, SC_AT = SC_VT + 8192 * NBE, SC_GAM = SC_AT + 2048, SC_STAGE = SC_GAM + 512, SC_NS = NBE == 2 ? 4 : 5, EW = 128 * NBE;
     unsigned char* ws = a.ws;
     const bf16_t* QT = (const bf16_t*)(ws + WS_QT); const bf16_t* KT = (const bf16_t*)(ws + WS_KT); const bf16_t* AT = (const bf16_t*)(ws + WS_AT); const float* GAM = (const float*)(ws + WS_GAM);
@@ -1597,11 +1624,17 @@
     for (int s = 0; s < NC2; ++s) {
         const int ci = SC_CI(s); const int so = (s % SC_NS) * SC_STAGE;
         if (s < SC_NS || SC_SYNC || (a.var & 56)) __builtin_amdgcn_s_waitcnt(0x0F70);
+        else if (a.var & 64) { if (wid < 3) __builtin_amdgcn_s_waitcnt(0x0F7C); else __builtin_amdgcn_s_waitcnt(0x0F79); }
+        else if (NBE == 1 && SCAN_OSTAGE) { if (wid < 3) __builtin_amdgcn_s_waitcnt(0x4F70); else __builtin_amdgcn_s_waitcnt(0x0F7D); }
         else if (NBE == 1) { if (wid < 3) __builtin_amdgcn_s_waitcnt(0x4F74); else __builtin_amdgcn_s_waitcnt(0x4F71); }
         else { if (wid < 3) __builtin_amdgcn_s_waitcnt(0x4F76); else __builtin_amdgcn_s_waitcnt(0x4F74); }
         __builtin_amdgcn_s_barrier(); asm volatile("" ::: "memory");
         if (!(a.var & 8)) { const int sn = s + SC_NS - 1; const int cn = SC_CI(sn < NC2 ? sn : NC2 - 1); SC_DMA(sn % SC_NS, cn); }
         if (a.var & 16) continue;
+        if constexpr (NBE == 1 && SCAN_OSTAGE) { if (s > 0) {
+            const int cp = SC_CI(s - 1); const int row = F.tid >> 4, ch = F.tid & 15;
+            const u32x4 w = *(const LAS u32x4*)(lds + SC_OST + ((s - 1) & 1) * 8704 + row * 272 + ch * 16);
+            *(u32x4*)(O + ((size_t)b * SB + 32 * cp + row) * 3072 + h * 512 + esl * EW + ch * 8) = w; } }
         bf16x8 vf[NBE], qf[4][2], af[2], kf[8]; f32x4 gmv[8];
 #pragma unroll
         for (int be = 0; be < NBE; ++be) vf[be] = *(const LAS bf16x8*)(lds + so + v_rd + be * 8192);
@@ -1628,7 +1661,11 @@
             if (dhalf == 0) {
 #pragma unroll
                 for (int tt = 0; tt < 2; ++tt) oT[tt] = __builtin_amdgcn_mfma_f32_16x16x32_bf16(vf[be], af[tt], oT[tt], 0, 0, 0); }
-            if (!(a.var & 32)) { bf16_t* orow = O + ((size_t)b * SB + 32 * ci + c) * 3072 + h * 512 + esl * EW + be * 128 + 16 * wid + 4 * g;
+            if constexpr (NBE == 1 && SCAN_OSTAGE) {
+#pragma unroll
+              for (int tt = 0; tt < 2; ++tt) { u32x2 w; w.x = cvt_pk_bf16(oT[tt][0], oT[tt][1]); w.y = cvt_pk_bf16(oT[tt][2], oT[tt][3]);
+                *(LAS u32x2*)(lds + SC_OST + (s & 1) * 8704 + (16 * tt + c) * 272 + wid * 32 + g * 8) = w; } }
+            else if (!(a.var & 96)) { bf16_t* orow = O + ((size_t)b * SB + 32 * ci + c) * 3072 + h * 512 + esl * EW + be * 128 + 16 * wid + 4 * g;
 #pragma unroll
               for (int tt = 0; tt < 2; ++tt) { u32x2 w; w.x = cvt_pk_bf16(oT[tt][0], oT[tt][1]); w.y = cvt_pk_bf16(oT[tt][2], oT[tt][3]); *(u32x2*)(orow + (size_t)(16 * tt) * 3072) = w; } }
 #pragma unroll
@@ -1636,12 +1673,116 @@
         }
     }
     __builtin_amdgcn_s_waitcnt(0x0F70); __syncthreads();
+    if constexpr (NBE == 1 && SCAN_OSTAGE) { const int cp = SC_CI(NC2 - 1); const int row = F.tid >> 4, ch = F.tid & 15;
+        const u32x4 w = *(const LAS u32x4*)(lds + SC_OST + ((NC2 - 1) & 1) * 8704 + row * 272 + ch * 16);
+        *(u32x4*)(O + ((size_t)b * SB + 32 * cp + row) * 3072 + h * 512 + esl * EW + ch * 8) = w; __syncthreads(); }
 #undef SC_CI
 #undef SC_DMA
 }
+template <int NBE>
+__device__ __forceinline__ void gla_scan_wg_pp(const Frame& F, const Args& a, int dir, int b, int h, int dhalf, int esl) {
+    constexpr int SC_OST = 136192;
+    constexpr int SC_QT = 0, SC_KT = 8192, SC_VT = 16384, SC_AT = SC_VT + 8192 * NBE, SC_GAM = SC_AT + 2048, SC_STAGE = SC_GAM + 512, SC_NS = NBE == 2 ? 4 : 5, EW = 128 * NBE;
+    unsigned char* ws = a.ws;
+    const bf16_t* QT = (const bf16_t*)(ws + WS_QT); const bf16_t* KT = (const bf16_t*)(ws + WS_KT); const bf16_t* AT = (const bf16_t*)(ws + WS_AT); const float* GAM = (const float*)(ws + WS_GAM);
+    const bf16_t* VT = (const bf16_t*)(ws + WS_VT);
+    bf16_t* O = (bf16_t*)(ws + (dir ? (dhalf ? WS_O11 : WS_O10) : (dhalf ? WS_O01 : WS_O00)));
+    const int lane = F.lane, wid = F.wave, c = lane & 15, g = lane >> 4;
+    LAS unsigned char* lds = F.lds;
+    unsigned qsrc, ksrc, vsrc[NBE], asrc;
+    { const int P = wid * 64 + lane;
+      { const int r = P >> 4, sp = P & 15; qsrc = (unsigned)(dhalf * 4096 + r * 128 + (sp ^ (r & 15)) * 8); }
+      { const int dd = P >> 2, sp = P & 3; ksrc = (unsigned)(dhalf * 4096 + dd * 32 + (sp ^ swz4((dd >> 2) & 3)) * 8); }
+#pragma unroll
+      for (int be = 0; be < NBE; ++be) { const int Pv = (wid + 8 * be) * 64 + lane; const int e = Pv >> 2, sp = Pv & 3; vsrc[be] = (unsigned)((esl * EW + e) * 32 + (sp ^ swz4((e >> 2) & 3)) * 8); }
+      { const int i = (P >> 2) & 31, sp = P & 3; asrc = (unsigned)(i * 32 + (sp ^ swz4((i >> 2) & 3)) * 8); } }
+    const int sw = swz4(c >> 2);
+    const int q_rd = c * 256;
+    const int k_rd = SC_KT + c * 64 + ((g ^ sw) * 16);
+    const int v_rd = SC_VT + (16 * wid + c) * 64 + ((g ^ sw) * 16);
+    const int a_rd = SC_AT + c * 64 + ((g ^ sw) * 16);
+    const int g_rd = SC_GAM + 16 * g;
+    f32x4 St[NBE][8];
+#pragma unroll
+    for (int be = 0; be < NBE; ++be)
+#pragma unroll
+        for (int t = 0; t < 8; ++t) St[be][t] = (f32x4){0.f, 0.f, 0.f, 0.f};
+#define SC_CI(s) (dir ? (NC2 - 1 - (s)) : (((s) + 256) % NC2))
+#define SC_DMA(slot, ci_) do { const size_t x_ = gla_idx2(dir, b, h, (ci_)); const int so_ = (slot) * SC_STAGE; \
+        __builtin_amdgcn_global_load_lds((const unsigned*)(QT + x_ * 8192 + qsrc), (LAS unsigned*)(lds + so_ + SC_QT + wid * 1024), 16, 0, 0); \
+        __builtin_amdgcn_global_load_lds((const unsigned*)(KT + x_ * 8192 + ksrc), (LAS unsigned*)(lds + so_ + SC_KT + wid * 1024), 16, 0, 0); \
+        _Pragma("unroll") for (int be = 0; be < NBE; ++be) \
+            __builtin_amdgcn_global_load_lds((const unsigned*)(VT + ((size_t)((b * 6 + h) * NC2 + (ci_))) * 16384 + vsrc[be]), (LAS unsigned*)(lds + so_ + SC_VT + (wid + 8 * be) * 1024), 16, 0, 0); \
+        if (wid < 2) __builtin_amdgcn_global_load_lds((const unsigned*)(AT + x_ * 1024 + asrc), (LAS unsigned*)(lds + so_ + SC_AT + wid * 1024), 16, 0, 0); \
+        if (wid == 2) { if (lane < 32) __builtin_amdgcn_global_load_lds((const unsigned*)(GAM + x_ * 256 + dhalf * 128 + lane * 4), (LAS unsigned*)(lds + so_ + SC_GAM), 16, 0, 0); } } while (0)
+    const int grp = wid >> 2, fl = grp ? 1 : 2;
+    const int frow = F.tid >> 4, fch = F.tid & 15;
+    __syncthreads();
+#pragma unroll
+    for (int p = 0; p < SC_NS - 1; ++p) SC_DMA(p, SC_CI(p));
+    __builtin_amdgcn_s_waitcnt(0x0F70); __syncthreads();
+    if (grp) __builtin_amdgcn_s_barrier();
+#define SC_WAIT(s_) do { if ((s_) < SC_NS) __builtin_amdgcn_s_waitcnt(0x0F70); else if (wid < 3) __builtin_amdgcn_s_waitcnt(0x4F70); else __builtin_amdgcn_s_waitcnt(0x0F7D); } while (0)
+#define SC_FLUSH(st_) do { const int cp_ = SC_CI(st_); \
+        const u32x4 w_ = *(const LAS u32x4*)(lds + SC_OST + ((st_) & 1) * 8704 + frow * 272 + fch * 16); \
+        *(u32x4*)(O + ((size_t)b * SB + 32 * cp_ + frow) * 3072 + h * 512 + esl * EW + fch * 8) = w_; } while (0)
+    for (int s = 0; s < NC2; ++s) {
+        const int ci = SC_CI(s); const int so = (s % SC_NS) * SC_STAGE;
+        { const int sn = s + SC_NS - 1; const int cn = SC_CI(sn < NC2 ? sn : NC2 - 1); SC_DMA(sn % SC_NS, cn); }
+        if (s >= fl) SC_FLUSH(s - fl);
+        bf16x8 vf, qf[4][2], af[2], kf[8]; f32x4 gmv[8];
+        vf = *(const LAS bf16x8*)(lds + so + v_rd);
+#pragma unroll
+        for (int ks = 0; ks < 4; ++ks) { const int chk = ((4 * ks + g) ^ c) * 16;
+#pragma unroll
+            for (int tt = 0; tt < 2; ++tt) qf[ks][tt] = *(const LAS bf16x8*)(lds + so + SC_QT + q_rd + tt * 4096 + chk); }
+        if (dhalf == 0) {
+#pragma unroll
+            for (int tt = 0; tt < 2; ++tt) af[tt] = *(const LAS bf16x8*)(lds + so + a_rd + tt * 1024); }
+#pragma unroll
+        for (int t = 0; t < 8; ++t) { kf[t] = *(const LAS bf16x8*)(lds + so + k_rd + t * 1024); gmv[t] = *(const LAS f32x4*)(lds + so + g_rd + t * 64); }
+        if (grp) SC_WAIT(s);
+        LDS_WAIT();
+        __builtin_amdgcn_s_barrier(); asm volatile("" ::: "memory");
+        __builtin_amdgcn_sched_barrier(0);
+        {
+            f32x4 oT[2] = {(f32x4){0.f, 0.f, 0.f, 0.f}, (f32x4){0.f, 0.f, 0.f, 0.f}};
+#pragma unroll
+            for (int ks = 0; ks < 4; ++ks) {
+                u32x4 aw; aw.x = cvt_pk_bf16(St[0][2 * ks][0], St[0][2 * ks][1]); aw.y = cvt_pk_bf16(St[0][2 * ks][2], St[0][2 * ks][3]);
+                aw.z = cvt_pk_bf16(St[0][2 * ks + 1][0], St[0][2 * ks + 1][1]); aw.w = cvt_pk_bf16(St[0][2 * ks + 1][2], St[0][2 * ks + 1][3]);
+                const bf16x8 Af = *reinterpret_cast<bf16x8*>(&aw);
+#pragma unroll
+                for (int tt = 0; tt < 2; ++tt) oT[tt] = __builtin_amdgcn_mfma_f32_16x16x32_bf16(Af, qf[ks][tt], oT[tt], 0, 0, 0); }
+            if (dhalf == 0) {
+#pragma unroll
+                for (int tt = 0; tt < 2; ++tt) oT[tt] = __builtin_amdgcn_mfma_f32_16x16x32_bf16(vf, af[tt], oT[tt], 0, 0, 0); }
+#pragma unroll
+            for (int tt = 0; tt < 2; ++tt) { u32x2 w; w.x = cvt_pk_bf16(oT[tt][0], oT[tt][1]); w.y = cvt_pk_bf16(oT[tt][2], oT[tt][3]);
+                *(LAS u32x2*)(lds + SC_OST + (s & 1) * 8704 + (16 * tt + c) * 272 + wid * 32 + g * 8) = w; }
+#pragma unroll
+            for (int t = 0; t < 8; ++t) St[0][t] = __builtin_amdgcn_mfma_f32_16x16x32_bf16(kf[t], vf, St[0][t] * gmv[t], 0, 0, 0);
+        }
+        if (!grp) SC_WAIT(s);
+        LDS_WAIT();
+        __builtin_amdgcn_s_barrier(); asm volatile("" ::: "memory");
+    }
+    if (!grp) __builtin_amdgcn_s_barrier();
+    __builtin_amdgcn_s_waitcnt(0x0F70); __syncthreads();
+    if (!grp) SC_FLUSH(NC2 - 2);
+    SC_FLUSH(NC2 - 1);
+    __builtin_amdgcn_s_waitcnt(0x0F70); __syncthreads();
+#undef SC_WAIT
+#undef SC_FLUSH
+#undef SC_CI
+#undef SC_DMA
+}
 }
 namespace fk {
 constexpr int NPHASE = 14;
+#ifndef SCAN_PP
+#define SCAN_PP 0
+#endif
 #ifndef BF_TAIL
 #define BF_TAIL 0
 #endif
@@ -1714,7 +1855,7 @@
         __syncthreads();
         if (!(args.var & 2)) {
         int k8 = 256; asm volatile("" : "+s"(k8));
-        Gemm g{(const bf16_t*)(ws + WS_U1), (const bf16_t*)(ws + WS_CS), k8, 256, 256}; Order S_; S_.init(M * 4 / 256, 2, F.G, F.bid, 0);
+        Gemm g{(const bf16_t*)(ws + WS_U1), (const bf16_t*)(ws + WS_CS), k8, 256, 256}; Order S_; S_.init(M * 4 / 256, 2, F.G, (F.bid + 128) & 255, 0);
         EpiPlain E{(bf16_t*)(ws + WS_AB), 512};
         gemm_phase<EpiPlain>(F.lds + LDS_STAGE, g, S_, E); }
     }
@@ -1726,7 +1867,11 @@
         constexpr int NSCAN = 192 / SCAN_NBE;
         const int x = F.bid & 7, j = F.bid >> 3;
         if (j < NSCAN / 8) { if (!(args.var & 1)) { constexpr int SPC = 8 / SCAN_NBE; const int combo = x * 3 + j / SPC, sub = j % SPC;
+#if SCAN_PP
+            gla_scan_wg_pp<1>(F, args, combo / 12, (combo % 12) / 6, combo % 6, sub / (SPC / 2), sub % (SPC / 2)); } }
+#else
             gla_scan_wg<SCAN_NBE>(F, args, combo / 12, (combo % 12) / 6, combo % 6, sub / (SPC / 2), sub % (SPC / 2)); } }
+#endif
         else { const int fw = F.bid - NSCAN;
             if (!(args.var & 2)) { if (fw < 32) f4096_phase(F, (const bf16_t*)(ws + WS_AB), (float*)(ws + WS_F4096), fw, 1.0f / 1448.1546878700494f);
                 fold_phase(F, (const bf16_t*)(ws + WS_AB), (bf16_t*)(ws + WS_BF), NSCAN * NWAVES, (256 - NSCAN) * NWAVES); }
```

Result: no change. 7.475 ms (-1.8%).
